# Optimization experiments

Hardware: AMD Instinct MI355X
Metric: run time of the kernel (lower is better)

## Reference

```python
"""Hybrid diffusion / flow-matching backbone: 4 interleaved layers over latent tokens with a context prefix.

Layer i uses token mixer (i mod 3): 0 = multi-head latent attention (DeepSeek-V3 style, 2-D axial rotary
decoupled key, QK-norm), 1 = bidirectional S5 diagonal complex state-space layer + GLU, 2 = bidirectional
Hawk/Griffin RG-LRU recurrent block. Every layer is followed by a squared-ReLU MLP. All sub-layers are
pre-RMSNorm + adaLN (shift, scale, gate) from SiLU(c) for latent tokens and SiLU(c_ctx) for context tokens.
Context tokens run through the same weights but read only context; latent tokens read context + latent.

Inputs: x (BATCH, SEQ, D_MODEL), c (BATCH, D_MODEL), ctx (BATCH, CTX_LEN, D_MODEL), c_ctx (D_MODEL,), weights.
Output: latent stream (BATCH, SEQ, D_MODEL).
"""
import math
import jax, jax.numpy as jnp
from jax import lax

D_MODEL = 1024
BATCH = 4
SEQ = 4096
DEPTH = 4

GRID_W = 64
CTX_LEN = 256
N_MIXERS = 3
D_FF = 4 * D_MODEL
EPS = 1e-6
ROPE_THETA = 10000.0

MLA_HEADS = 8
MLA_NOPE = 128
MLA_ROPE = 64
MLA_V = 128
MLA_Q_LORA = 384
MLA_KV_LORA = 256
MLA_SCALE = 1.0 / math.sqrt(MLA_NOPE + MLA_ROPE)
Q_BLOCK = 128

S5_GROUP = 16
S5_GROUPS = D_MODEL // S5_GROUP
S5_STATE = 64
S5_DT_MIN = 1e-3
S5_DT_MAX = 1e-1

LRU_WIDTH = 5 * D_MODEL // 4
LRU_BLOCKS = 10
LRU_BW = LRU_WIDTH // LRU_BLOCKS
LRU_C = 8.0
CONV_W = 4
CONV_LEFT = 1

N_A = (DEPTH + 2) // 3
N_B = (DEPTH + 1) // 3
N_C = DEPTH // 3


def rmsnorm(x, g):
    xf = x.astype(jnp.float32)
    inv = lax.rsqrt(jnp.mean(xf * xf, axis=-1, keepdims=True) + EPS)
    return (xf * inv * g.astype(jnp.float32)).astype(x.dtype)


def modulate(x, shift, scale):
    return x * (1 + scale) + shift


def sq_relu_mlp(h, w1, w2):
    return jnp.square(jax.nn.relu(h @ w1)) @ w2


def axial_rope_tables(n_tokens):
    rows = n_tokens // GRID_W
    row = jnp.repeat(jnp.arange(rows, dtype=jnp.float32), GRID_W)
    col = jnp.tile(jnp.arange(GRID_W, dtype=jnp.float32), rows)
    n_freq = MLA_ROPE // 4
    freqs = ROPE_THETA ** (-jnp.arange(n_freq, dtype=jnp.float32) / n_freq)
    ang_r = row[:, None] * freqs[None, :]
    ang_c = col[:, None] * freqs[None, :]
    ang = jnp.concatenate([ang_r, ang_r, ang_c, ang_c], axis=-1)
    return jnp.cos(ang), jnp.sin(ang)


def apply_axial_rope(x, cos, sin):
    x1, x2, x3, x4 = jnp.split(x, 4, axis=-1)
    rot = jnp.concatenate([-x2, x1, -x4, x3], axis=-1)
    return x * cos + rot * sin


def mla_queries(h, w_dq, g_q, w_uq, g_qk):
    bsz, n, _ = h.shape
    q = (rmsnorm(h @ w_dq, g_q) @ w_uq).reshape(bsz, n, MLA_HEADS, MLA_NOPE + MLA_ROPE)
    q_nope = rmsnorm(q[..., :MLA_NOPE], g_qk[0, :MLA_NOPE])
    q_rope = rmsnorm(q[..., MLA_NOPE:], g_qk[0, MLA_NOPE:])
    return q_nope, q_rope


def mla_keys(h, w_dkv, g_kv, w_ukv, g_qk):
    bsz, n, _ = h.shape
    kv = h @ w_dkv
    c_kv = rmsnorm(kv[..., :MLA_KV_LORA], g_kv)
    k_rope = rmsnorm(kv[..., MLA_KV_LORA:], g_qk[1, MLA_NOPE:])
    kvu = (c_kv @ w_ukv).reshape(bsz, n, MLA_HEADS, MLA_NOPE + MLA_V)
    k_nope = rmsnorm(kvu[..., :MLA_NOPE], g_qk[1, :MLA_NOPE])
    v = kvu[..., MLA_NOPE:]
    return k_nope, k_rope, v


def mla_attend(q_nope, q_rope, k_nope, k_rope, v):
    s = (jnp.einsum('bqhd,bkhd->bhqk', q_nope, k_nope)
         + jnp.einsum('bqhr,bkr->bhqk', q_rope, k_rope))
    p = jax.nn.softmax(s.astype(jnp.float32) * MLA_SCALE, axis=-1).astype(v.dtype)
    return jnp.einsum('bhqk,bkhd->bqhd', p, v)


def mla_mixer(h, hc, cos, sin, w_dq, g_q, w_uq, w_dkv, g_kv, w_ukv, g_qk, w_o, need_ctx):
    bsz, n_tok, _ = h.shape
    n_ctx = hc.shape[1]
    qn, qr = mla_queries(h, w_dq, g_q, w_uq, g_qk)
    qr = apply_axial_rope(qr, cos[:, None, :], sin[:, None, :])
    kn, kr, v = mla_keys(h, w_dkv, g_kv, w_ukv, g_qk)
    kr = apply_axial_rope(kr, cos, sin)
    ckn, ckr, cv = mla_keys(hc, w_dkv, g_kv, w_ukv, g_qk)
    kn_all = jnp.concatenate([ckn, kn], axis=1)
    kr_all = jnp.concatenate([ckr, kr], axis=1)
    v_all = jnp.concatenate([cv, v], axis=1)
    n_blk = n_tok // Q_BLOCK

    def to_blocks(t):
        return t.reshape((bsz, n_blk, Q_BLOCK) + t.shape[2:]).swapaxes(0, 1)

    o = lax.map(lambda qs: mla_attend(qs[0], qs[1], kn_all, kr_all, v_all),
                (to_blocks(qn), to_blocks(qr)))
    o = o.swapaxes(0, 1).reshape(bsz, n_tok, MLA_HEADS * MLA_V)
    y = o @ w_o
    yc = None
    if need_ctx:
        cqn, cqr = mla_queries(hc, w_dq, g_q, w_uq, g_qk)
        yc = mla_attend(cqn, cqr, ckn, ckr, cv).reshape(bsz, n_ctx, MLA_HEADS * MLA_V) @ w_o
    return y, yc


def _affine_combine(e1, e2):
    a1, b1 = e1
    a2, b2 = e2
    return a2 * a1, a2 * b1 + b2


def linear_scan(a, b, h0, reverse):
    if h0 is not None:
        edge = b.shape[1] - 1 if reverse else 0
        b = b.at[:, edge].add(a[:, edge] * h0)
    _, h = lax.associative_scan(_affine_combine, (a, b), axis=1, reverse=reverse)
    return h


def s5_discretize(a_re, a_im, log_dt, b_re, b_im):
    lam = lax.complex(a_re.astype(jnp.float32), a_im.astype(jnp.float32))
    dt = jnp.exp(log_dt.astype(jnp.float32))[:, None]
    a_bar = jnp.exp(lam * dt)
    b_mat = lax.complex(b_re.astype(jnp.float32), b_im.astype(jnp.float32))
    b_bar = ((a_bar - 1) / lam)[..., None] * b_mat
    return a_bar, b_bar


def s5_glu(y, w_glu, dtype):
    z = jax.nn.gelu(y).astype(dtype)
    zv, zg = jnp.split(z @ w_glu, 2, axis=-1)
    return zv * jax.nn.sigmoid(zg)


def s5_mixer(h, hc, a_re, a_im, log_dt, b_re, b_im, c_re, c_im, d, w_glu, need_ctx):
    bsz, n_tok, _ = h.shape
    n_ctx = hc.shape[1]
    hf = h.astype(jnp.float32)
    hcf = hc.astype(jnp.float32)
    dd = d.astype(jnp.float32)
    u = hf.reshape(bsz, n_tok, S5_GROUPS, S5_GROUP).astype(jnp.complex64)
    uc = hcf.reshape(bsz, n_ctx, S5_GROUPS, S5_GROUP).astype(jnp.complex64)
    y = hf * dd
    yc = hcf * dd if need_ctx else None
    for direction, reverse in enumerate((False, True)):
        a_bar, b_bar = s5_discretize(a_re[direction], a_im[direction], log_dt[direction],
                                     b_re[direction], b_im[direction])
        c_mat = lax.complex(c_re[direction].astype(jnp.float32), c_im[direction].astype(jnp.float32))
        sc = linear_scan(jnp.broadcast_to(a_bar, (1, n_ctx) + a_bar.shape),
                         jnp.einsum('blgi,gpi->blgp', uc, b_bar), None, reverse)
        s0 = sc[:, 0] if reverse else sc[:, -1]
        s = linear_scan(jnp.broadcast_to(a_bar, (1, n_tok) + a_bar.shape),
                        jnp.einsum('blgi,gpi->blgp', u, b_bar), s0, reverse)
        y = y + jnp.real(jnp.einsum('blgp,gip->blgi', s, c_mat)).reshape(bsz, n_tok, D_MODEL)
        if need_ctx:
            yc = yc + jnp.real(jnp.einsum('blgp,gip->blgi', sc, c_mat)).reshape(bsz, n_ctx, D_MODEL)
    out = s5_glu(y, w_glu, h.dtype)
    out_c = s5_glu(yc, w_glu, h.dtype) if need_ctx else None
    return out, out_c


def depthwise_conv(x, w, b):
    out = lax.conv_general_dilated(x, w[:, None, :], window_strides=(1,),
                                   padding=[(CONV_LEFT, CONV_W - 1 - CONV_LEFT)],
                                   dimension_numbers=('NWC', 'WIO', 'NWC'),
                                   feature_group_count=x.shape[-1])
    return out + b


def rglru_coeffs(x, w_gate, b_gate, lam):
    bsz, n, _ = x.shape
    xf = x.astype(jnp.float32)
    xb = xf.reshape(bsz, n, LRU_BLOCKS, LRU_BW)
    gates = jnp.einsum('blnj,gnjk->gblnk', xb, w_gate.astype(jnp.float32)).reshape(2, bsz, n, LRU_WIDTH)
    gates = gates + b_gate.astype(jnp.float32)[:, None, None, :]
    r = jax.nn.sigmoid(gates[0])
    i_gate = jax.nn.sigmoid(gates[1])
    log_a = -LRU_C * r * jax.nn.softplus(-lam.astype(jnp.float32))
    a = jnp.exp(log_a)
    b = jnp.sqrt(-jnp.expm1(2.0 * log_a)) * (i_gate * xf)
    return a, b


def lru_mixer(h, hc, w_in, conv_w, conv_b, w_gate, b_gate, lam, w_out, need_ctx):
    w_g, w_x = w_in[:, :LRU_WIDTH], w_in[:, LRU_WIDTH:]
    xr = depthwise_conv(h @ w_x, conv_w, conv_b)
    xrc = depthwise_conv(hc @ w_x, conv_w, conv_b)
    hs = None
    hsc = None
    for direction, reverse in enumerate((False, True)):
        ac, bc = rglru_coeffs(xrc, w_gate[direction], b_gate[direction], lam[direction])
        sc = linear_scan(ac, bc, None, reverse)
        s0 = sc[:, 0] if reverse else sc[:, -1]
        a, b = rglru_coeffs(xr, w_gate[direction], b_gate[direction], lam[direction])
        s = linear_scan(a, b, s0, reverse)
        hs = s if hs is None else hs + s
        hsc = sc if hsc is None else hsc + sc
    y = (jax.nn.gelu(h @ w_g) * hs.astype(h.dtype)) @ w_out
    yc = (jax.nn.gelu(hc @ w_g) * hsc.astype(hc.dtype)) @ w_out if need_ctx else None
    return y, yc


def setup_inputs(seed: int = 0) -> dict:
    key = jax.random.key(seed)
    keys = iter(jax.random.split(key, 48))
    f32 = jnp.float32
    D = D_MODEL

    def nrm(shape, scale=1.0):
        return jax.random.normal(next(keys), shape, f32) * scale

    def gain(shape):
        return 1.0 + nrm(shape, 0.02)

    n_idx = jnp.arange(S5_STATE, dtype=f32)
    lru_u = jax.random.uniform(next(keys), (N_C, 2, LRU_WIDTH), f32, 0.9, 0.999)
    lru_a = lru_u ** (1.0 / LRU_C)
    return {
        'x': nrm((BATCH, SEQ, D)),
        'c': nrm((BATCH, D)),
        'ctx': nrm((BATCH, CTX_LEN, D)),
        'c_ctx': nrm((D,)),
        'ada_w': nrm((DEPTH, D, 6 * D), 0.5 * D ** -0.5),
        'ada_b': nrm((DEPTH, 6 * D), 0.01),
        'norm_g': gain((DEPTH, 2, D)),
        'mla_w_dq': nrm((N_A, D, MLA_Q_LORA), D ** -0.5),
        'mla_g_q': gain((N_A, MLA_Q_LORA)),
        'mla_w_uq': nrm((N_A, MLA_Q_LORA, MLA_HEADS * (MLA_NOPE + MLA_ROPE)), MLA_Q_LORA ** -0.5),
        'mla_w_dkv': nrm((N_A, D, MLA_KV_LORA + MLA_ROPE), D ** -0.5),
        'mla_g_kv': gain((N_A, MLA_KV_LORA)),
        'mla_w_ukv': nrm((N_A, MLA_KV_LORA, MLA_HEADS * (MLA_NOPE + MLA_V)), MLA_KV_LORA ** -0.5),
        'mla_g_qk': gain((N_A, 2, MLA_NOPE + MLA_ROPE)),
        'mla_w_o': nrm((N_A, MLA_HEADS * MLA_V, D), (MLA_HEADS * MLA_V) ** -0.5),
        's5_a_re': -0.5 + nrm((N_B, 2, S5_GROUPS, S5_STATE), 0.01),
        's5_a_im': math.pi * n_idx + nrm((N_B, 2, S5_GROUPS, S5_STATE), 0.01),
        's5_log_dt': jax.random.uniform(next(keys), (N_B, 2, S5_GROUPS), f32,
                                        math.log(S5_DT_MIN), math.log(S5_DT_MAX)),
        's5_b_re': nrm((N_B, 2, S5_GROUPS, S5_STATE, S5_GROUP), (2 * S5_GROUP) ** -0.5),
        's5_b_im': nrm((N_B, 2, S5_GROUPS, S5_STATE, S5_GROUP), (2 * S5_GROUP) ** -0.5),
        's5_c_re': nrm((N_B, 2, S5_GROUPS, S5_GROUP, S5_STATE), S5_STATE ** -0.5),
        's5_c_im': nrm((N_B, 2, S5_GROUPS, S5_GROUP, S5_STATE), S5_STATE ** -0.5),
        's5_d': nrm((N_B, D)),
        's5_w_glu': nrm((N_B, D, 2 * D), D ** -0.5),
        'lru_w_in': nrm((N_C, D, 2 * LRU_WIDTH), D ** -0.5),
        'lru_conv_w': nrm((N_C, CONV_W, LRU_WIDTH), CONV_W ** -0.5),
        'lru_conv_b': nrm((N_C, LRU_WIDTH), 0.01),
        'lru_w_gate': nrm((N_C, 2, 2, LRU_BLOCKS, LRU_BW, LRU_BW), LRU_BW ** -0.5),
        'lru_b_gate': nrm((N_C, 2, 2, LRU_WIDTH), 0.01),
        'lru_lambda': jnp.log(lru_a) - jnp.log1p(-lru_a),
        'lru_w_out': nrm((N_C, LRU_WIDTH, D), LRU_WIDTH ** -0.5),
        'mlp_w1': nrm((DEPTH, D, D_FF), D ** -0.5),
        'mlp_w2': nrm((DEPTH, D_FF, D), D_FF ** -0.5),
    }


def reference(x, c, ctx, c_ctx, ada_w, ada_b, norm_g,
              mla_w_dq, mla_g_q, mla_w_uq, mla_w_dkv, mla_g_kv, mla_w_ukv, mla_g_qk, mla_w_o,
              s5_a_re, s5_a_im, s5_log_dt, s5_b_re, s5_b_im, s5_c_re, s5_c_im, s5_d, s5_w_glu,
              lru_w_in, lru_conv_w, lru_conv_b, lru_w_gate, lru_b_gate, lru_lambda, lru_w_out,
              mlp_w1, mlp_w2):
    n_tok = x.shape[1]
    cos, sin = axial_rope_tables(n_tok)
    cos = cos.astype(x.dtype)
    sin = sin.astype(x.dtype)
    s_c = jax.nn.silu(c)
    s_cc = jax.nn.silu(c_ctx)
    lat, cx = x, ctx
    for i in range(DEPTH):
        need_ctx = i < DEPTH - 1
        mod = (s_c @ ada_w[i] + ada_b[i])[:, None, :]
        mod_c = (s_cc @ ada_w[i] + ada_b[i])[None, None, :]
        sh_a, sc_a, g_a, sh_m, sc_m, g_m = jnp.split(mod, 6, axis=-1)
        csh_a, csc_a, cg_a, csh_m, csc_m, cg_m = jnp.split(mod_c, 6, axis=-1)
        h = modulate(rmsnorm(lat, norm_g[i, 0]), sh_a, sc_a)
        hc = modulate(rmsnorm(cx, norm_g[i, 0]), csh_a, csc_a)
        kind, j = i % N_MIXERS, i // N_MIXERS
        if kind == 0:
            y, yc = mla_mixer(h, hc, cos, sin, mla_w_dq[j], mla_g_q[j], mla_w_uq[j], mla_w_dkv[j],
                              mla_g_kv[j], mla_w_ukv[j], mla_g_qk[j], mla_w_o[j], need_ctx)
        elif kind == 1:
            y, yc = s5_mixer(h, hc, s5_a_re[j], s5_a_im[j], s5_log_dt[j], s5_b_re[j], s5_b_im[j],
                             s5_c_re[j], s5_c_im[j], s5_d[j], s5_w_glu[j], need_ctx)
        else:
            y, yc = lru_mixer(h, hc, lru_w_in[j], lru_conv_w[j], lru_conv_b[j], lru_w_gate[j],
                              lru_b_gate[j], lru_lambda[j], lru_w_out[j], need_ctx)
        lat = lat + g_a * y
        lat = lat + g_m * sq_relu_mlp(modulate(rmsnorm(lat, norm_g[i, 1]), sh_m, sc_m), mlp_w1[i], mlp_w2[i])
        if need_ctx:
            cx = cx + cg_a * yc
            cx = cx + cg_m * sq_relu_mlp(modulate(rmsnorm(cx, norm_g[i, 1]), csh_m, csc_m),
                                         mlp_w1[i], mlp_w2[i])
    return lat
```

## Files before the change

### kernel.hip

```cpp
#include <hip/hip_runtime.h>
#include <hip/hip_cooperative_groups.h>
#include <cstdio>
#include <cstdint>
namespace cg = cooperative_groups;

#ifndef NAIVE_GEMM
#define NAIVE_GEMM 0
#endif

#define DI __device__ __forceinline__
#define LAS __attribute__((address_space(3)))
typedef unsigned short bf16_t;
typedef short bf16x8 __attribute__((ext_vector_type(8)));
typedef short s16x4 __attribute__((ext_vector_type(4)));
typedef float f32x4 __attribute__((ext_vector_type(4)));
typedef float f32x2 __attribute__((ext_vector_type(2)));
typedef float f32x16 __attribute__((ext_vector_type(16)));
typedef unsigned u32x4 __attribute__((ext_vector_type(4)));
typedef unsigned u32x2 __attribute__((ext_vector_type(2)));

constexpr int DM = 1024, NB = 4, SEQ = 4096, CTXL = 256, RPB = SEQ + CTXL  , MROWS = NB * RPB  ;
constexpr int NTHREADS = 512, NWAVES = 8;
constexpr int LRUW = 1280;
constexpr float EPS = 1e-6f;
constexpr float QSCALE = 0.07216878364870323f * 1.4426950408889634f;

constexpr size_t MiB = 1u << 20;
constexpr size_t WS_MOD = 1 * MiB;
constexpr size_t WS_ROPE = 1 * MiB + 512 * 1024;
constexpr size_t WS_S5C = 2 * MiB;
constexpr size_t WS_CTXLAT = 4 * MiB;
constexpr size_t WS_WMIX = 8 * MiB;
constexpr size_t WS_WMLP = 19 * MiB;
constexpr size_t WS_RL = 35 * MiB;
constexpr size_t WS_T = 69 * MiB;
constexpr size_t WS_END = WS_T + 270 * MiB;
constexpr size_t T_DQKV = 0, T_CQ = 51 * MiB, T_CKV = 64 * MiB, T_KR = 73 * MiB, T_QPRE = 76 * MiB, T_KVPRE = 127 * MiB;
constexpr size_t T_Z = 0, T_S5E = 40 * MiB, T_S5S = 50 * MiB;
constexpr size_t T_GX = 0  , T_LA = 43 * MiB  , T_BB = 129 * MiB, T_XPRE = 43 * MiB  ,
                 T_XR = 215 * MiB, T_GH = 215 * MiB  , T_LP = 258 * MiB, T_LE = 261 * MiB, T_LS = 264 * MiB;
constexpr size_t LRU_DIRSTRIDE = 43 * MiB;
constexpr size_t T_HID = 0;
constexpr size_t T_SLAB_M = 140 * MiB  , T_SLAB_A = 200 * MiB  , T_SLAB_A_LRU = 172 * MiB  ;
constexpr size_t WM_D = 0  , WM_UQ = 1572864  , WM_UKV = WM_UQ + 1179648  , WM_O = WM_UKV + 1048576  ;
constexpr size_t WM_GLU = 0;
constexpr size_t WM_X = 0  , WM_G = 2621440, WM_GATE = 2 * 2621440  , WM_OUT = 3 * 2621440  ;

struct KArgs {
    const float* in[33];
    float* out;
    unsigned char* ws;
};
constexpr int PTAB_OFF = 163072;
struct Params {
    float* out;
    unsigned char* ws;
    const LAS unsigned long long* tab;
};
__device__ __forceinline__ const float* IN(const Params& p, int k) {
    const unsigned long long v = p.tab[k];
    const unsigned lo = __builtin_amdgcn_readfirstlane((unsigned)v), hi = __builtin_amdgcn_readfirstlane((unsigned)(v >> 32));
    return (const float*)(const __attribute__((address_space(1))) float*)(((unsigned long long)hi << 32) | lo);
}

DI float ZF() { float z; asm volatile("v_mov_b32 %0, 0" : "=v"(z)); return z; }
DI int TIDX() { int t = threadIdx.x; asm volatile("" : "+v"(t)); return t; }
DI int BIDX() { int t = blockIdx.x; asm volatile("" : "+s"(t)); return t; }
DI int GDIM() { int t = gridDim.x; asm volatile("" : "+s"(t)); return t; }
typedef __bf16 bf16x2_t __attribute__((ext_vector_type(2)));
DI unsigned pk2(float lo, float hi) { f32x2 v = {lo, hi}; bf16x2_t b = __builtin_convertvector(v, bf16x2_t); return __builtin_bit_cast(unsigned, b); }
DI unsigned f2bf(float f) { return pk2(f, 0.f) & 0xffffu; }
DI float bflo(unsigned w) { return __uint_as_float(w << 16); }
DI float bfhi(unsigned w) { return __uint_as_float(w & 0xffff0000u); }
DI float bf2f(bf16_t h) { return __uint_as_float((unsigned)h << 16); }
DI float wave_sum(float v) {
#pragma unroll
    for (int o = 32; o; o >>= 1) v += __shfl_xor(v, o);
    return v;
}
DI float sigmoidf_(float x) { return __builtin_amdgcn_rcpf(1.f + __builtin_amdgcn_exp2f(-1.4426950408889634f * x)); }
DI float gelu_tanh(float x) {
    const float t = fmaf(x * x, 0.10294324f, 2.3022082f); return x * __builtin_amdgcn_rcpf(1.f + __builtin_amdgcn_exp2f(-x * t));
}
#define LDS_FENCE() asm volatile("s_waitcnt lgkmcnt(0)" ::: "memory")

DI bf16_t* hbuf(const Params& p) { return (bf16_t*)p.out; }

DI void mod_phase(const Params& p, char* lds) {
    float* sv = (float*)lds;
    float* red = (float*)(lds + 20480);
    const int tid = TIDX();
    for (int i = tid; i < 5 * 1024; i += NTHREADS) { const int mi = i >> 10, k = i & 1023; const float x = mi < 4 ? IN(p, 1)[mi * 1024 + k] : IN(p, 3)[k]; sv[i] = x / (1.f + __expf(-x)); }
    __syncthreads();
    float* modv = (float*)(p.ws + WS_MOD);
    for (int grp = BIDX(); grp < 256; grp += GDIM()) {
        const int ks = tid / 24, cq = tid % 24;
        const int col = grp * 96 + cq * 4, layer = col / 6144, cc = col % 6144;
        if (ks < 16) {
            const float* w = IN(p, 4) + (size_t)layer * 1024 * 6144 + cc;
            f32x4 a0 = {0, 0, 0, 0}, a1 = a0, a2 = a0, a3 = a0, a4 = a0;
            for (int k0 = ks * 64; k0 < ks * 64 + 64; k0 += 16) {
                f32x4 wv[16];
#pragma unroll
                for (int u = 0; u < 16; ++u) wv[u] = *(const f32x4*)(w + (size_t)(k0 + u) * 6144);
#pragma unroll
                for (int u = 0; u < 16; ++u) { const int k = k0 + u; a0 += sv[k] * wv[u]; a1 += sv[1024 + k] * wv[u]; a2 += sv[2048 + k] * wv[u]; a3 += sv[3072 + k] * wv[u]; a4 += sv[4096 + k] * wv[u]; }
            }
            f32x4* r = (f32x4*)red + (ks * 24 + cq) * 5;
            r[0] = a0; r[1] = a1; r[2] = a2; r[3] = a3; r[4] = a4;
        }
        __syncthreads();
        if (tid < 120) {
            const int q = tid / 5, mi = tid % 5; const int c2 = grp * 96 + q * 4, l2 = c2 / 6144, cc2 = c2 % 6144;
            f32x4 s = *(const f32x4*)(IN(p, 5) + l2 * 6144 + cc2);
            for (int k2 = 0; k2 < 16; ++k2) s += ((const f32x4*)red)[(k2 * 24 + q) * 5 + mi];
            *(f32x4*)(modv + (size_t)(mi * 4 + l2) * 6144 + cc2) = s;
        }
        __syncthreads();
    }
}

struct PrepCtx { char* ldsw; int gw, nw, lane, tcount; };
DI void prep_T(PrepCtx& c, const float* src, int lds_, int K, int N, bf16_t* dst, int ldd, int zero_delta = 0, int hi_stride = 32, const float* kscale = nullptr) {
    const int ntn = N / 64, nt = (K / 64) * ntn;
    unsigned* T = (unsigned*)c.ldsw;
    const int lane = c.lane, c4 = (lane & 15) * 4, r = lane >> 4, rr = lane >> 3, kc = lane & 7;
    int first = (c.gw - c.tcount) % c.nw; if (first < 0) first += c.nw;
    for (int t = first; t < nt; t += c.nw) {
        const int kt = t / ntn, nn = t - kt * ntn;
        const float* s = src + (size_t)(kt * 64 + 2 * r) * lds_ + nn * 64 + c4;
        f32x4 v0[8], v1[8];
#pragma unroll
        for (int i = 0; i < 8; ++i) { v0[i] = *(const f32x4*)(s + (size_t)(8 * i) * lds_); v1[i] = *(const f32x4*)(s + (size_t)(8 * i + 1) * lds_); }
        if (kscale) {
#pragma unroll
            for (int i = 0; i < 8; ++i) { v0[i] = v0[i] * kscale[kt * 64 + 2 * r + 8 * i]; v1[i] = v1[i] * kscale[kt * 64 + 2 * r + 8 * i + 1]; }
        }
        LDS_FENCE();
#pragma unroll
        for (int i = 0; i < 8; ++i)
#pragma unroll
            for (int e = 0; e < 4; ++e) T[(c4 + e) * 33 + 4 * i + r] = pk2(v0[i][e], v1[i][e]);
        LDS_FENCE();
#pragma unroll
        for (int i = 0; i < 8; ++i) {
            const unsigned* Tr = T + (8 * i + rr) * 33 + 4 * kc;
            const u32x4 w = {Tr[0], Tr[1], Tr[2], Tr[3]};
            const int nrow = 8 * i + rr;
            bf16_t* d = dst + (size_t)(nn * 64 + (nrow >> 5) * hi_stride + (nrow & 31)) * ldd + kt * 64 + 8 * kc;
            *(u32x4*)d = w;
            if (zero_delta) { const unsigned z = __float_as_uint(ZF()); *(u32x4*)(d + zero_delta) = (u32x4){z, z, z, z}; }
        }
    }
    c.tcount += nt;
}
DI void prep_zero_rows(bf16_t* dst, size_t nelem, int first_block = 0) {
    const size_t n8 = nelem / 8; const unsigned z0 = __float_as_uint(ZF()); const u32x4 z = {z0, z0, z0, z0};
    for (size_t i = (size_t)(BIDX() - first_block) * NTHREADS + TIDX(); i < n8; i += (size_t)(GDIM() - first_block) * NTHREADS) ((u32x4*)dst)[i] = z;
}
DI PrepCtx prep_ctx(char* lds, int first_block = 0) {
    PrepCtx c; const int wave = TIDX() >> 6; c.lane = TIDX() & 63; c.ldsw = lds + wave * 8448; c.gw = (BIDX() - first_block) * NWAVES + wave; c.nw = (GDIM() - first_block) * NWAVES; c.tcount = 0; return c;
}
DI void prep_mixer(const Params& p, int layer, char* lds, int first_block = 0) {
    PrepCtx c = prep_ctx(lds, first_block);
    unsigned char* wm = p.ws + WS_WMIX;
    const int kind = layer % 3, j = layer / 3;
    if (kind == 0) {
        bf16_t* Wd = (bf16_t*)(wm + WM_D);
        prep_T(c, IN(p, 7) + (size_t)j * 1024 * 384, 384, 1024, 384, Wd, 1024);
        prep_T(c, IN(p, 10) + (size_t)j * 1024 * 320, 320, 1024, 256, Wd + (size_t)512 * 1024, 1024);
        prep_T(c, IN(p, 10) + (size_t)j * 1024 * 320 + 256, 320, 1024, 64, Wd + (size_t)384 * 1024, 1024);
        prep_zero_rows(Wd + (size_t)448 * 1024, 64 * 1024, first_block);
        for (int hh = 0; hh < 8; ++hh) {
            const float* wsrc = IN(p, 9) + (size_t)j * 384 * 1536 + hh * 192;
            prep_T(c, wsrc, 1536, 384, 128, (bf16_t*)(wm + WM_UQ) + (size_t)(256 * (hh >> 1) + 128 * (hh & 1)) * 384, 384, 0, 32, IN(p, 8) + j * 384);
            prep_T(c, wsrc + 128, 1536, 384, 64, (bf16_t*)(wm + WM_UQ) + (size_t)(256 * (4 + (hh >> 2)) + 32 * (hh & 3)) * 384, 384, 0, 128, IN(p, 8) + j * 384);
        }
        prep_T(c, IN(p, 12) + (size_t)j * 256 * 2048, 2048, 256, 2048, (bf16_t*)(wm + WM_UKV), 256);
        prep_T(c, IN(p, 14) + (size_t)j * 1024 * 1024, 1024, 1024, 1024, (bf16_t*)(wm + WM_O), 1024);
    } else if (kind == 1) {
        bf16_t* Wg = (bf16_t*)(wm + WM_GLU);
        for (int pn = 0; pn < 8; ++pn)
            for (int bj = 0; bj < 2; ++bj)
                prep_T(c, IN(p, 23) + (size_t)j * 1024 * 2048 + bj * 1024 + 128 * pn, 2048, 1024, 128, Wg + (size_t)(256 * pn + 128 * bj) * 1024, 1024);
    } else {
        const float* win = IN(p, 24) + (size_t)j * 1024 * 2560;
        prep_T(c, win + 1280, 2560, 1024, 1280, (bf16_t*)(wm + WM_X), 1024);
        prep_T(c, win, 2560, 1024, 1280, (bf16_t*)(wm + WM_G), 1024);
        bf16_t* Wt = (bf16_t*)(wm + WM_GATE);
        const float* wg = IN(p, 27) + (size_t)j * 2 * 2 * 10 * 128 * 128;
        for (int pr = 0; pr < 5; ++pr)
            for (int bip = 0; bip < 2; ++bip)
                for (int dir = 0; dir < 2; ++dir)
                    for (int gate = 0; gate < 2; ++gate)
                        prep_T(c, wg + (size_t)(((dir * 2 + gate) * 10) + 2 * pr + bip) * 128 * 128, 128, 128, 128,
                               Wt + (size_t)(1024 * pr + ((bip * 2 + dir) * 2 + gate) * 128) * 256 + 128 * bip, 256, bip ? -128 : 128);
        prep_T(c, IN(p, 30) + (size_t)j * 1280 * 1024, 1024, 1280, 1024, (bf16_t*)(wm + WM_OUT), 1280);
    }
}
constexpr size_t T_WMLP1 = 250 * MiB;
DI bf16_t* mlp_wbuf(const Params& p, int layer) { return (bf16_t*)((layer & 1) ? p.ws + WS_T + T_WMLP1 : p.ws + WS_WMLP); }
DI void prep_mlp(const Params& p, int layer, char* lds, int first_block = 0) {
    PrepCtx c = prep_ctx(lds, first_block);
    bf16_t* W1 = mlp_wbuf(p, layer); bf16_t* W2 = W1 + (size_t)4096 * 1024;
    prep_T(c, IN(p, 31) + (size_t)layer * 1024 * 4096, 4096, 1024, 4096, W1, 1024);
    prep_T(c, IN(p, 32) + (size_t)layer * 4096 * 1024, 1024, 4096, 1024, W2, 4096);
}

DI void norm_phase(const Params& p, int layer, int which, bool first, bool latonly, int nslab, const float* slab, const float* sgate, bool glu) {
    const int lane = TIDX() & 63, gw = BIDX() * NWAVES + (TIDX() >> 6), nw = GDIM() * NWAVES;
    const float* modv = (const float*)(p.ws + WS_MOD);
    const float* g = IN(p, 6) + (size_t)(layer * 2 + which) * 1024;
    bf16_t* h = hbuf(p);
    for (int qd = gw; qd < NB * SEQ / 4; qd += nw) {
        const int b = qd / (SEQ / 4), t0 = (qd - b * (SEQ / 4)) * 4;
        const float* src = IN(p, 0) + (size_t)(b * SEQ + t0) * DM;
        const bf16_t* rl = (const bf16_t*)(p.ws + WS_RL) + (size_t)(b * SEQ + t0) * DM;
        const float* md = modv + (size_t)(b * 4 + layer) * 6144 + which * 3072;
        f32x4 v[4][4]; float ss[4];
        if (first) {
#pragma unroll
            for (int r = 0; r < 4; ++r)
#pragma unroll
                for (int j = 0; j < 4; ++j) v[r][j] = *(const f32x4*)(src + (size_t)r * DM + j * 256 + lane * 4);
        } else {
            u32x2 w[4][4];
#pragma unroll
            for (int r = 0; r < 4; ++r)
#pragma unroll
                for (int j = 0; j < 4; ++j) w[r][j] = *(const u32x2*)(rl + (size_t)r * DM + j * 256 + lane * 4);
#pragma unroll
            for (int r = 0; r < 4; ++r)
#pragma unroll
                for (int j = 0; j < 4; ++j) v[r][j] = (f32x4){bflo(w[r][j][0]), bfhi(w[r][j][0]), bflo(w[r][j][1]), bfhi(w[r][j][1])};
        }
        f32x4 mul[4], sh[4];
#pragma unroll
        for (int j = 0; j < 4; ++j) { const int col = j * 256 + lane * 4; mul[j] = *(const f32x4*)(g + col) * (1.f + *(const f32x4*)(md + 1024 + col)); sh[j] = *(const f32x4*)(md + col); }
#pragma unroll
        for (int r = 0; r < 4; ++r) { float a = 0.f;
#pragma unroll
            for (int j = 0; j < 4; ++j) a += v[r][j][0] * v[r][j][0] + v[r][j][1] * v[r][j][1] + v[r][j][2] * v[r][j][2] + v[r][j][3] * v[r][j][3];
            ss[r] = a; }
#pragma unroll
        for (int o = 32; o; o >>= 1) {
#pragma unroll
            for (int r = 0; r < 4; ++r) ss[r] += __shfl_xor(ss[r], o);
        }
        const size_t hrow = (size_t)(b * RPB + CTXL + t0);
#pragma unroll
        for (int r = 0; r < 4; ++r) {
            const float inv = rsqrtf(ss[r] * (1.f / 1024.f) + EPS);
#pragma unroll
            for (int j = 0; j < 4; ++j) {
                const int col = j * 256 + lane * 4;
                const f32x4 o = v[r][j] * inv * mul[j] + sh[j];
                u32x2 w = {pk2(o[0], o[1]), pk2(o[2], o[3])};
                *(u32x2*)(h + (hrow + r) * DM + col) = w;
            }
        }
    }
    if (latonly) return;
    const float* md = modv + (size_t)(4 * 4 + layer) * 6144 + which * 3072;
    for (int cr = gw; cr < NB * CTXL; cr += nw) {
        const int b = cr / CTXL, rb = cr - b * CTXL;
        float* lp = (float*)(p.ws + WS_CTXLAT) + (size_t)cr * DM;
        const float* src = first ? IN(p, 2) + (size_t)cr * DM : lp;
        f32x4 v[4]; float ss = 0.f;
#pragma unroll
        for (int j = 0; j < 4; ++j) v[j] = *(const f32x4*)(src + j * 256 + lane * 4);
        if (nslab) {
#pragma unroll
            for (int j = 0; j < 4; ++j) {
                const int col = j * 256 + lane * 4; f32x4 a = {0.f, 0.f, 0.f, 0.f};
                if (glu) {
                    const float* sp = slab + (size_t)cr * 2048 + (col >> 7) * 256 + (col & 127); f32x4 gz = {0.f, 0.f, 0.f, 0.f};
                    for (int ks = 0; ks < nslab; ++ks) { a += *(const f32x4*)(sp + (size_t)ks * 1024 * 2048); gz += *(const f32x4*)(sp + (size_t)ks * 1024 * 2048 + 128); }
#pragma unroll
                    for (int e = 0; e < 4; ++e) a[e] *= sigmoidf_(gz[e]);
                } else {
                    const float* sp = slab + (size_t)cr * 1024 + col;
                    for (int ks = 0; ks < nslab; ++ks) a += *(const f32x4*)(sp + (size_t)ks * 1024 * 1024);
                }
                v[j] += *(const f32x4*)(sgate + col) * a;
                *(f32x4*)(lp + col) = v[j];
            }
        }
#pragma unroll
        for (int j = 0; j < 4; ++j) ss += v[j][0] * v[j][0] + v[j][1] * v[j][1] + v[j][2] * v[j][2] + v[j][3] * v[j][3];
        ss = wave_sum(ss);
        const float inv = rsqrtf(ss * (1.f / 1024.f) + EPS);
#pragma unroll
        for (int j = 0; j < 4; ++j) {
            const int col = j * 256 + lane * 4;
            if (first) *(f32x4*)(lp + col) = v[j];
            const f32x4 gg = *(const f32x4*)(g + col), sh = *(const f32x4*)(md + col), sc = *(const f32x4*)(md + 1024 + col);
            const f32x4 o = v[j] * inv * gg * (1.f + sc) + sh;
            u32x2 w = {pk2(o[0], o[1]), pk2(o[2], o[3])};
            *(u32x2*)(h + (size_t)(b * RPB + rb) * DM + col) = w;
        }
    }
}

constexpr int BM = 256, BK = 64, HALF = 128, HTB = HALF * BK * 2, NXCD = 8, WGM = 8;
struct Unit { int pm, pn, k0, nt, split, ks; };
enum { EPI_F32 = 0, EPI_BF16 = 1, EPI_RES = 2, EPI_RELU2 = 3, EPI_GLU = 4, EPI_GATES = 5, EPI_GELUMUL = 6, EPI_QN = 8, EPI_KVN = 9, EPI_DQKV = 10 };
struct GemmD {
    const bf16_t* A; const bf16_t* Bt; int lda, ldb, K, nN; int latonly; int koff_shift, koff_mul;
    int kind; int rev; int splitk; float* slab;
    void* out; int ldc;
    const float* gate; int gate_off;
    int layer;
    const float* res_x;
    int final;
    const float* aux0; const float* aux1; const void* aux2; void* out2;
};
DI int lds_byte(int r, int c) { const int st = (r >> 4) * 2 + (c >> 5), rr = r & 15, cc = c & 31, ob = rr * 64 + cc * 2; return st * 1024 + (ob ^ (((ob >> 9) & 1) << 5)); }
DI void stage_rc(int b, int& R, int& C) { const int st = b / 1024, sb = b % 1024, swz = sb ^ (((sb >> 9) & 1) << 5); R = (st >> 1) * 16 + swz / 64; C = (st & 1) * 32 + (swz % 64) / 2; }

DI bool unit_next(const GemmD& g, int i, Unit& u) {
    const bool sk = g.splitk > 0 && !g.latonly;
    const int nM = (g.latonly || sk) ? 64 : 68, nN = g.nN, nwg = nM * nN, G = GDIM(), c = g.rev ? GDIM() - 1 - BIDX() : BIDX();
    const long L = (long)i * G + c;
    u.k0 = 0; u.nt = g.K / BK; u.split = 0; u.ks = 0;
    if (L >= nwg) {
        if (!sk) return false;
        const int tt = (int)(L - nwg); if (tt >= 4 * nN * g.splitk) return false;
        const int ks = tt / (4 * nN), r = tt - ks * 4 * nN;
        u.pm = 17 * (r & 3); u.pn = r >> 2; u.nt = g.K / BK / g.splitk; u.k0 = ks * u.nt * BK; u.split = 1; u.ks = ks; return true;
    }
    int wgid = (int)L; { const int q = nwg / NXCD, r = nwg % NXCD, xcd = wgid % NXCD, off = wgid / NXCD; wgid = (xcd < r ? xcd * (q + 1) : r * (q + 1) + (xcd - r) * q) + off; }
    const int nig = WGM * nN, gid = wgid / nig, fm = gid * WGM, gsz = (nM - fm) < WGM ? (nM - fm) : WGM;
    int pm = fm + ((wgid % nig) % gsz); u.pn = (wgid % nig) / gsz;
    if (nM == 64) pm = 17 * (pm >> 4) + 1 + (pm & 15);
    u.pm = pm; return true;
}

template <int KIND>
DI void epi_loop(const Params& p, const GemmD& g, const f32x4 (&acc)[2][2][4][2], const Unit& u, int wr, int wc, int fr, int fq) {
    const int b = u.pm / 17, tpm = u.pm - 17 * b, mi = tpm == 0 ? 4 : b;
    const float* gatep = nullptr;
    if (KIND == EPI_RES || KIND == EPI_GLU) gatep = g.gate + (size_t)(mi * 4 + g.layer) * 6144 + g.gate_off;
    f32x4 gbias[2][2], gsp[2];
    if (KIND == EPI_GATES) {
        const int dir = u.pn & 1;
#pragma unroll
        for (int n = 0; n < 2; ++n) {
            const int ch = (u.pn >> 1) * 128 + wc * 32 + n * 16 + fq * 4;
            gbias[n][0] = *(const f32x4*)(g.aux0 + (dir * 2 + 0) * LRUW + ch); gbias[n][1] = *(const f32x4*)(g.aux0 + (dir * 2 + 1) * LRUW + ch);
            const f32x4 lam = *(const f32x4*)(g.aux1 + dir * LRUW + ch);
#pragma unroll
            for (int e = 0; e < 4; ++e) gsp[n][e] = -8.f * log1pf(__expf(-lam[e]));
        }
    }
#pragma unroll
    for (int ai = 0; ai < 2; ++ai)
#pragma unroll
        for (int m = 0; m < 4; ++m) {
            const int rb = tpm * 256 + ai * 128 + wr * 64 + m * 16 + fr;
            const int row = b * RPB + rb;
            bf16_t* lb = nullptr; const size_t lrow = (size_t)(b * SEQ + rb - CTXL) * DM;
            if (KIND == EPI_RES || KIND == EPI_GLU) lb = (bf16_t*)(p.ws + WS_RL) + lrow;
#pragma unroll
            for (int n = 0; n < 2; ++n) {
                const int cw = wc * 32 + n * 16 + fq * 4;
                if (KIND == EPI_F32) {
#pragma unroll
                    for (int bj = 0; bj < 2; ++bj) *(f32x4*)((float*)g.out + (size_t)row * g.ldc + u.pn * 256 + bj * 128 + cw) = acc[ai][bj][m][n];
                } else if (KIND == EPI_BF16) {
#pragma unroll
                    for (int bj = 0; bj < 2; ++bj) { const f32x4 v = acc[ai][bj][m][n]; u32x2 w = {pk2(v[0], v[1]), pk2(v[2], v[3])};
                        *(u32x2*)((bf16_t*)g.out + (size_t)row * g.ldc + u.pn * 256 + bj * 128 + cw) = w; }
                } else if (KIND == EPI_RELU2) {
#pragma unroll
                    for (int bj = 0; bj < 2; ++bj) { f32x4 v = acc[ai][bj][m][n];
#pragma unroll
                        for (int e = 0; e < 4; ++e) { const float r = fmaxf(v[e], 0.f); v[e] = r * r; }
                        u32x2 w = {pk2(v[0], v[1]), pk2(v[2], v[3])};
                        *(u32x2*)((bf16_t*)g.out + (size_t)row * g.ldc + u.pn * 256 + bj * 128 + cw) = w; }
                } else if (KIND == EPI_RES) {
#pragma unroll
                    for (int bj = 0; bj < 2; ++bj) { const int col = u.pn * 256 + bj * 128 + cw;
                        const f32x4 gt = *(const f32x4*)(gatep + col);
                        f32x4 v;
                        if (g.res_x) v = *(const f32x4*)(g.res_x + lrow + col);
                        else { const u32x2 w = *(const u32x2*)(lb + col); v = (f32x4){bflo(w[0]), bfhi(w[0]), bflo(w[1]), bfhi(w[1])}; }
                        v += gt * acc[ai][bj][m][n];
                        if (g.final) *(f32x4*)(p.out + lrow + col) = v;
                        else { const u32x2 o = {pk2(v[0], v[1]), pk2(v[2], v[3])}; *(u32x2*)(lb + col) = o; } }
                } else if (KIND == EPI_GLU) {
                    const int col = u.pn * 128 + cw;
                    const f32x4 zv = acc[ai][0][m][n], zg = acc[ai][1][m][n];
                    const f32x4 gt = *(const f32x4*)(gatep + col); const u32x2 w = *(const u32x2*)(lb + col);
                    f32x4 v = {bflo(w[0]), bfhi(w[0]), bflo(w[1]), bfhi(w[1])};
#pragma unroll
                    for (int e = 0; e < 4; ++e) v[e] += gt[e] * zv[e] * sigmoidf_(zg[e]);
                    const u32x2 o = {pk2(v[0], v[1]), pk2(v[2], v[3])}; *(u32x2*)(lb + col) = o;
                } else if (KIND == EPI_GATES) {
                    const int dir = u.pn & 1;
                    const int ch = (u.pn >> 1) * 128 + cw;
                    const u32x2 xw = *(const u32x2*)((const bf16_t*)g.aux2 + (size_t)row * LRUW + ch);
                    const float xr[4] = {bflo(xw[0]), bfhi(xw[0]), bflo(xw[1]), bfhi(xw[1])};
                    float la[4], bb[4];
#pragma unroll
                    for (int e = 0; e < 4; ++e) {
                        const float r = __builtin_amdgcn_rcpf(1.f + __expf(-(acc[ai][0][m][n][e] + gbias[n][0][e]))), ig = __builtin_amdgcn_rcpf(1.f + __expf(-(acc[ai][1][m][n][e] + gbias[n][1][e])));
                        const float l = gsp[n][e] * r;
                        const float x = 2.f * l;
                        const float om = -x * (1.f + x * (0.5f + x * (0.16666667f + x * (0.041666668f + x * 0.008333334f))));
                        la[e] = l; bb[e] = __builtin_amdgcn_sqrtf(fmaxf(om, 0.f)) * (ig * xr[e]);
                    }
                    u32x2 wl = {pk2(la[0], la[1]), pk2(la[2], la[3])}, wb = {pk2(bb[0], bb[1]), pk2(bb[2], bb[3])};
                    *(u32x2*)((bf16_t*)((unsigned char*)g.out + dir * LRU_DIRSTRIDE) + (size_t)row * LRUW + ch) = wl;
                    *(u32x2*)((bf16_t*)((unsigned char*)g.out2 + dir * LRU_DIRSTRIDE) + (size_t)row * LRUW + ch) = wb;
                } else if (KIND == EPI_GELUMUL) {
#pragma unroll
                    for (int bj = 0; bj < 2; ++bj) { const int col = u.pn * 256 + bj * 128 + cw; f32x4 v = acc[ai][bj][m][n];
#pragma unroll
                        for (int e = 0; e < 4; ++e) v[e] = gelu_tanh(v[e]);
                        u32x2 w = {pk2(v[0], v[1]), pk2(v[2], v[3])};
                        *(u32x2*)((bf16_t*)g.out + (size_t)row * g.ldc + col) = w; }
                }
            }
        }
}

constexpr int XCH_OFF = 131072;
DI void epi_rowstats(const f32x4 (&acc)[2][2][4][2], float (&ps)[2][4][2]) {
#pragma unroll
    for (int ai = 0; ai < 2; ++ai)
#pragma unroll
        for (int m = 0; m < 4; ++m)
#pragma unroll
            for (int bj = 0; bj < 2; ++bj) {
                float s = 0.f;
#pragma unroll
                for (int n = 0; n < 2; ++n) { const f32x4 v = acc[ai][bj][m][n]; s += v[0] * v[0] + v[1] * v[1] + v[2] * v[2] + v[3] * v[3]; }
                s += __shfl_xor(s, 16); s += __shfl_xor(s, 32);
                ps[ai][m][bj] = s;
            }
}
DI void epi_exchange(LAS unsigned char* lds, const float (&ps)[2][4][2], float (&tot)[2][4][2], int wr, int wc, int fr, int fq) {
    LAS float* X = (LAS float*)(lds + XCH_OFF);
    if (fq == 0) {
#pragma unroll
        for (int ai = 0; ai < 2; ++ai)
#pragma unroll
            for (int m = 0; m < 4; ++m)
#pragma unroll
                for (int bj = 0; bj < 2; ++bj) X[((ai * 128 + wr * 64 + m * 16 + fr) * 2 + bj) * 4 + wc] = ps[ai][m][bj];
    }
    asm volatile("s_waitcnt lgkmcnt(0)" ::: "memory"); __builtin_amdgcn_s_barrier(); asm volatile("" ::: "memory");
#pragma unroll
    for (int ai = 0; ai < 2; ++ai)
#pragma unroll
        for (int m = 0; m < 4; ++m)
#pragma unroll
            for (int bj = 0; bj < 2; ++bj) { const f32x4 t = *(const LAS f32x4*)(X + ((ai * 128 + wr * 64 + m * 16 + fr) * 2 + bj) * 4); tot[ai][m][bj] = (t[0] + t[1]) + (t[2] + t[3]); }
}
DI void epi_qn(const Params& p, const GemmD& g, LAS unsigned char* lds, const f32x4 (&acc)[2][2][4][2], const Unit& u, int wr, int wc, int fr, int fq) {
    const int b = u.pm / 17, tpm = u.pm - 17 * b;
    float ps[2][4][2]; epi_rowstats(acc, ps);
    bf16_t* Q = (bf16_t*)g.out; const float* gqk = g.aux0;
    const float* DQSS = (const float*)(p.ws + WS_T + T_DQKV);
    if (u.pn < 4) {
        float tot[2][4][2]; epi_exchange(lds, ps, tot, wr, wc, fr, fq);
        f32x4 gn[2];
#pragma unroll
        for (int n = 0; n < 2; ++n) gn[n] = *(const f32x4*)(gqk + wc * 32 + n * 16 + fq * 4);
#pragma unroll
        for (int ai = 0; ai < 2; ++ai)
#pragma unroll
            for (int m = 0; m < 4; ++m) {
                const int row = b * RPB + tpm * 256 + ai * 128 + wr * 64 + m * 16 + fr;
                float epsq;
                { const f32x4 d0 = *(const f32x4*)(DQSS + (size_t)row * 16), d1 = *(const f32x4*)(DQSS + (size_t)row * 16 + 4), d2 = *(const f32x4*)(DQSS + (size_t)row * 16 + 8);
                  const float ms = (((d0[0] + d0[1]) + (d0[2] + d0[3])) + ((d1[0] + d1[1]) + (d1[2] + d1[3])) + ((d2[0] + d2[1]) + (d2[2] + d2[3]))) * (1.f / 384.f); epsq = EPS * (ms + EPS); }
#pragma unroll
                for (int bj = 0; bj < 2; ++bj) {
                    const float inv = rsqrtf(tot[ai][m][bj] * (1.f / 128.f) + epsq) * QSCALE;
#pragma unroll
                    for (int n = 0; n < 2; ++n) { const f32x4 v = acc[ai][bj][m][n] * inv * gn[n]; u32x2 w = {pk2(v[0], v[1]), pk2(v[2], v[3])};
                        *(u32x2*)(Q + (size_t)row * 1536 + (2 * u.pn + bj) * 192 + wc * 32 + n * 16 + fq * 4) = w; }
                }
            }
    } else {
        const int hh = 4 * (u.pn - 4) + wc; const float* tb = (const float*)(p.ws + WS_ROPE);
        f32x4 gr[2][2];
#pragma unroll
        for (int bj = 0; bj < 2; ++bj)
#pragma unroll
            for (int n = 0; n < 2; ++n) gr[bj][n] = *(const f32x4*)(gqk + 128 + bj * 32 + n * 16 + fq * 4);
#pragma unroll
        for (int ai = 0; ai < 2; ++ai)
#pragma unroll
            for (int m = 0; m < 4; ++m) {
                const int rb = tpm * 256 + ai * 128 + wr * 64 + m * 16 + fr, row = b * RPB + rb, t = rb - CTXL;
                float epsq;
                { const f32x4 d0 = *(const f32x4*)(DQSS + (size_t)row * 16), d1 = *(const f32x4*)(DQSS + (size_t)row * 16 + 4), d2 = *(const f32x4*)(DQSS + (size_t)row * 16 + 8);
                  const float ms = (((d0[0] + d0[1]) + (d0[2] + d0[3])) + ((d1[0] + d1[1]) + (d1[2] + d1[3])) + ((d2[0] + d2[1]) + (d2[2] + d2[3]))) * (1.f / 384.f); epsq = EPS * (ms + EPS); }
                const float inv = rsqrtf((ps[ai][m][0] + ps[ai][m][1]) * (1.f / 64.f) + epsq);
#pragma unroll
                for (int bj = 0; bj < 2; ++bj) {
                    f32x4 x0 = acc[ai][bj][m][0] * inv * gr[bj][0], x1 = acc[ai][bj][m][1] * inv * gr[bj][1];
                    if (tpm != 0) {
                        const int pos = bj == 0 ? (t >> 6) : (t & 63);
                        const f32x4 cs = *(const f32x4*)(tb + pos * 32 + fq * 4), sn = *(const f32x4*)(tb + pos * 32 + 16 + fq * 4);
                        const f32x4 y0 = x0 * cs - x1 * sn, y1 = x1 * cs + x0 * sn; x0 = y0; x1 = y1;
                    }
                    x0 = x0 * QSCALE; x1 = x1 * QSCALE;
                    u32x2 w0 = {pk2(x0[0], x0[1]), pk2(x0[2], x0[3])}, w1 = {pk2(x1[0], x1[1]), pk2(x1[2], x1[3])};
                    bf16_t* qd = Q + (size_t)row * 1536 + hh * 192 + 128 + bj * 32 + fq * 4;
                    *(u32x2*)qd = w0; *(u32x2*)(qd + 16) = w1;
                }
            }
    }
}

DI void epi_dqkv(const Params& p, const GemmD& g, LAS unsigned char* lds, const f32x4 (&acc)[2][2][4][2], const Unit& u, int wr, int wc, int fr, int fq) {
    const int b = u.pm / 17, tpm = u.pm - 17 * b;
    float ps[2][4][2]; epi_rowstats(acc, ps);
    bf16_t* CQ = (bf16_t*)(p.ws + WS_T + T_CQ); bf16_t* CKV = (bf16_t*)(p.ws + WS_T + T_CKV); bf16_t* KR = (bf16_t*)(p.ws + WS_T + T_KR);
    float* DQSS = (float*)(p.ws + WS_T + T_DQKV);
    float tot[2][4][2];
    if (u.pn != 0) epi_exchange(lds, ps, tot, wr, wc, fr, fq);
    f32x4 gk[2]; const float* tb = (const float*)(p.ws + WS_ROPE);
    if (u.pn == 1) { gk[0] = wc < 2 ? *(const f32x4*)(g.aux1 + wc * 32 + fq * 4) : (f32x4){0.f, 0.f, 0.f, 0.f}; gk[1] = wc < 2 ? *(const f32x4*)(g.aux1 + wc * 32 + 16 + fq * 4) : (f32x4){0.f, 0.f, 0.f, 0.f}; }
#pragma unroll
    for (int ai = 0; ai < 2; ++ai)
#pragma unroll
        for (int m = 0; m < 4; ++m) {
            const int rb = tpm * 256 + ai * 128 + wr * 64 + m * 16 + fr, row = b * RPB + rb;
            if (u.pn == 0 || u.pn == 1) {
                const int nh = u.pn == 0 ? 2 : 1;
#pragma unroll
                for (int bj = 0; bj < 2; ++bj) {
                    if (bj < nh) {
#pragma unroll
                        for (int n = 0; n < 2; ++n) { const f32x4 v = acc[ai][bj][m][n]; u32x2 w = {pk2(v[0], v[1]), pk2(v[2], v[3])};
                            *(u32x2*)(CQ + (size_t)row * 384 + u.pn * 256 + bj * 128 + wc * 32 + n * 16 + fq * 4) = w; }
                        if (fq == 0) DQSS[(size_t)row * 16 + u.pn * 8 + bj * 4 + wc] = ps[ai][m][bj];
                    }
                }
            }
            if (u.pn == 1 && wc < 2) {
                const float inv = rsqrtf(tot[ai][m][1] * (1.f / 64.f) + EPS);
                f32x4 x0 = acc[ai][1][m][0] * inv * gk[0], x1 = acc[ai][1][m][1] * inv * gk[1];
                if (tpm != 0) {
                    const int t = rb - CTXL, pos = wc == 0 ? (t >> 6) : (t & 63);
                    const f32x4 cs = *(const f32x4*)(tb + pos * 32 + fq * 4), sn = *(const f32x4*)(tb + pos * 32 + 16 + fq * 4);
                    const f32x4 y0 = x0 * cs - x1 * sn, y1 = x1 * cs + x0 * sn; x0 = y0; x1 = y1;
                }
                u32x2 w0 = {pk2(x0[0], x0[1]), pk2(x0[2], x0[3])}, w1 = {pk2(x1[0], x1[1]), pk2(x1[2], x1[3])};
                bf16_t* kd = KR + (size_t)row * 64 + wc * 32 + fq * 4;
                *(u32x2*)kd = w0; *(u32x2*)(kd + 16) = w1;
            }
            if (u.pn == 2) {
                const float inv = rsqrtf((tot[ai][m][0] + tot[ai][m][1]) * (1.f / 256.f) + EPS);
#pragma unroll
                for (int bj = 0; bj < 2; ++bj)
#pragma unroll
                    for (int n = 0; n < 2; ++n) { const int col = bj * 128 + wc * 32 + n * 16 + fq * 4;
                        const f32x4 v = acc[ai][bj][m][n] * inv * *(const f32x4*)(g.aux0 + col); u32x2 w = {pk2(v[0], v[1]), pk2(v[2], v[3])};
                        *(u32x2*)(CKV + (size_t)row * 256 + col) = w; }
            }
        }
}
DI void epi_kvn(const Params& p, const GemmD& g, LAS unsigned char* lds, const f32x4 (&acc)[2][2][4][2], const Unit& u, int wr, int wc, int fr, int fq) {
    const int b = u.pm / 17, tpm = u.pm - 17 * b;
    float ps[2][4][2], tot[2][4][2]; epi_rowstats(acc, ps); epi_exchange(lds, ps, tot, wr, wc, fr, fq);
    bf16_t* KV = (bf16_t*)g.out; const float* gk = g.aux0;
    f32x4 gn[2];
#pragma unroll
    for (int n = 0; n < 2; ++n) gn[n] = *(const f32x4*)(gk + wc * 32 + n * 16 + fq * 4);
#pragma unroll
    for (int ai = 0; ai < 2; ++ai)
#pragma unroll
        for (int m = 0; m < 4; ++m) {
            const int row = b * RPB + tpm * 256 + ai * 128 + wr * 64 + m * 16 + fr;
            const float inv = rsqrtf(tot[ai][m][0] * (1.f / 128.f) + EPS);
            bf16_t* kd = KV + (size_t)row * 2048 + u.pn * 256 + wc * 32 + fq * 4;
#pragma unroll
            for (int n = 0; n < 2; ++n) {
                const f32x4 k = acc[ai][0][m][n] * inv * gn[n], v = acc[ai][1][m][n];
                u32x2 wk = {pk2(k[0], k[1]), pk2(k[2], k[3])}, wv = {pk2(v[0], v[1]), pk2(v[2], v[3])};
                *(u32x2*)(kd + n * 16) = wk; *(u32x2*)(kd + 128 + n * 16) = wv;
            }
        }
}
DI void epilogue(const Params& p, const GemmD& g, LAS unsigned char* lds, const f32x4 (&acc)[2][2][4][2], const Unit& u, int wr, int wc, int fr, int fq) {
    asm volatile("" : "+v"(fr), "+v"(fq));
    if (u.split) {
        const int b = u.pm / 17;
#pragma unroll
        for (int ai = 0; ai < 2; ++ai)
#pragma unroll
            for (int m = 0; m < 4; ++m) {
                float* sp = g.slab + ((size_t)u.ks * 1024 + (b * CTXL + ai * 128 + wr * 64 + m * 16 + fr)) * (size_t)(g.nN * 256) + u.pn * 256 + wc * 32 + fq * 4;
#pragma unroll
                for (int bj = 0; bj < 2; ++bj)
#pragma unroll
                    for (int n = 0; n < 2; ++n) *(f32x4*)(sp + bj * 128 + n * 16) = acc[ai][bj][m][n];
            }
        return;
    }
    switch (g.kind) {
        case EPI_F32: epi_loop<EPI_F32>(p, g, acc, u, wr, wc, fr, fq); break;
        case EPI_BF16: epi_loop<EPI_BF16>(p, g, acc, u, wr, wc, fr, fq); break;
        case EPI_RES: epi_loop<EPI_RES>(p, g, acc, u, wr, wc, fr, fq); break;
        case EPI_RELU2: epi_loop<EPI_RELU2>(p, g, acc, u, wr, wc, fr, fq); break;
        case EPI_GLU: epi_loop<EPI_GLU>(p, g, acc, u, wr, wc, fr, fq); break;
        case EPI_GATES: epi_loop<EPI_GATES>(p, g, acc, u, wr, wc, fr, fq); break;
        case EPI_QN: epi_qn(p, g, lds, acc, u, wr, wc, fr, fq); break;
        case EPI_KVN: epi_kvn(p, g, lds, acc, u, wr, wc, fr, fq); break;
        case EPI_DQKV: epi_dqkv(p, g, lds, acc, u, wr, wc, fr, fq); break;
        default: epi_loop<EPI_GELUMUL>(p, g, acc, u, wr, wc, fr, fq); break;
    }
}

struct GemmD;
DI GemmD make_gemm(const Params& p, int gid, int layer, bool dry);
#if NAIVE_GEMM
DI void gemm_phase(const Params& p, LAS unsigned char* lds, const GemmD& g, int gid, int layer, bool dry) {
    const int tid = TIDX(), wid = tid >> 6, lane = tid & 63, wr = wid >> 2, wc = wid & 3, fr = lane & 15, fq = lane >> 4;
    Unit u;
    for (int ui = 0; unit_next(g, ui, u); ++ui) {
        f32x4 acc[2][2][4][2];
#pragma unroll
        for (int a = 0; a < 2; ++a)
#pragma unroll
            for (int b = 0; b < 2; ++b)
#pragma unroll
                for (int m = 0; m < 4; ++m)
#pragma unroll
                    for (int n = 0; n < 2; ++n) { const float z = ZF(); acc[a][b][m][n] = (f32x4){z, z, z, z}; }
        const bf16_t* A = g.A + (size_t)u.pm * 256 * g.lda + (size_t)((u.pn >> g.koff_shift) * g.koff_mul);
        const bf16_t* B = g.Bt + (size_t)u.pn * 256 * g.ldb;
        for (int k0 = u.k0; k0 < u.k0 + u.nt * BK; k0 += 32) {
            bf16x8 af[2][4], bfr[2][2];
#pragma unroll
            for (int ai = 0; ai < 2; ++ai)
#pragma unroll
                for (int m = 0; m < 4; ++m) af[ai][m] = *(const bf16x8*)(A + (size_t)(ai * 128 + wr * 64 + m * 16 + fr) * g.lda + k0 + fq * 8);
#pragma unroll
            for (int bj = 0; bj < 2; ++bj)
#pragma unroll
                for (int n = 0; n < 2; ++n) bfr[bj][n] = *(const bf16x8*)(B + (size_t)(bj * 128 + wc * 32 + n * 16 + fr) * g.ldb + k0 + fq * 8);
#pragma unroll
            for (int ai = 0; ai < 2; ++ai)
#pragma unroll
                for (int bj = 0; bj < 2; ++bj)
#pragma unroll
                    for (int m = 0; m < 4; ++m)
#pragma unroll
                        for (int n = 0; n < 2; ++n) acc[ai][bj][m][n] = __builtin_amdgcn_mfma_f32_16x16x32_bf16(bfr[bj][n], af[ai][m], acc[ai][bj][m][n], 0, 0, 0);
        }
        epilogue(p, g, lds, acc, u, wr, wc, fr, fq);
    }
}
#else
DI void gemm_phase(const Params& p, LAS unsigned char* lds, const GemmD& g, int gid, int layer, bool dry) {
    const int tid = TIDX(), wid = __builtin_amdgcn_readfirstlane(tid >> 6), lane = tid & 63, wr = wid >> 2, wc = wid & 3, fr = lane & 15, fq = lane >> 4;
    unsigned voffA[2], voffB[2];
#pragma unroll
    for (int i = 0; i < 2; ++i) { int R, C; stage_rc(tid * 16 + i * 8192, R, C); voffA[i] = (unsigned)(R * g.lda + C) * 2u; voffB[i] = (unsigned)(R * g.ldb + C) * 2u; }
    const size_t kstep = (size_t)(BK * 2);
    const size_t hstepA = (size_t)HALF * g.lda * 2, hstepB = (size_t)HALF * g.ldb * 2;
    const unsigned ldsw = (unsigned)wid * 1024u;
    const int aoff = lds_byte(wr * 64 + fr, fq * 8), boff = lds_byte(wc * 32 + fr, fq * 8);
#define PG8_SA(b, h) (((b) * 2 + (h)) * HTB)
#define PG8_SB(b, h) ((4 + (b) * 2 + (h)) * HTB)
#define PG8_STAGE(bufoff, gbase, voff) do { _Pragma("unroll") for (int _i = 0; _i < 2; ++_i) \
        __builtin_amdgcn_global_load_lds((const unsigned*)((const char*)(gbase) + (voff)[_i]), (LAS unsigned*)(lds + (bufoff) + ldsw + _i * 8192), 16, 0, 0); } while (0)
#define PG8_LDA(dst, b, h) do { _Pragma("unroll") for (int m = 0; m < 4; ++m) _Pragma("unroll") for (int k = 0; k < 2; ++k) dst[m][k] = *(const LAS bf16x8*)(lds + PG8_SA(b, h) + aoff + m * 2048 + k * 1024); } while (0)
#define PG8_LDB(dst, b, h) do { _Pragma("unroll") for (int n = 0; n < 2; ++n) _Pragma("unroll") for (int k = 0; k < 2; ++k) dst[n][k] = *(const LAS bf16x8*)(lds + PG8_SB(b, h) + boff + n * 2048 + k * 1024); } while (0)
#define PG8_MMA(ai, bj, At, Bt) do { __builtin_amdgcn_s_setprio(1); _Pragma("unroll") for (int m = 0; m < 4; ++m) _Pragma("unroll") for (int n = 0; n < 2; ++n) _Pragma("unroll") for (int k = 0; k < 2; ++k) \
        acc[ai][bj][m][n] = __builtin_amdgcn_mfma_f32_16x16x32_bf16(Bt[n][k], At[m][k], acc[ai][bj][m][n], 0, 0, 0); __builtin_amdgcn_s_setprio(0); } while (0)
#define PG8_WAIT_V(n) asm volatile("s_waitcnt vmcnt(" #n ")" ::: "memory")
#define PG8_WAIT_L(n) asm volatile("s_waitcnt lgkmcnt(" #n ")" ::: "memory")
#define PG8_BAR __builtin_amdgcn_s_barrier()
#define PG8_SCHED __builtin_amdgcn_sched_barrier(0)
    Unit cur, nxt; int ui = 0;
    if (!unit_next(g, 0, cur)) return;
    f32x4 acc[2][2][4][2];
#pragma unroll
    for (int a = 0; a < 2; ++a)
#pragma unroll
        for (int b = 0; b < 2; ++b)
#pragma unroll
            for (int m = 0; m < 4; ++m)
#pragma unroll
                for (int n = 0; n < 2; ++n) { const float z = ZF(); acc[a][b][m][n] = (f32x4){z, z, z, z}; }
    bf16x8 At[4][2], B0[2][2], B1[2][2];
    const char* cA = (const char*)g.A + (size_t)cur.pm * 2 * hstepA + (size_t)((cur.pn >> g.koff_shift) * g.koff_mul + cur.k0) * 2;
    const char* cB = (const char*)g.Bt + (size_t)cur.pn * 2 * hstepB + (size_t)cur.k0 * 2;
    PG8_STAGE(PG8_SB(0, 0), cB, voffB); PG8_STAGE(PG8_SB(0, 1), cB + hstepB, voffB); PG8_STAGE(PG8_SA(0, 0), cA, voffA); PG8_STAGE(PG8_SA(0, 1), cA + hstepA, voffA);
    if (wr == 1) PG8_BAR;
    PG8_WAIT_V(2); PG8_BAR;
    PG8_STAGE(PG8_SB(1, 0), cB + kstep, voffB); PG8_STAGE(PG8_SA(1, 0), cA + kstep, voffA); PG8_STAGE(PG8_SB(1, 1), cB + hstepB + kstep, voffB);
    PG8_WAIT_V(6); PG8_BAR;
    for (;;) {
        const bool has_next = unit_next(g, ui + 1, nxt);
        const char* nA = has_next ? (const char*)g.A + (size_t)nxt.pm * 2 * hstepA + (size_t)((nxt.pn >> g.koff_shift) * g.koff_mul + nxt.k0) * 2 : cA;
        const char* nB = has_next ? (const char*)g.Bt + (size_t)nxt.pn * 2 * hstepB + (size_t)nxt.k0 * 2 : cB;
        const int nt = cur.nt;
        for (int t = 0; t < nt; t += 2) {
            const bool last = (t == nt - 2);
            const char* a1 = cA + (size_t)(t + 1) * kstep;
            const char* a2 = last ? nA : cA + (size_t)(t + 2) * kstep; const char* b2 = last ? nB : cB + (size_t)(t + 2) * kstep;
            const char* a3 = a2 + kstep; const char* b3 = b2 + kstep;
            PG8_LDB(B0, 0, 0); PG8_LDB(B1, 0, 1); PG8_SCHED; PG8_LDA(At, 0, 0); PG8_STAGE(PG8_SA(1, 1), a1 + hstepA, voffA);
            PG8_WAIT_V(8); PG8_WAIT_L(0); PG8_BAR; PG8_MMA(0, 0, At, B0); PG8_MMA(0, 1, At, B1); PG8_BAR; PG8_SCHED;
            PG8_LDA(At, 0, 1); PG8_STAGE(PG8_SB(0, 0), b2, voffB); PG8_STAGE(PG8_SB(0, 1), b2 + hstepB, voffB); PG8_STAGE(PG8_SA(0, 0), a2, voffA);
            PG8_WAIT_V(8); PG8_WAIT_L(0); PG8_BAR; PG8_MMA(1, 0, At, B0); PG8_MMA(1, 1, At, B1); PG8_BAR; PG8_SCHED;
            PG8_LDB(B0, 1, 0); PG8_LDB(B1, 1, 1); PG8_SCHED; PG8_LDA(At, 1, 0); PG8_STAGE(PG8_SA(0, 1), a2 + hstepA, voffA);
            PG8_WAIT_V(8); PG8_WAIT_L(0); PG8_BAR; PG8_MMA(0, 0, At, B0); PG8_MMA(0, 1, At, B1); PG8_BAR; PG8_SCHED;
            PG8_LDA(At, 1, 1); PG8_STAGE(PG8_SB(1, 0), b3, voffB); PG8_STAGE(PG8_SB(1, 1), b3 + hstepB, voffB); PG8_STAGE(PG8_SA(1, 0), a3, voffA);
            PG8_WAIT_V(8); PG8_WAIT_L(0); PG8_BAR; PG8_MMA(1, 0, At, B0); PG8_MMA(1, 1, At, B1); PG8_BAR; PG8_SCHED;
        }
        if (wr == 0) PG8_BAR;
        { int g2 = gid; asm volatile("" : "+s"(g2));
          const GemmD ge = make_gemm(p, g2, layer, dry); epilogue(p, ge, lds, acc, cur, wr, wc, fr, fq); }
        if (!has_next) break;
#pragma unroll
        for (int a = 0; a < 2; ++a)
#pragma unroll
            for (int b = 0; b < 2; ++b)
#pragma unroll
                for (int m = 0; m < 4; ++m)
#pragma unroll
                    for (int n = 0; n < 2; ++n) { const float z = ZF(); acc[a][b][m][n] = (f32x4){z, z, z, z}; }
        cur = nxt; cA = nA; cB = nB; ++ui;
        if (wr == 1) PG8_BAR;
    }
    PG8_WAIT_V(0);
    PG8_BAR;
#undef PG8_SA
#undef PG8_SB
#undef PG8_STAGE
#undef PG8_LDA
#undef PG8_LDB
#undef PG8_MMA
#undef PG8_WAIT_V
#undef PG8_WAIT_L
#undef PG8_BAR
#undef PG8_SCHED
}
#endif

DI void rope_cs(int pos, int k, float& cs, float& sn) { const float f = exp2f(-(float)k * (13.287712379549449f / 16.f)); sincosf((float)pos * f, &sn, &cs); }

DI void rope_table(const Params& p) {
    const int gt = BIDX() * NTHREADS + TIDX();
    if (gt < 64 * 16) { const int pos = gt >> 4, k = gt & 15; float cs, sn; rope_cs(pos, k, cs, sn); float* tb = (float*)(p.ws + WS_ROPE); tb[pos * 32 + k] = cs; tb[pos * 32 + 16 + k] = sn; }
}
DI float sum8(float v) { v += __shfl_xor(v, 1); v += __shfl_xor(v, 2); v += __shfl_xor(v, 4); return v; }
DI void mla_rowop_a3(const Params& p, int j) {
    const int lane = TIDX() & 63, gw = BIDX() * NWAVES + (TIDX() >> 6), nw = GDIM() * NWAVES;
    const float* dq = (const float*)(p.ws + WS_T + T_DQKV);
    bf16_t* cq = (bf16_t*)(p.ws + WS_T + T_CQ); bf16_t* ckv = (bf16_t*)(p.ws + WS_T + T_CKV); bf16_t* kr = (bf16_t*)(p.ws + WS_T + T_KR);
    const float* tb = (const float*)(p.ws + WS_ROPE);
    const float* gq = IN(p, 8) + j * 384; const float* gkv = IN(p, 11) + j * 256; const float* gkr = IN(p, 13) + j * 384 + 192 + 128;
    const bool isq1 = lane < 32, iskr = lane >= 32 && lane < 48;
    const f32x4 g0 = *(const f32x4*)(gq + 4 * lane);
    const f32x4 g1 = isq1 ? *(const f32x4*)(gq + 256 + 4 * lane) : *(const f32x4*)(gkv + 4 * (lane - 32));
    f32x4 g2 = {0.f, 0.f, 0.f, 0.f}; if (lane < 32) g2 = *(const f32x4*)(gkv + 128 + 4 * lane); else if (iskr) g2 = *(const f32x4*)(gkr + 4 * (lane - 32));
    for (int r0 = gw * 2; r0 < MROWS; r0 += nw * 2) {
        f32x4 v[2][3]; float s0[2], s1[2], s2[2];
#pragma unroll
        for (int rr = 0; rr < 2; ++rr) {
            const float* s = dq + (size_t)(r0 + rr) * 768 + 4 * lane;
            v[rr][0] = *(const f32x4*)s; v[rr][1] = *(const f32x4*)(s + 256); v[rr][2] = lane < 48 ? *(const f32x4*)(s + 512) : (f32x4){0.f, 0.f, 0.f, 0.f};
        }
#pragma unroll
        for (int rr = 0; rr < 2; ++rr) {
            const float q0 = v[rr][0][0] * v[rr][0][0] + v[rr][0][1] * v[rr][0][1] + v[rr][0][2] * v[rr][0][2] + v[rr][0][3] * v[rr][0][3];
            const float q1 = v[rr][1][0] * v[rr][1][0] + v[rr][1][1] * v[rr][1][1] + v[rr][1][2] * v[rr][1][2] + v[rr][1][3] * v[rr][1][3];
            const float q2 = v[rr][2][0] * v[rr][2][0] + v[rr][2][1] * v[rr][2][1] + v[rr][2][2] * v[rr][2][2] + v[rr][2][3] * v[rr][2][3];
            s0[rr] = q0 + (isq1 ? q1 : 0.f); s1[rr] = (isq1 ? 0.f : q1) + (lane < 32 ? q2 : 0.f); s2[rr] = iskr ? q2 : 0.f;
        }
#pragma unroll
        for (int o = 32; o; o >>= 1) {
#pragma unroll
            for (int rr = 0; rr < 2; ++rr) { s0[rr] += __shfl_xor(s0[rr], o); s1[rr] += __shfl_xor(s1[rr], o); s2[rr] += __shfl_xor(s2[rr], o); }
        }
#pragma unroll
        for (int rr = 0; rr < 2; ++rr) {
            const int row = r0 + rr, b = row / RPB, rb = row - b * RPB;
            const float i0 = rsqrtf(s0[rr] * (1.f / 384.f) + EPS), i1 = rsqrtf(s1[rr] * (1.f / 256.f) + EPS), i2 = rsqrtf(s2[rr] * (1.f / 64.f) + EPS);
            { const f32x4 o = v[rr][0] * i0 * g0; u32x2 w = {pk2(o[0], o[1]), pk2(o[2], o[3])}; *(u32x2*)(cq + (size_t)row * 384 + 4 * lane) = w; }
            if (isq1) { const f32x4 o = v[rr][1] * i0 * g1; u32x2 w = {pk2(o[0], o[1]), pk2(o[2], o[3])}; *(u32x2*)(cq + (size_t)row * 384 + 256 + 4 * lane) = w; }
            else { const f32x4 o = v[rr][1] * i1 * g1; u32x2 w = {pk2(o[0], o[1]), pk2(o[2], o[3])}; *(u32x2*)(ckv + (size_t)row * 256 + 4 * (lane - 32)) = w; }
            if (lane < 32) { const f32x4 o = v[rr][2] * i1 * g2; u32x2 w = {pk2(o[0], o[1]), pk2(o[2], o[3])}; *(u32x2*)(ckv + (size_t)row * 256 + 128 + 4 * lane) = w; }
            f32x4 x = v[rr][2] * i2 * g2;
            f32x4 xp; xp[0] = __shfl_xor(x[0], 4); xp[1] = __shfl_xor(x[1], 4); xp[2] = __shfl_xor(x[2], 4); xp[3] = __shfl_xor(x[3], 4);
            if (iskr) {
                if (rb >= CTXL) {
                    const int t = rb - CTXL, d0 = 4 * (lane - 32), q4 = d0 >> 4, k0 = d0 & 15, pos = q4 < 2 ? (t >> 6) : (t & 63);
                    const f32x4 cs = *(const f32x4*)(tb + pos * 32 + k0), sn = *(const f32x4*)(tb + pos * 32 + 16 + k0);
                    x = x * cs + ((q4 & 1) ? xp : -xp) * sn;
                }
                u32x2 w = {pk2(x[0], x[1]), pk2(x[2], x[3])}; *(u32x2*)(kr + (size_t)row * 64 + 4 * (lane - 32)) = w;
            }
        }
    }
}
DI void mla_rowop_a5(const Params& p, int j, bool latonly) {
    const int lane = TIDX() & 63, gw = BIDX() * NWAVES + (TIDX() >> 6), nw = GDIM() * NWAVES;
    const int hg = lane >> 3, l8 = lane & 7, q4 = l8 >> 1, k0 = 8 * (l8 & 1);
    bf16_t* qp = (bf16_t*)(p.ws + WS_T + T_QPRE); bf16_t* kv = (bf16_t*)(p.ws + WS_T + T_KVPRE);
    const float* tb = (const float*)(p.ws + WS_ROPE);
    const float* gqk = IN(p, 13) + j * 384;
    f32x4 gqn[4], gqr[2], gkn[4];
#pragma unroll
    for (int i = 0; i < 4; ++i) { gqn[i] = *(const f32x4*)(gqk + 16 * l8 + 4 * i); gkn[i] = *(const f32x4*)(gqk + 192 + 16 * l8 + 4 * i); }
    gqr[0] = *(const f32x4*)(gqk + 128 + 8 * l8); gqr[1] = *(const f32x4*)(gqk + 128 + 8 * l8 + 4);
    for (int r0 = gw * 2; r0 < MROWS; r0 += nw * 2) {
        const int b = r0 / RPB, rb0 = r0 - b * RPB; const bool isctx = rb0 < CTXL;
        const bool doq = !(latonly && isctx);
        u32x4 qn[2][2], qrp[2], kn[2][2];
#pragma unroll
        for (int rr = 0; rr < 2; ++rr) {
            const bf16_t* qr = qp + (size_t)(r0 + rr) * 1536 + hg * 192; const bf16_t* kr_ = kv + (size_t)(r0 + rr) * 2048 + hg * 256 + 16 * l8;
            if (doq) { qn[rr][0] = *(const u32x4*)(qr + 16 * l8); qn[rr][1] = *(const u32x4*)(qr + 16 * l8 + 8); qrp[rr] = *(const u32x4*)(qr + 128 + 8 * l8); }
            else { qn[rr][0] = qn[rr][1] = qrp[rr] = (u32x4){0, 0, 0, 0}; }
            kn[rr][0] = *(const u32x4*)kr_; kn[rr][1] = *(const u32x4*)(kr_ + 8);
        }
#pragma unroll
        for (int rr = 0; rr < 2; ++rr) {
            const int row = r0 + rr;
            float a[16], r[8], k[16];
#pragma unroll
            for (int i = 0; i < 4; ++i) { a[2 * i] = bflo(qn[rr][0][i]); a[2 * i + 1] = bfhi(qn[rr][0][i]); a[8 + 2 * i] = bflo(qn[rr][1][i]); a[8 + 2 * i + 1] = bfhi(qn[rr][1][i]);
                r[2 * i] = bflo(qrp[rr][i]); r[2 * i + 1] = bfhi(qrp[rr][i]);
                k[2 * i] = bflo(kn[rr][0][i]); k[2 * i + 1] = bfhi(kn[rr][0][i]); k[8 + 2 * i] = bflo(kn[rr][1][i]); k[8 + 2 * i + 1] = bfhi(kn[rr][1][i]); }
            float sa = 0.f, sr = 0.f, sk = 0.f;
#pragma unroll
            for (int i = 0; i < 16; ++i) { sa += a[i] * a[i]; sk += k[i] * k[i]; }
#pragma unroll
            for (int i = 0; i < 8; ++i) sr += r[i] * r[i];
            sa = sum8(sa); sr = sum8(sr); sk = sum8(sk);
            const float ia = rsqrtf(sa * (1.f / 128.f) + EPS) * QSCALE, ir = rsqrtf(sr * (1.f / 64.f) + EPS), ik = rsqrtf(sk * (1.f / 128.f) + EPS);
            if (doq) {
                bf16_t* qr = qp + (size_t)row * 1536 + hg * 192;
                u32x4 w0, w1;
#pragma unroll
                for (int i = 0; i < 4; ++i) { w0[i] = pk2(a[2 * i] * ia * gqn[i >> 1][(2 * i) & 3], a[2 * i + 1] * ia * gqn[i >> 1][(2 * i + 1) & 3]);
                    w1[i] = pk2(a[8 + 2 * i] * ia * gqn[2 + (i >> 1)][(2 * i) & 3], a[8 + 2 * i + 1] * ia * gqn[2 + (i >> 1)][(2 * i + 1) & 3]); }
                *(u32x4*)(qr + 16 * l8) = w0; *(u32x4*)(qr + 16 * l8 + 8) = w1;
                float x[8];
#pragma unroll
                for (int i = 0; i < 8; ++i) x[i] = r[i] * ir * gqr[i >> 2][i & 3];
                if (!isctx) {
                    const int t = rb0 + rr - CTXL, pos = q4 < 2 ? (t >> 6) : (t & 63);
                    const f32x4 c0 = *(const f32x4*)(tb + pos * 32 + k0), c1 = *(const f32x4*)(tb + pos * 32 + k0 + 4), s0 = *(const f32x4*)(tb + pos * 32 + 16 + k0), s1 = *(const f32x4*)(tb + pos * 32 + 16 + k0 + 4);
#pragma unroll
                    for (int i = 0; i < 8; ++i) { const float xp = __shfl_xor(x[i], 2); const float cs = i < 4 ? c0[i & 3] : c1[i & 3], sn = i < 4 ? s0[i & 3] : s1[i & 3];
                        x[i] = x[i] * cs + ((q4 & 1) ? xp : -xp) * sn; }
                }
                u32x4 wr_;
#pragma unroll
                for (int i = 0; i < 4; ++i) wr_[i] = pk2(x[2 * i] * QSCALE, x[2 * i + 1] * QSCALE);
                *(u32x4*)(qr + 128 + 8 * l8) = wr_;
            }
            bf16_t* kr_ = kv + (size_t)row * 2048 + hg * 256 + 16 * l8;
            u32x4 k0w, k1w;
#pragma unroll
            for (int i = 0; i < 4; ++i) { k0w[i] = pk2(k[2 * i] * ik * gkn[i >> 1][(2 * i) & 3], k[2 * i + 1] * ik * gkn[i >> 1][(2 * i + 1) & 3]);
                k1w[i] = pk2(k[8 + 2 * i] * ik * gkn[2 + (i >> 1)][(2 * i) & 3], k[8 + 2 * i + 1] * ik * gkn[2 + (i >> 1)][(2 * i + 1) & 3]); }
            *(u32x4*)kr_ = k0w; *(u32x4*)(kr_ + 8) = k1w;
        }
    }
}

namespace attn {
constexpr int LDQ = 1536, LDKN = 2048, LDKR = 64, LDO = 1024, KVBLK = 64;
constexpr int SHM_V = KVBLK * 128 * 2, SHM_KN = KVBLK * 128 * 2, SHM_KR = KVBLK * 64 * 2;
constexpr int OFF_V = 0, OFF_KN = 2 * SHM_V, OFF_KR = OFF_KN + 2 * SHM_KN, OFF_WS = OFF_KR + 2 * SHM_KR, OFF_QR = OFF_WS + NWAVES * 64 * 4, LDS_BYTES = OFF_QR + NWAVES * 4096;
constexpr float THRL = 8.f * 1.4426950408889634f;
#define KSWZ(row, colB) ((row) * 256 + ((colB) ^ (((row) & 7) << 4)))
#define RSWZ(row, colB) ((row) * 128 + ((colB) ^ ((((row) >> 1) & 7) << 4)))
#define SBAR() __builtin_amdgcn_sched_barrier(0)
DI int crow(int r, int hi) { return (r & 3) + 8 * (r >> 2) + 4 * hi; }
DI unsigned cvtpk(float lo, float hi) { unsigned r; asm volatile("v_cvt_pk_bf16_f32 %0, %1, %2" : "=v"(r) : "v"(lo), "v"(hi)); return r; }

DI void partialSM(f32x16& p0, f32x16& p1, float& m_reg, float& mn, float& alpha) {
    float pmax = p0[0];
#pragma unroll
    for (int r = 1; r < 16; ++r) pmax = fmaxf(pmax, p0[r]);
#pragma unroll
    for (int r = 0; r < 16; ++r) pmax = fmaxf(pmax, p1[r]);
    { auto rr = __builtin_amdgcn_permlane32_swap(__float_as_uint(pmax), __float_as_uint(pmax), false, false);
      pmax = fmaxf(__uint_as_float(rr[0]), __uint_as_float(rr[1])); }
    if (__builtin_expect(__all(pmax - m_reg <= THRL), 1)) { mn = m_reg; alpha = 1.f; }
    else { mn = fmaxf(m_reg, pmax); alpha = __builtin_amdgcn_exp2f(m_reg - mn); m_reg = mn; }
#pragma unroll
    for (int r = 0; r < 16; ++r) p0[r] = p0[r] - mn;
#pragma unroll
    for (int r = 0; r < 16; ++r) p1[r] = p1[r] - mn;
#pragma unroll
    for (int r = 0; r < 16; ++r) p0[r] = __builtin_amdgcn_exp2f(p0[r]);
}
DI void finishSM(f32x16& p0, f32x16& p1, float alpha, float& l_reg, bf16x8& pa0, bf16x8& pa1, bf16x8& pa2, bf16x8& pa3) {
#pragma unroll
    for (int r = 0; r < 16; ++r) p1[r] = __builtin_amdgcn_exp2f(p1[r]);
    float ps = 0;
#pragma unroll
    for (int r = 0; r < 16; ++r) ps += p0[r];
#pragma unroll
    for (int r = 0; r < 16; ++r) ps += p1[r];
    { auto rr = __builtin_amdgcn_permlane32_swap(__float_as_uint(ps), __float_as_uint(ps), false, false);
      ps = __uint_as_float(rr[0]) + __uint_as_float(rr[1]); }
    l_reg = l_reg * alpha + ps;
#define PK4(P, BASE, OUT) do { unsigned a0 = cvtpk(P[BASE + 0], P[BASE + 1]), a1 = cvtpk(P[BASE + 2], P[BASE + 3]);   \
    unsigned b0 = cvtpk(P[BASE + 4], P[BASE + 5]), b1 = cvtpk(P[BASE + 6], P[BASE + 7]);                              \
    auto r0 = __builtin_amdgcn_permlane32_swap(a0, b0, false, false); auto r1 = __builtin_amdgcn_permlane32_swap(a1, b1, false, false); \
    u32x4 w = {r0[0], r1[0], r0[1], r1[1]}; OUT = *reinterpret_cast<bf16x8*>(&w); } while (0)
    PK4(p0, 0, pa0); PK4(p0, 8, pa1); PK4(p1, 0, pa2); PK4(p1, 8, pa3);
#undef PK4
}
DI void qkt(f32x16& p0, f32x16& p1, const char* Kn, const char* Kr, const bf16x8* qr, const char* qrl, int r32, int hi) {
    p0 = f32x16{}; p1 = f32x16{};
#pragma unroll
    for (int d0 = 0; d0 < 8; ++d0) { const int cb = (d0 * 16 + hi * 8) * 2;
        const bf16x8 b0 = *reinterpret_cast<const bf16x8*>(Kn + KSWZ(r32, cb));
        const bf16x8 b1 = *reinterpret_cast<const bf16x8*>(Kn + KSWZ(32 + r32, cb));
        p0 = __builtin_amdgcn_mfma_f32_32x32x16_bf16(b0, qr[d0], p0, 0, 0, 0);
        p1 = __builtin_amdgcn_mfma_f32_32x32x16_bf16(b1, qr[d0], p1, 0, 0, 0); }
#pragma unroll
    for (int d0 = 0; d0 < 4; ++d0) { const int cb = (d0 * 16 + hi * 8) * 2;
        const bf16x8 b0 = *reinterpret_cast<const bf16x8*>(Kr + RSWZ(r32, cb));
        const bf16x8 b1 = *reinterpret_cast<const bf16x8*>(Kr + RSWZ(32 + r32, cb));
        const bf16x8 qf = *reinterpret_cast<const bf16x8*>(qrl + d0 * 1024);
        p0 = __builtin_amdgcn_mfma_f32_32x32x16_bf16(b0, qf, p0, 0, 0, 0);
        p1 = __builtin_amdgcn_mfma_f32_32x32x16_bf16(b1, qf, p1, 0, 0, 0); }
}
DI int v_st(int k, int c) { const int kk = (k & ~0xC) | ((k & 4) << 1) | ((k & 8) >> 1); return ((kk >> 3) * 4 + (c >> 5)) * 512 + ((kk & 7) * 32 + (c & 31)) * 2; }
DI int v_rd_base(int lane) { return ((lane & 3) << 3) | (((lane >> 2) & 3) << 6) | (((lane >> 4) & 1) << 5) | (((lane >> 5) & 1) << 8); }
constexpr int v_rd_off(int d0, int ks, int half) { return d0 * 512 + ks * 4096 + half * 2048; }
template <int OFF> DI s16x4 tr_read(int vb) { s16x4 r; asm volatile("ds_read_b64_tr_b16 %0, %1 offset:%2" : "=&v"(r) : "v"(vb), "i"(OFF) : "memory"); return r; }
template <int D0> DI void pv_one(f32x16& od, int vb, bf16x8 pa0, bf16x8 pa1, bf16x8 pa2, bf16x8 pa3) {
    const s16x4 l0 = tr_read<v_rd_off(D0, 0, 0)>(vb), h0 = tr_read<v_rd_off(D0, 0, 1)>(vb), l1 = tr_read<v_rd_off(D0, 1, 0)>(vb), h1 = tr_read<v_rd_off(D0, 1, 1)>(vb);
    const s16x4 l2 = tr_read<v_rd_off(D0, 2, 0)>(vb), h2 = tr_read<v_rd_off(D0, 2, 1)>(vb), l3 = tr_read<v_rd_off(D0, 3, 0)>(vb), h3 = tr_read<v_rd_off(D0, 3, 1)>(vb);
    asm volatile("s_waitcnt lgkmcnt(0)" ::: "memory"); SBAR();
#define PK(L, H) (bf16x8){L[0], L[1], L[2], L[3], H[0], H[1], H[2], H[3]}
    od = __builtin_amdgcn_mfma_f32_32x32x16_bf16(pa0, PK(l0, h0), od, 0, 0, 0);
    od = __builtin_amdgcn_mfma_f32_32x32x16_bf16(pa1, PK(l1, h1), od, 0, 0, 0);
    od = __builtin_amdgcn_mfma_f32_32x32x16_bf16(pa2, PK(l2, h2), od, 0, 0, 0);
    od = __builtin_amdgcn_mfma_f32_32x32x16_bf16(pa3, PK(l3, h3), od, 0, 0, 0);
#undef PK
}
DI void pv_d0(f32x16* o, int vb, bf16x8 pa0, bf16x8 pa1, bf16x8 pa2, bf16x8 pa3) {
    pv_one<0>(o[0], vb, pa0, pa1, pa2, pa3); pv_one<1>(o[1], vb, pa0, pa1, pa2, pa3); pv_one<2>(o[2], vb, pa0, pa1, pa2, pa3); pv_one<3>(o[3], vb, pa0, pa1, pa2, pa3);
}
DI void attn_unit(const bf16_t* __restrict__ Qb, const bf16_t* __restrict__ Knb, const bf16_t* __restrict__ Krb, const bf16_t* __restrict__ Vb, bf16_t* __restrict__ Ob, int seq, char* lds) {
    const int tid = TIDX(), wid = tid >> 6, lane = tid & 63, r32 = lane & 31, hi = lane >> 5;
    char* V_lds = lds + OFF_V; char* Kn_lds = lds + OFF_KN; char* Kr_lds = lds + OFF_KR;
    float* ws = (float*)(lds + OFF_WS) + wid * 64; float* li_l = ws; float* al_l = ws + 32;
    float m_reg = -1e30f, l_reg = 0; f32x16 o[4] = {}; bf16x8 qr[8];
    const bf16_t* Qw = Qb + (long)(wid * 32 + r32) * LDQ + hi * 8;
    char* qrl = lds + OFF_QR + wid * 4096 + lane * 16;
#pragma unroll
    for (int d0 = 0; d0 < 8; ++d0) qr[d0] = *reinterpret_cast<const bf16x8*>(Qw + d0 * 16);
#pragma unroll
    for (int d0 = 0; d0 < 4; ++d0) *reinterpret_cast<bf16x8*>(qrl + d0 * 1024) = *reinterpret_cast<const bf16x8*>(Qw + 128 + d0 * 16);
    const int sr = tid >> 4, sc = (tid & 15) * 8, vst0 = v_st(sr, sc), vst1 = v_st(32 + sr, sc);
    const int rr_ = tid >> 3, rc_ = (tid & 7) * 8;
    const int vb0 = (int)(uintptr_t)V_lds + v_rd_base(lane);
    struct { bf16x8 vs0, vs1, ks0, ks1, kr; } sr_[1];
#define SLOAD(i, k0) do { sr_[i].vs0 = *(const bf16x8*)(&Vb[(long)((k0) + sr) * LDKN + sc]); sr_[i].vs1 = *(const bf16x8*)(&Vb[(long)((k0) + 32 + sr) * LDKN + sc]); \
    sr_[i].ks0 = *(const bf16x8*)(&Knb[(long)((k0) + sr) * LDKN + sc]); sr_[i].ks1 = *(const bf16x8*)(&Knb[(long)((k0) + 32 + sr) * LDKN + sc]); \
    sr_[i].kr = *(const bf16x8*)(&Krb[(long)((k0) + rr_) * LDKR + rc_]); } while (0)
#define SWRITE(b, i) do { *(bf16x8*)(V_lds + (b) * SHM_V + vst0) = sr_[i].vs0; *(bf16x8*)(V_lds + (b) * SHM_V + vst1) = sr_[i].vs1; const int kc = sc * 2; \
    *(bf16x8*)(Kn_lds + (b) * SHM_KN + KSWZ(sr, kc)) = sr_[i].ks0; *(bf16x8*)(Kn_lds + (b) * SHM_KN + KSWZ(32 + sr, kc)) = sr_[i].ks1; \
    *(bf16x8*)(Kr_lds + (b) * SHM_KR + RSWZ(rr_, rc_ * 2)) = sr_[i].kr; } while (0)
#define SWAIT() asm volatile("s_waitcnt vmcnt(0)" ::: "memory")
#define RESC(a) do { if (__any((a) < 1.f)) { if (hi == 0) al_l[r32] = (a); asm volatile("s_waitcnt lgkmcnt(0)" ::: "memory"); \
    _Pragma("unroll") for (int d = 0; d < 4; ++d) _Pragma("unroll") for (int r = 0; r < 16; ++r) o[d][r] *= al_l[crow(r, hi)]; } } while (0)
    f32x16 pA0, pA1, pB0, pB1; float mnA, mnB, alA, alB; bf16x8 pa0, pa1, pa2, pa3; const int NT = seq / KVBLK;
    constexpr int SE = 0, SO = 0;
    SLOAD(SE, 0); asm volatile("s_waitcnt vmcnt(0)" ::: "memory"); SWRITE(0, SE); __syncthreads();
    qkt(pA0, pA1, Kn_lds, Kr_lds, qr, qrl, r32, hi); partialSM(pA0, pA1, m_reg, mnA, alA);
    SLOAD(SO, KVBLK);
    SWAIT(); SWRITE(1, SO); __syncthreads();
    for (int j = 1; j + 1 < NT; j += 2) {
        SBAR(); qkt(pB0, pB1, Kn_lds + SHM_KN, Kr_lds + SHM_KR, qr, qrl, r32, hi);
        finishSM(pA0, pA1, alA, l_reg, pa0, pa1, pa2, pa3); SBAR();
        SLOAD(SE, (j + 1) * KVBLK); SBAR();
        pv_d0(o, vb0, pa0, pa1, pa2, pa3); partialSM(pB0, pB1, m_reg, mnB, alB);
        __syncthreads(); SWAIT(); SWRITE(0, SE);
        RESC(alB); __syncthreads();
        SBAR(); qkt(pA0, pA1, Kn_lds, Kr_lds, qr, qrl, r32, hi);
        finishSM(pB0, pB1, alB, l_reg, pa0, pa1, pa2, pa3); SBAR();
        SLOAD(SO, (j + 2) * KVBLK); SBAR();
        pv_d0(o, vb0 + SHM_V, pa0, pa1, pa2, pa3); partialSM(pA0, pA1, m_reg, mnA, alA);
        __syncthreads(); SWAIT(); SWRITE(1, SO);
        RESC(alA); __syncthreads();
    }
    SBAR(); qkt(pB0, pB1, Kn_lds + SHM_KN, Kr_lds + SHM_KR, qr, qrl, r32, hi);
    finishSM(pA0, pA1, alA, l_reg, pa0, pa1, pa2, pa3); SBAR();
    pv_d0(o, vb0, pa0, pa1, pa2, pa3); partialSM(pB0, pB1, m_reg, mnB, alB);
    __syncthreads(); RESC(alB);
    finishSM(pB0, pB1, alB, l_reg, pa0, pa1, pa2, pa3); SBAR();
    pv_d0(o, vb0 + SHM_V, pa0, pa1, pa2, pa3);
    if (hi == 0) li_l[r32] = l_reg; asm volatile("s_waitcnt lgkmcnt(0)" ::: "memory");
    float rli[16];
#pragma unroll
    for (int r = 0; r < 16; ++r) rli[r] = __builtin_amdgcn_rcpf(li_l[crow(r, hi)]);
    bf16_t* Ow = Ob + (long)(wid * 32) * LDO;
#pragma unroll
    for (int r = 0; r < 16; ++r) { const int orow = crow(r, hi);
#pragma unroll
        for (int d0 = 0; d0 < 4; ++d0) Ow[(long)orow * LDO + d0 * 32 + r32] = (bf16_t)f2bf(o[d0][r] * rli[r]); }
// ... 114 lines not shown
    for (int task = gw; task < NB * S5_NCH * 64; task += nw) {
        const int g = task & 63, bc = task >> 6, c = bc % S5_NCH, b = bc / S5_NCH;
        const int row0 = b * RPB + c * S5_CH;
        bf16x8 uf[8]; s5_load_u(h, row0, g, lane, uf);
        for (int dir = 0; dir < 2; ++dir) {
            bf16x8 bf[8], cf[4]; f32x2 ab, a128; s5_load_frags(p, dir, g, lane, bf, cf, ab, a128);
            f32x2 st = {0.f, 0.f}; f32x4 dummy = {0, 0, 0, 0};
            if (dir == 0) {
#pragma unroll
                for (int sb = 0; sb < 8; ++sb) s5_sub<false, false>(uf[sb], bf, cf, ab, st, dummy, wl, lane);
            } else {
#pragma unroll
                for (int sb = 0; sb < 8; ++sb) s5_sub<false, true>(uf[7 - sb], bf, cf, ab, st, dummy, wl, lane);
            }
            E[(((size_t)(b * 64 + g) * 2 + dir) * S5_NCH + c) * 64 + lane] = st;
        }
    }
}
template <int DIR> DI void s5_chain(const f32x2* Eb, f32x2* Sb, f32x2 a128) {
    f32x2 e[S5_NCH];
#pragma unroll
    for (int k = 0; k < S5_NCH; ++k) e[k] = Eb[k * 64];
    float zz = 0.f; asm volatile("" : "+v"(zz));
    f32x2 st = {zz, zz};
#pragma unroll
    for (int k = 0; k < S5_NCH; ++k) {
        const int c = DIR == 0 ? k : (k < 2 ? 1 - k : S5_NCH + 1 - k);
        Sb[c * 64] = st;
        st = cmul(a128, st); st.x += e[c].x; st.y += e[c].y;
    }
}
DI void s5_carry(const Params& p) {
    const int lane = TIDX() & 63, gw = BIDX() * NWAVES + (TIDX() >> 6), nw = GDIM() * NWAVES;
    for (int w = gw; w < NB * 64 * 2; w += nw) {
        const int dir = w & 1, g = (w >> 1) & 63;
        const f32x2 a128 = ((const f32x2*)(p.ws + WS_S5C + S5_A128))[(dir * 64 + g) * 64 + lane];
        const f32x2* Eb = (const f32x2*)(p.ws + WS_T + T_S5E) + (size_t)w * S5_NCH * 64 + lane;
        f32x2* Sb = (f32x2*)(p.ws + WS_T + T_S5S) + (size_t)w * S5_NCH * 64 + lane;
        if (dir == 0) s5_chain<0>(Eb, Sb, a128); else s5_chain<1>(Eb, Sb, a128);
    }
}
DI void s5_pass3(const Params& p, int j, bool latonly, char* lds) {
    const int lane = TIDX() & 63, wave = TIDX() >> 6, gw = BIDX() * NWAVES + wave, nw = GDIM() * NWAVES;
    char* wl = lds + wave * S5_WLDS;
    const bf16_t* h = hbuf(p);
    const f32x2* S = (const f32x2*)(p.ws + WS_T + T_S5S);
    bf16_t* z = (bf16_t*)(p.ws + WS_T + T_Z);
    const float* dd = IN(p, 22) + j * 1024;
    for (int task = gw; task < NB * S5_NCH * 64; task += nw) {
        const int g = task & 63, bc = task >> 6, c = bc % S5_NCH, b = bc / S5_NCH;
        if (latonly && c < 2) continue;
        const int row0 = b * RPB + c * S5_CH;
        bf16x8 uf[8]; s5_load_u(h, row0, g, lane, uf);
        f32x4 yacc[8];
#pragma unroll
        for (int i = 0; i < 8; ++i) { const float z = ZF(); yacc[i] = (f32x4){z, z, z, z}; }
        for (int dir = 0; dir < 2; ++dir) {
            bf16x8 bf[8], cf[4]; f32x2 ab, a128; s5_load_frags(p, dir, g, lane, bf, cf, ab, a128);
            f32x2 st = S[(((size_t)(b * 64 + g) * 2 + dir) * S5_NCH + c) * 64 + lane];
            if (dir == 0) {
#pragma unroll
                for (int sb = 0; sb < 8; ++sb) s5_sub<true, false>(uf[sb], bf, cf, ab, st, yacc[sb], wl, lane);
            } else {
#pragma unroll
                for (int sb = 0; sb < 8; ++sb) s5_sub<true, true>(uf[7 - sb], bf, cf, ab, st, yacc[7 - sb], wl, lane);
            }
        }
        const int i = lane & 15, q = lane >> 4; const float dv = dd[16 * g + i];
#pragma unroll
        for (int sb = 0; sb < 8; ++sb)
#pragma unroll
            for (int r = 0; r < 4; ++r) {
                const size_t off = (size_t)(row0 + 16 * sb + 4 * q + r) * DM + 16 * g + i;
                const float y = bf2f(h[off]) * dv + yacc[sb][r];
                z[off] = (bf16_t)f2bf(gelu_tanh(y));
            }
    }
}


#ifndef S5_PROBE
#define S5_PROBE 0
#endif
#ifndef S5_REPS
#define S5_REPS 1
#endif
namespace s5v2 {
constexpr size_t C_APOW = 0, C_A128 = 589824, C_COEF = C_A128 + 65536;
constexpr size_t T_XS = 40 * MiB;
constexpr int L_WE = 0, L_CA = 0, L_TEND = 69632, L_CARRY = 69632  , L_BBAR = 69632  , L_KP = 104448, L_PW = 120832, L_APOW = 137216, L_C = 146432, RS = 136;
DI f32x2 cexp_(float re, float im) { float sn, cs; sincosf(im, &sn, &cs); const float e = expf(re); return (f32x2){e * cs, e * sn}; }
DI void prep(const Params& p) {
    const int gt = BIDX() * NTHREADS + TIDX(), ntot = GDIM() * NTHREADS;
    unsigned char* base = p.ws + WS_S5C;
    for (int idx = gt; idx < 2 * 64 * 64; idx += ntot) {
        const int dg = idx >> 6, s = idx & 63;
        const float are = IN(p, 15)[idx], aim = IN(p, 16)[idx], dt = expf(IN(p, 17)[dg]);
        for (int e = 0; e < 9; ++e) ((f32x2*)(base + C_APOW))[(dg * 9 + e) * 64 + s] = cexp_(are * dt * (float)e, aim * dt * (float)e);
        ((f32x2*)(base + C_A128))[idx] = cexp_(are * dt * 128.f, aim * dt * 128.f);
        const f32x2 ab = cexp_(are * dt, aim * dt); const f32x2 num = {ab.x - 1.f, ab.y}; const float den = are * are + aim * aim;
        ((f32x2*)(base + C_COEF))[idx] = (f32x2){(num.x * are + num.y * aim) / den, (num.y * are - num.x * aim) / den};
    }
}
template <int CTRL> DI float dppf(float v) { return __int_as_float(__builtin_amdgcn_update_dpp(0, __float_as_int(v), CTRL, 0xf, 0xf, false)); }
template <int DIR, int D> DI void scan_step(f32x4 (&e)[8], const char* lds, int q) {
    constexpr int CTRL = (DIR == 0 ? 0x110 : 0x100) + D;
    const f32x4* mk = (const f32x4*)(lds + L_PW) + (DIR * 16 + D) * 32;
#pragma unroll
    for (int blk = 0; blk < 8; ++blk) {
        const f32x4 m = mk[4 * blk + q];
        f32x4 sh; sh[0] = dppf<CTRL>(e[blk][0]); sh[1] = dppf<CTRL>(e[blk][1]); sh[2] = dppf<CTRL>(e[blk][2]); sh[3] = dppf<CTRL>(e[blk][3]);
        e[blk][0] += m[0] * sh[0] - m[1] * sh[1]; e[blk][1] += m[0] * sh[1] + m[1] * sh[0];
        e[blk][2] += m[2] * sh[2] - m[3] * sh[3]; e[blk][3] += m[2] * sh[3] + m[3] * sh[2];
    }
}
template <int DIR> DI void tile_stage1(const Params& p, int wgi, int g, int J, const bf16x8 (&uf)[4], char* lds, int lane) {
    const int n = lane & 15, q = lane >> 4;
    f32x4 e[8];
#pragma unroll
    for (int blk = 0; blk < 8; ++blk) { const float z = ZF(); e[blk] = (f32x4){z, z, z, z}; }
    const bf16_t* WE = (const bf16_t*)(lds + L_WE) + DIR * 128 * RS;
#pragma unroll
    for (int ks = 0; ks < 4; ++ks) {
        bf16x8 af[8];
#pragma unroll
        for (int blk = 0; blk < 8; ++blk) af[blk] = *(const bf16x8*)(WE + (16 * blk + n) * RS + 32 * ks + 8 * q);
        __builtin_amdgcn_sched_barrier(0);
#pragma unroll
        for (int blk = 0; blk < 8; ++blk) e[blk] = __builtin_amdgcn_mfma_f32_16x16x32_bf16(af[blk], uf[ks], e[blk], 0, 0, 0);
        __builtin_amdgcn_sched_barrier(0);
    }
    scan_step<DIR, 1>(e, lds, q); scan_step<DIR, 2>(e, lds, q); scan_step<DIR, 4>(e, lds, q); scan_step<DIR, 8>(e, lds, q);
    if (n == (DIR == 0 ? 15 : 0)) {
        float* te = (float*)(lds + L_TEND) + (DIR * 34 + J) * 128;
#pragma unroll
        for (int blk = 0; blk < 8; ++blk) *(f32x4*)(te + 16 * blk + 4 * q) = e[blk];
    }
    u32x4* xs = (u32x4*)(p.ws + WS_T + T_XS) + ((size_t)((wgi * 2 + DIR) * 34 + J) * 4) * 64 + lane;
    constexpr int C1 = (DIR == 0 ? 0x110 : 0x100) + 1;
#pragma unroll
    for (int ks = 0; ks < 4; ++ks) {
        u32x4 w;
#pragma unroll
        for (int hh = 0; hh < 2; ++hh) { const f32x4 v = e[2 * ks + hh];
            w[2 * hh] = pk2(dppf<C1>(v[0]), dppf<C1>(v[1])); w[2 * hh + 1] = pk2(dppf<C1>(v[2]), dppf<C1>(v[3])); }
        xs[ks * 64] = w;
    }
}
DI void load_u(const bf16_t* h, int row0, int g, int lane, bf16x8 (&uf)[4]) {
    const int n = lane & 15, q = lane >> 4;
#pragma unroll
    for (int ks = 0; ks < 4; ++ks) uf[ks] = *(const bf16x8*)(h + (size_t)(row0 + 8 * n + 2 * ks + (q >> 1)) * DM + 16 * g + 8 * (q & 1));
}
template <int DIR> DI void tile_stage3(const Params& p, int wgi, int J, const bf16x8 (&uf)[4], f32x4 (&Y)[8], char* lds, int lane) {
    const int n = lane & 15, q = lane >> 4;
    const u32x4* xs = (const u32x4*)(p.ws + WS_T + T_XS) + ((size_t)((wgi * 2 + DIR) * 34 + J) * 4) * 64 + lane;
    const f32x4* pw = (const f32x4*)(lds + L_PW) + (DIR * 16 + (DIR == 0 ? n : 15 - n)) * 32;
    const f32x4* cr = (const f32x4*)(lds + L_CARRY) + (DIR * 34 + J) * 32;
    bf16x8 sf[4];
#pragma unroll
    for (int ks = 0; ks < 4; ++ks) {
        const u32x4 xw = xs[ks * 64]; u32x4 w;
#pragma unroll
        for (int hh = 0; hh < 2; ++hh) {
            const int blk = 2 * ks + hh;
            const f32x4 a = pw[4 * blk + q], c = cr[4 * blk + q];
            const float s0 = bflo(xw[2 * hh]) + a[0] * c[0] - a[1] * c[1], s1 = bfhi(xw[2 * hh]) + a[0] * c[1] + a[1] * c[0];
            const float s2 = bflo(xw[2 * hh + 1]) + a[2] * c[2] - a[3] * c[3], s3 = bfhi(xw[2 * hh + 1]) + a[2] * c[3] + a[3] * c[2];
            w[2 * hh] = pk2(s0, s1); w[2 * hh + 1] = pk2(s2, s3);
        }
        sf[ks] = __builtin_bit_cast(bf16x8, w);
    }
    const bf16_t* CA = (const bf16_t*)(lds + L_CA) + DIR * 128 * RS;
    const bf16_t* KP = (const bf16_t*)(lds + L_KP) + DIR * 8 * 512;
#pragma unroll
    for (int t = 0; t < 8; ++t) {
        bf16x8 af[4], kf[4];
#pragma unroll
        for (int ks = 0; ks < 4; ++ks) {
            af[ks] = *(const bf16x8*)(CA + (16 * t + n) * RS + 32 * ks + 8 * q);
            const int idx = DIR == 0 ? t - 2 * ks : 2 * ks + 1 - t;
            if (idx >= 0) kf[ks] = *(const bf16x8*)(KP + idx * 512 + n * 32 + 8 * q);
        }
        __builtin_amdgcn_sched_barrier(0);
#pragma unroll
        for (int ks = 0; ks < 4; ++ks) {
            Y[t] = __builtin_amdgcn_mfma_f32_16x16x32_bf16(af[ks], sf[ks], Y[t], 0, 0, 0);
            const int idx = DIR == 0 ? t - 2 * ks : 2 * ks + 1 - t;
            if (idx >= 0) Y[t] = __builtin_amdgcn_mfma_f32_16x16x32_bf16(kf[ks], uf[ks], Y[t], 0, 0, 0);
        }
        __builtin_amdgcn_sched_barrier(0);
    }
}
DI void phase(const Params& p, int jl, char* lds) {
    const bf16_t* h = hbuf(p); bf16_t* z = (bf16_t*)(p.ws + WS_T + T_Z);
    const unsigned char* cb = p.ws + WS_S5C;
    for (int wg0 = BIDX(); wg0 < NB * 64; wg0 += GDIM()) {
        const int tid = TIDX(), lane = tid & 63, wave = __builtin_amdgcn_readfirstlane(tid >> 6);
        const int wgi = (GDIM() == NB * 64) ? (wg0 & 7) * 32 + (wg0 >> 3) : wg0;
        const int b = wgi >> 6, g = wgi & 63;
        f32x2* Lap = (f32x2*)(lds + L_APOW); f32x2* Lbb = (f32x2*)(lds + L_BBAR); f32x2* Lc = (f32x2*)(lds + L_C);
        for (int rep3 = 0; rep3 < (S5_PROBE == 3 ? S5_REPS : 1); ++rep3) {
        for (int idx = tid; idx < 2 * 9 * 64; idx += NTHREADS) { const int dir = idx / 576, r = idx - dir * 576; Lap[idx] = ((const f32x2*)(cb + C_APOW))[(dir * 64 + g) * 576 + r]; }
        for (int idx = tid; idx < 2 * 1024; idx += NTHREADS) {
            const int dir = idx >> 10, r = idx & 1023;
            const size_t gi = (size_t)(dir * 64 + g) * 1024 + r;
            Lbb[idx] = cmul(((const f32x2*)(cb + C_COEF))[(dir * 64 + g) * 64 + (r >> 4)], (f32x2){IN(p, 18)[gi], IN(p, 19)[gi]});
            Lc[idx] = (f32x2){IN(p, 20)[gi], IN(p, 21)[gi]};
        }
        __syncthreads();
        for (int idx = tid; idx < 2 * 128 * 64; idx += NTHREADS) {
            const int dir = idx >> 13, kp = (idx >> 6) & 127, c2 = (idx & 63) * 2, pp = kp >> 1, part = kp & 1, t = c2 >> 4, i = c2 & 15;
            const f32x2 ap = Lap[(dir * 9 + (dir == 0 ? 7 - t : t)) * 64 + pp];
            const f32x2 b0 = cmul(ap, Lbb[(dir * 64 + pp) * 16 + i]), b1 = cmul(ap, Lbb[(dir * 64 + pp) * 16 + i + 1]);
            *(unsigned*)((bf16_t*)(lds + L_WE) + (dir * 128 + kp) * RS + c2) = part == 0 ? pk2(b0.x, b1.x) : pk2(b0.y, b1.y);
        }
        {
            const int dir = tid >> 8, ip = (tid >> 4) & 15, i = tid & 15;
            float acc[8];
#pragma unroll
            for (int t = 0; t < 8; ++t) acc[t] = 0.f;
#pragma unroll 4
            for (int pp = 0; pp < 64; ++pp) {
                const f32x2 a1 = Lap[(dir * 9 + 1) * 64 + pp];
                f32x2 w = cmul(Lc[(dir * 16 + ip) * 64 + pp], Lbb[(dir * 64 + pp) * 16 + i]);
#pragma unroll
                for (int t = 0; t < 8; ++t) { acc[t] += w.x; w = cmul(w, a1); }
            }
            bf16_t* KP = (bf16_t*)(lds + L_KP) + dir * 8 * 512;
#pragma unroll
            for (int t = 0; t < 8; ++t) {
                const bf16_t v = (bf16_t)f2bf(acc[t]);
                if (dir == 0) { KP[t * 512 + ip * 32 + i] = v; if (t < 7) KP[(t + 1) * 512 + ip * 32 + 16 + i] = v; }
                else { KP[t * 512 + ip * 32 + 16 + i] = v; if (t < 7) KP[(t + 1) * 512 + ip * 32 + i] = v; }
            }
            if (dir == 0) KP[0 * 512 + ip * 32 + 16 + i] = 0; else KP[0 * 512 + ip * 32 + i] = 0;
            if (tid < 128) {
                const int d2 = tid >> 6, s = tid & 63; const f32x2 a8 = Lap[(d2 * 9 + 8) * 64 + s];
                f32x2 w = {1.f, 0.f}; f32x2* pwt = (f32x2*)(lds + L_PW) + d2 * 16 * 64 + s;
#pragma unroll 1
                for (int nn = 0; nn < 16; ++nn) { pwt[nn * 64] = w; w = cmul(w, a8); }
            }
        }
        __syncthreads();
        }
        for (int rep = 0; rep < (S5_PROBE == 1 ? S5_REPS : 1); ++rep)
        for (int J = wave; J < 34; J += NWAVES) {
            const int ln = TIDX() & 63;
            bf16x8 uf[4]; load_u(h, b * RPB + 128 * J, g, ln, uf);
            tile_stage1<0>(p, wgi, g, J, uf, lds, ln);
            __builtin_amdgcn_sched_barrier(0);
            tile_stage1<1>(p, wgi, g, J, uf, lds, ln);
            __builtin_amdgcn_sched_barrier(0);
        }
        __syncthreads();
        if (wave < 2) {
            const int dir = wave;
            const f32x2 a128 = ((const f32x2*)(cb + C_A128))[(dir * 64 + g) * 64 + lane];
            f32x2* cr = (f32x2*)(lds + L_CARRY) + dir * 34 * 64 + lane;
            float zz = ZF(); f32x2 c = {zz, zz};
#pragma unroll 1
            for (int k = 0; k < 34; ++k) { const int J = dir == 0 ? k : (k < 2 ? 1 - k : 35 - k); const f32x2 e = cr[J * 64]; cr[J * 64] = c; c = cmul(a128, c); c.x += e.x; c.y += e.y; }
        } else {
            for (int idx = tid - 128; idx < 2 * 128 * 64; idx += NTHREADS - 128) {
                const int dir = idx >> 13, r = (idx >> 6) & 127, kpos = (idx & 63) * 2, t = r >> 4, ip = r & 15;
                const int ks = kpos >> 5, q = (kpos >> 3) & 3, jj = kpos & 7, kk = 32 * ks + 16 * (jj >> 2) + 4 * q + (jj & 3), pp = kk >> 1;
                const f32x2 cc = cmul(Lc[(dir * 16 + ip) * 64 + pp], Lap[(dir * 9 + (dir == 0 ? t + 1 : 8 - t)) * 64 + pp]);
                *(unsigned*)((bf16_t*)(lds + L_CA) + (dir * 128 + r) * RS + kpos) = pk2(cc.x, -cc.y);
            }
        }
        __syncthreads();
        const float* dd = IN(p, 22) + jl * 1024;
        for (int rep = 0; rep < (S5_PROBE == 2 ? S5_REPS : 1); ++rep)
        for (int J = wave; J < 34; J += NWAVES) {
            const int lane = TIDX() & 63;
            const int row0 = b * RPB + 128 * J;
            bf16x8 uf[4]; load_u(h, row0, g, lane, uf);
            f32x4 Y[8];
#pragma unroll
            for (int t = 0; t < 8; ++t) { const float zf = ZF(); Y[t] = (f32x4){zf, zf, zf, zf}; }
            tile_stage3<0>(p, wgi, J, uf, Y, lds, lane);
            __builtin_amdgcn_sched_barrier(0);
            tile_stage3<1>(p, wgi, J, uf, Y, lds, lane);
            __builtin_amdgcn_sched_barrier(0);
            const int n = lane & 15, q = lane >> 4; const f32x4 dv = *(const f32x4*)(dd + 16 * g + 4 * q);
#pragma unroll
            for (int t = 0; t < 8; ++t) {
                const size_t off = (size_t)(row0 + 8 * n + t) * DM + 16 * g + 4 * q;
                const u32x2 hw = *(const u32x2*)(h + off);
                const float y0 = bflo(hw[0]) * dv[0] + Y[t][0], y1 = bfhi(hw[0]) * dv[1] + Y[t][1], y2 = bflo(hw[1]) * dv[2] + Y[t][2], y3 = bfhi(hw[1]) * dv[3] + Y[t][3];
                u32x2 w = {pk2(gelu_tanh(y0), gelu_tanh(y1)), pk2(gelu_tanh(y2), gelu_tanh(y3))};
                *(u32x2*)(z + off) = w;
            }
        }
        __syncthreads();
    }
}
}

DI void lru_conv(const Params& p, int j) {
    const int lane = TIDX() & 63, gw = BIDX() * NWAVES + (TIDX() >> 6), nw = GDIM() * NWAVES;
    const bf16_t* xp = (const bf16_t*)(p.ws + WS_T + T_XPRE); bf16_t* xr = (bf16_t*)(p.ws + WS_T + T_XR);
    const float* cw = IN(p, 25) + j * 4 * LRUW; const float* cb = IN(p, 26) + j * LRUW;
    for (int row = gw; row < MROWS; row += nw) {
        const int b = row / RPB, rb = row - b * RPB; const bool isctx = rb < CTXL;
        const int t = isctx ? rb : rb - CTXL, L = isctx ? CTXL : SEQ;
        for (int cc = lane * 4; cc < LRUW; cc += 256) {
            f32x4 acc = *(const f32x4*)(cb + cc);
#pragma unroll
            for (int k = 0; k < 4; ++k) { const int tt = t + k - 1; if (tt < 0 || tt >= L) continue;
                const u32x2 w = *(const u32x2*)(xp + (size_t)(row + k - 1) * LRUW + cc); const f32x4 wk = *(const f32x4*)(cw + k * LRUW + cc);
                acc[0] += wk[0] * bflo(w[0]); acc[1] += wk[1] * bfhi(w[0]); acc[2] += wk[2] * bflo(w[1]); acc[3] += wk[3] * bfhi(w[1]); }
            u32x2 o = {pk2(acc[0], acc[1]), pk2(acc[2], acc[3])};
            *(u32x2*)(xr + (size_t)row * LRUW + cc) = o;
        }
    }
}
constexpr int LR_CH = 64, LR_NCH = RPB / LR_CH;
DI int lr_chain_chunk(int dir, int k) { return dir == 0 ? k : (k < 4 ? 3 - k : 71 - k); }
DI int lr_chain_pos(int dir, int c) { return dir == 0 ? c : (c < 4 ? 3 - c : 71 - c); }
DI void lru_pass1(const Params& p) {
    const int gt = BIDX() * NTHREADS + TIDX(), ntot = GDIM() * NTHREADS;
    float* P = (float*)(p.ws + WS_T + T_LP); float* E = (float*)(p.ws + WS_T + T_LE);
    for (int it = gt; it < NB * 2 * LR_NCH * 160; it += ntot) {
        const int c8 = it % 160, r1 = it / 160, c = r1 % LR_NCH, r2 = r1 / LR_NCH, dir = r2 & 1, b = r2 >> 1;
        const bf16_t* la = (const bf16_t*)(p.ws + WS_T + T_LA + dir * LRU_DIRSTRIDE) + (size_t)(b * RPB + c * LR_CH) * LRUW + c8 * 8;
        const bf16_t* bb = (const bf16_t*)(p.ws + WS_T + T_BB + dir * LRU_DIRSTRIDE) + (size_t)(b * RPB + c * LR_CH) * LRUW + c8 * 8;
        float s[8], ps[8];
#pragma unroll
        for (int e = 0; e < 8; ++e) { s[e] = 0.f; ps[e] = 0.f; }
        for (int k0 = 0; k0 < LR_CH; k0 += 8) {
            u32x4 lw[8], bw[8];
#pragma unroll
            for (int u = 0; u < 8; ++u) { const int t = dir ? LR_CH - 1 - (k0 + u) : k0 + u; lw[u] = *(const u32x4*)(la + (size_t)t * LRUW); bw[u] = *(const u32x4*)(bb + (size_t)t * LRUW); }
#pragma unroll
            for (int u = 0; u < 8; ++u)
#pragma unroll
                for (int e = 0; e < 4; ++e) {
                    const float l0 = bflo(lw[u][e]), l1 = bfhi(lw[u][e]);
                    ps[2 * e] += l0; ps[2 * e + 1] += l1;
                    s[2 * e] = __expf(l0) * s[2 * e] + bflo(bw[u][e]); s[2 * e + 1] = __expf(l1) * s[2 * e + 1] + bfhi(bw[u][e]);
                }
        }
        const size_t o = ((size_t)((b * 2 + dir) * LR_NCH + c)) * LRUW + c8 * 8;
        *(f32x4*)(P + o) = (f32x4){ps[0], ps[1], ps[2], ps[3]}; *(f32x4*)(P + o + 4) = (f32x4){ps[4], ps[5], ps[6], ps[7]};
        *(f32x4*)(E + o) = (f32x4){s[0], s[1], s[2], s[3]}; *(f32x4*)(E + o + 4) = (f32x4){s[4], s[5], s[6], s[7]};
    }
}
DI void lru_carry(const Params& p) {
    const int gt = BIDX() * NTHREADS + TIDX(), ntot = GDIM() * NTHREADS;
    const float* P = (const float*)(p.ws + WS_T + T_LP); const float* E = (const float*)(p.ws + WS_T + T_LE); float* S = (float*)(p.ws + WS_T + T_LS);
    for (int it = gt; it < NB * 2 * LRUW; it += ntot) {
        const int ch = it % LRUW, bd = it / LRUW, dir = bd & 1;
        const size_t base = (size_t)bd * LR_NCH * LRUW + ch;
        float s = 0.f;
        for (int k0 = 0; k0 < LR_NCH; k0 += 17) {
            float pv[17], ev[17];
#pragma unroll
            for (int u = 0; u < 17; ++u) { const size_t o = base + (size_t)lr_chain_chunk(dir, k0 + u) * LRUW; pv[u] = P[o]; ev[u] = E[o]; }
#pragma unroll
            for (int u = 0; u < 17; ++u) { S[base + (size_t)lr_chain_chunk(dir, k0 + u) * LRUW] = s; s = __expf(pv[u]) * s + ev[u]; }
        }
    }
}
DI void lru_pass3(const Params& p, bool latonly) {
    const int gt = BIDX() * NTHREADS + TIDX(), ntot = GDIM() * NTHREADS;
    const float* S = (const float*)(p.ws + WS_T + T_LS);
    const bf16_t* gx = (const bf16_t*)(p.ws + WS_T + T_GX); bf16_t* gh = (bf16_t*)(p.ws + WS_T + T_GH);
    for (int it = gt; it < NB * LR_NCH * 640; it += ntot) {
        const int c2 = it % 640, r1 = it / 640, c = r1 % LR_NCH, b = r1 / LR_NCH;
        if (latonly && c < 4) continue;
        const size_t rowoff = (size_t)(b * RPB + c * LR_CH) * LRUW + c2 * 2;
        f32x2 fw[LR_CH];
        {
            const size_t o = ((size_t)((b * 2 + 0) * LR_NCH + c)) * LRUW + c2 * 2;
            f32x2 s = *(const f32x2*)(S + o);
            const bf16_t* la = (const bf16_t*)(p.ws + WS_T + T_LA) + rowoff; const bf16_t* bb = (const bf16_t*)(p.ws + WS_T + T_BB) + rowoff;
#pragma unroll
            for (int k0 = 0; k0 < LR_CH; k0 += 16) {
                unsigned lw[16], bw[16];
#pragma unroll
                for (int u = 0; u < 16; ++u) { lw[u] = *(const unsigned*)(la + (size_t)(k0 + u) * LRUW); bw[u] = *(const unsigned*)(bb + (size_t)(k0 + u) * LRUW); }
#pragma unroll
                for (int u = 0; u < 16; ++u) { s.x = __expf(bflo(lw[u])) * s.x + bflo(bw[u]); s.y = __expf(bfhi(lw[u])) * s.y + bfhi(bw[u]); fw[k0 + u] = s; }
            }
        }
        {
            const size_t o = ((size_t)((b * 2 + 1) * LR_NCH + c)) * LRUW + c2 * 2;
            f32x2 s = *(const f32x2*)(S + o);
            const bf16_t* la = (const bf16_t*)(p.ws + WS_T + T_LA + LRU_DIRSTRIDE) + rowoff; const bf16_t* bb = (const bf16_t*)(p.ws + WS_T + T_BB + LRU_DIRSTRIDE) + rowoff;
#pragma unroll
            for (int k0 = 0; k0 < LR_CH; k0 += 16) {
                unsigned lw[16], bw[16], gw_[16];
#pragma unroll
                for (int u = 0; u < 16; ++u) { const int t = LR_CH - 1 - (k0 + u); lw[u] = *(const unsigned*)(la + (size_t)t * LRUW); bw[u] = *(const unsigned*)(bb + (size_t)t * LRUW); gw_[u] = *(const unsigned*)(gx + rowoff + (size_t)t * LRUW); }
#pragma unroll
                for (int u = 0; u < 16; ++u) { const int t = LR_CH - 1 - (k0 + u);
                    s.x = __expf(bflo(lw[u])) * s.x + bflo(bw[u]); s.y = __expf(bfhi(lw[u])) * s.y + bfhi(bw[u]);
                    *(unsigned*)(gh + rowoff + (size_t)t * LRUW) = pk2(bflo(gw_[u]) * (fw[t].x + s.x), bfhi(gw_[u]) * (fw[t].y + s.y)); }
            }
        }
    }
}

#define XB_TMO      128
#define XB_XCNT(j)  (256  + 64 * (j))
#define XB_XSUB(j)  (1280 + 64 * (j))
#define XB_XGEN(j)  (2304 + 64 * (j))
#define XB_TOP      3328
#define XB_TOPGEN   3392
#define XCD_BAR_WORDS 3456
#define XB_SPIN_CAP (1u << 24)
DI unsigned xb_ld(unsigned* p)              { return __hip_atomic_load(p, __ATOMIC_RELAXED, __HIP_MEMORY_SCOPE_AGENT); }
DI unsigned xb_add(unsigned* p, unsigned v) { return __hip_atomic_fetch_add(p, v, __ATOMIC_RELAXED, __HIP_MEMORY_SCOPE_AGENT); }
DI unsigned xb_xcc_id() { return (unsigned)__builtin_amdgcn_s_getreg((3 << 11) | 20) & 0xFu; }
#define XB_SPIN(cond, bar) do { unsigned _sp = 0; while (cond) { __builtin_amdgcn_s_sleep(1); \
    if ((++_sp & 255u) == 0u) { if (xb_ld(&(bar)[XB_TMO])) break; if (_sp > XB_SPIN_CAP) { atomicAdd(&(bar)[XB_TMO], 1u); break; } } } } while (0)
struct XcdBarrier { unsigned* bar; unsigned x; volatile LAS unsigned* st; };
DI XcdBarrier xcd_barrier_post(unsigned* bar, volatile LAS unsigned* st) {
    XcdBarrier b; b.bar = bar; b.x = xb_xcc_id(); b.st = st;
    if (threadIdx.x == 0) (void)xb_add(&bar[XB_XCNT(b.x)], 1u);
    return b;
}
DI void xcd_barrier_complete(unsigned* bar, unsigned x, unsigned& nloc, unsigned& nx) {
    const unsigned G = gridDim.x * gridDim.y * gridDim.z;
    unsigned sum, cnt, mine, sp = 0u;
    for (;;) {
        sum = 0u; cnt = 0u; mine = 0u;
#pragma unroll
        for (unsigned j = 0; j < 16; ++j) { const unsigned c = xb_ld(&bar[XB_XCNT(j)]); sum += c; cnt += (c > 0u) ? 1u : 0u; mine = (j == x) ? c : mine; }
        if (sum == G) break;
        __builtin_amdgcn_s_sleep(1);
        if ((++sp & 255u) == 0u) { if (xb_ld(&bar[XB_TMO])) break; if (sp > XB_SPIN_CAP) { atomicAdd(&bar[XB_TMO], 1u); break; } }
    }
    nloc = mine > 0u ? mine : 1u; nx = cnt > 0u ? cnt : 1u;
}
DI void xcd_barrier(const XcdBarrier& b) {
    asm volatile("s_waitcnt vmcnt(0)" ::: "memory");
    __syncthreads();
    if (threadIdx.x == 0) {
        unsigned* bar = b.bar;
        __builtin_amdgcn_s_waitcnt(0);
        unsigned nloc = b.st[0], nx = b.st[1];
        if (nloc == 0u) { xcd_barrier_complete(bar, b.x, nloc, nx); b.st[0] = nloc; b.st[1] = nx; }
        const unsigned old = xb_add(&bar[XB_XSUB(b.x)], 1u);
        const unsigned gen = old / nloc;
        if (old + 1u == (gen + 1u) * nloc) {
            __builtin_amdgcn_fence(__ATOMIC_RELEASE, "agent");
            asm volatile("s_waitcnt vmcnt(0)" ::: "memory");
            const unsigned og = xb_add(&bar[XB_TOP], 1u);
            const unsigned tg = og / nx;
            if (og + 1u == (tg + 1u) * nx) xb_add(&bar[XB_TOPGEN], 1u);
            else XB_SPIN(xb_ld(&bar[XB_TOPGEN]) == tg, bar);
            __builtin_amdgcn_fence(__ATOMIC_ACQUIRE, "agent");
            xb_add(&bar[XB_XGEN(b.x)], 1u);
            asm volatile("s_waitcnt vmcnt(0)" ::: "memory");
        } else {
            XB_SPIN(xb_ld(&bar[XB_XGEN(b.x)]) == gen, bar);
            __builtin_amdgcn_fence(__ATOMIC_ACQUIRE, "agent");
            asm volatile("s_waitcnt vmcnt(0)" ::: "memory");
        }
    }
    __syncthreads();
}

enum { ST_INIT = 0, ST_NORM0, ST_NORM1, ST_GEMM, ST_A3, ST_A5, ST_ATTN, ST_S5P1, ST_S5P3, ST_CONV, ST_LRU1, ST_LRU3, ST_S5C, ST_LRUC, ST_S5 };
enum { G_DQKV = 0, G_UQ, G_UKV, G_WO, G_GLU, G_WX, G_WG, G_GATES, G_WOUT, G_W1, G_W2 };
struct Step { unsigned char type, layer, gid, ng; };
#define MLA_STEPS(L) {ST_NORM0, L, 0, 0}, {ST_GEMM, L, G_DQKV, 1}, {ST_GEMM, L, G_UQ, 2}, {ST_ATTN, L, 0, 0}, {ST_GEMM, L, G_WO, 1}, \
                     {ST_NORM1, L, 0, 0}, {ST_GEMM, L, G_W1, 1}, {ST_GEMM, L, G_W2, 1}
#define S5_STEPS(L)  {ST_NORM0, L, 0, 0}, {ST_S5, L, 0, 0}, {ST_GEMM, L, G_GLU, 1}, {ST_NORM1, L, 0, 0}, {ST_GEMM, L, G_W1, 1}, {ST_GEMM, L, G_W2, 1}
#define LRU_STEPS(L) {ST_NORM0, L, 0, 0}, {ST_GEMM, L, G_WX, 2}, {ST_CONV, L, 0, 0}, {ST_GEMM, L, G_GATES, 1}, {ST_LRU1, L, 0, 0}, {ST_LRUC, L, 0, 0}, {ST_LRU3, L, 0, 0}, {ST_GEMM, L, G_WOUT, 1}, \
                     {ST_NORM1, L, 0, 0}, {ST_GEMM, L, G_W1, 1}, {ST_GEMM, L, G_W2, 1}
__constant__ Step PROGRAM[] = { {ST_INIT, 0, 0, 0}, MLA_STEPS(0), S5_STEPS(1), LRU_STEPS(2), MLA_STEPS(3) };
constexpr int NSTEPS = 1 + 8 + 6 + 11 + 8;

#ifndef PROBE_MASK
#define PROBE_MASK 0
#endif
#ifndef PROBE_GMASK
#define PROBE_GMASK 0
#endif
#ifndef PROBE_REPS
#define PROBE_REPS 2
#endif
DI GemmD make_gemm(const Params& p, int gid, int layer, bool dry) {
    unsigned char* ws = p.ws; unsigned char* T = ws + WS_T; unsigned char* wm = ws + WS_WMIX;
    const bf16_t* H = hbuf(p); const float* modv = (const float*)(ws + WS_MOD);
    const int lo = layer < 3 ? 0 : 1, j = layer / 3;
    GemmD g; g.koff_shift = 30; g.koff_mul = 0; g.out = nullptr; g.ldc = 0; g.gate = modv; g.gate_off = 2 * 1024; g.layer = layer; g.aux0 = nullptr; g.aux1 = nullptr; g.aux2 = nullptr; g.out2 = nullptr; g.latonly = lo; g.rev = 0; g.splitk = 0; g.slab = nullptr; g.res_x = nullptr; g.final = 0;
    switch (gid) {
        case G_DQKV: g.A = H; g.lda = 1024; g.Bt = (const bf16_t*)(wm + WM_D); g.ldb = 1024; g.K = 1024; g.nN = 3; g.latonly = 0; g.kind = EPI_DQKV; g.aux0 = IN(p, 11) + j * 256; g.aux1 = IN(p, 13) + j * 384 + 192 + 128; break;
        case G_UQ: g.A = (const bf16_t*)(T + T_CQ); g.lda = 384; g.Bt = (const bf16_t*)(wm + WM_UQ); g.ldb = 384; g.K = 384; g.nN = 6; g.kind = EPI_QN; g.out = T + T_QPRE; g.ldc = 1536; g.aux0 = IN(p, 13) + j * 384; break;
        case G_UKV: g.A = (const bf16_t*)(T + T_CKV); g.lda = 256; g.Bt = (const bf16_t*)(wm + WM_UKV); g.ldb = 256; g.K = 256; g.nN = 8; g.latonly = 0; g.rev = 1; g.kind = EPI_KVN; g.out = T + T_KVPRE; g.ldc = 2048; g.aux0 = IN(p, 13) + j * 384 + 192; break;
        case G_WO: if (layer == 0) g.res_x = IN(p, 0); g.A = H; g.lda = 1024; g.Bt = (const bf16_t*)(wm + WM_O); g.ldb = 1024; g.K = 1024; g.nN = 4; g.kind = EPI_RES; g.splitk = 4; g.slab = (float*)(T + T_SLAB_A); break;
        case G_GLU: g.A = (const bf16_t*)(T + T_Z); g.lda = 1024; g.Bt = (const bf16_t*)(wm + WM_GLU); g.ldb = 1024; g.K = 1024; g.nN = 8; g.kind = EPI_GLU; g.splitk = 4; g.slab = (float*)(T + T_SLAB_A); break;
        case G_WX: g.A = H; g.lda = 1024; g.Bt = (const bf16_t*)(wm + WM_X); g.ldb = 1024; g.K = 1024; g.nN = 5; g.latonly = 0; g.kind = EPI_BF16; g.out = T + T_XPRE; g.ldc = LRUW; break;
        case G_GATES: g.A = (const bf16_t*)(T + T_XR); g.lda = LRUW; g.Bt = (const bf16_t*)(wm + WM_GATE); g.ldb = 256; g.K = 256; g.nN = 20; g.latonly = 0; g.kind = EPI_GATES; g.koff_shift = 2; g.koff_mul = 256;
            g.out = T + T_LA; g.out2 = T + T_BB; g.aux0 = IN(p, 28) + j * 4 * LRUW; g.aux1 = IN(p, 29) + j * 2 * LRUW; g.aux2 = T + T_XR; break;
        case G_WG: g.A = H; g.lda = 1024; g.Bt = (const bf16_t*)(wm + WM_G); g.ldb = 1024; g.K = 1024; g.nN = 5; g.latonly = 0; g.rev = 1; g.kind = EPI_GELUMUL; g.out = T + T_GX; g.ldc = LRUW; break;
        case G_WOUT: g.A = (const bf16_t*)(T + T_GH); g.lda = LRUW; g.Bt = (const bf16_t*)(wm + WM_OUT); g.ldb = LRUW; g.K = LRUW; g.nN = 4; g.kind = EPI_RES; g.splitk = 5; g.slab = (float*)(T + T_SLAB_A_LRU); break;
        case G_W1: g.A = H; g.lda = 1024; g.Bt = mlp_wbuf(p, layer); g.ldb = 1024; g.K = 1024; g.nN = 16; g.kind = EPI_RELU2; g.out = T + T_HID; g.ldc = 4096; break;
        default: g.A = (const bf16_t*)(T + T_HID); g.lda = 4096; g.Bt = mlp_wbuf(p, layer) + (size_t)4096 * 1024; g.ldb = 4096; g.K = 4096; g.nN = 4; g.kind = EPI_RES; g.gate_off = 5 * 1024; g.splitk = 16; g.slab = (float*)(T + T_SLAB_M); g.final = layer == 3; break;
    }
    if (dry && (g.kind == EPI_RES || g.kind == EPI_GLU)) { g.kind = EPI_RELU2; g.out = T + 204 * MiB; g.ldc = 1024; }
    return g;
}
constexpr int LDS_BYTES = 163840;

__global__ void __launch_bounds__(NTHREADS, 2) hybrid_fwd(KArgs ka) {
    extern __shared__ __attribute__((aligned(16))) unsigned char lds_raw[];
    char* lds = (char*)lds_raw;
    LAS unsigned char* ldsl = (LAS unsigned char*)lds_raw;
    if (threadIdx.x < 33) ((LAS unsigned long long*)(ldsl + PTAB_OFF))[threadIdx.x] = (unsigned long long)ka.in[threadIdx.x];
    if (threadIdx.x < 4) ((LAS unsigned*)(ldsl + PTAB_OFF + 512))[threadIdx.x] = 0u;
    __syncthreads();
    const XcdBarrier xbar = xcd_barrier_post((unsigned*)ka.ws, (volatile LAS unsigned*)(ldsl + PTAB_OFF + 512));
    for (int step = 0; step < NSTEPS; ++step) {
        Params p; p.tab = (const LAS unsigned long long*)(ldsl + PTAB_OFF);
        { unsigned long long oi = (unsigned long long)ka.out, wi = (unsigned long long)ka.ws;
          asm volatile("" : "+s"(oi), "+s"(wi));
          p.out = (float*)(__attribute__((address_space(1))) float*)oi; p.ws = (unsigned char*)(__attribute__((address_space(1))) unsigned char*)wi; }
        const Step st = PROGRAM[step];
        const int layer = st.layer, j = layer / 3; const bool need_ctx = layer < 3;
        const int nrep = (PROBE_MASK != 0 && ((PROBE_MASK >> st.type) & 1) && (st.type != ST_GEMM || ((PROBE_GMASK >> st.gid) & 1))) ? PROBE_REPS : 1;
        for (int rr = 0; rr < nrep; ++rr) {
        switch (st.type) {
#ifndef NO_INIT
            case ST_INIT: mod_phase(p, lds); rope_table(p); s5v2::prep(p); prep_mixer(p, 0, lds); prep_mlp(p, 0, lds); break;
#endif
#ifndef NO_NORM
            case ST_NORM0: norm_phase(p, layer, 0, layer == 0, false, (layer > 0 && rr == 0) ? 16 : 0, (const float*)(p.ws + WS_T + T_SLAB_M), (const float*)(p.ws + WS_MOD) + (size_t)(4 * 4 + layer - 1) * 6144 + 5 * 1024, false); break;
            case ST_NORM1: norm_phase(p, layer, 1, false, !need_ctx, (need_ctx && rr == 0) ? (layer % 3 == 2 ? 5 : 4) : 0, (const float*)(p.ws + WS_T + (layer % 3 == 2 ? T_SLAB_A_LRU : T_SLAB_A)), (const float*)(p.ws + WS_MOD) + (size_t)(4 * 4 + layer) * 6144 + 2 * 1024, layer % 3 == 1); break;
#endif
#ifndef NO_GEMM
            case ST_GEMM: for (int gi = 0; gi < st.ng; ++gi) { const GemmD g = make_gemm(p, st.gid + gi, layer, rr != 0); gemm_phase(p, ldsl, g, st.gid + gi, layer, rr != 0); }
                if (st.gid == G_W1 && layer < 3 && rr == 0 && BIDX() >= 64) { prep_mixer(p, layer + 1, lds, 64); prep_mlp(p, layer + 1, lds, 64); }
                break;
#endif
#ifndef NO_ROWOP
            case ST_A3: mla_rowop_a3(p, j); break;
            case ST_A5: mla_rowop_a5(p, j, !need_ctx); break;
#endif
#ifndef NO_ATTN
            case ST_ATTN: attn_phase(p, need_ctx, lds); break;
#endif
#ifndef NO_S5
            case ST_S5: s5v2::phase(p, j, lds); break;
#endif
#ifndef NO_LRU
            case ST_CONV: lru_conv(p, j); break;
            case ST_LRU1: lru_pass1(p); break;
            case ST_LRUC: lru_carry(p); break;
            case ST_LRU3: lru_pass3(p, false); break;
#endif
            default: break;
        }
        if (step + 1 < NSTEPS) xcd_barrier(xbar);
        }
    }
}

extern "C" void kernel_launch(void* const* d_in, const int* in_sizes, int n_in, void* d_out, int out_size, void* d_ws, size_t ws_size, hipStream_t stream) {
    static int grid_blocks = 0;
    if (grid_blocks == 0) {
        if (n_in != 33 || out_size != NB * SEQ * DM || ws_size < WS_END) { fprintf(stderr, "kernel_launch: unexpected shapes n_in %d out %d ws %zu (need %zu)\n", n_in, out_size, ws_size, (size_t)WS_END); grid_blocks = -1; return; }
        int dev = 0, cus = 0, per_cu = 0;
        hipGetDevice(&dev);
        hipDeviceGetAttribute(&cus, hipDeviceAttributeMultiprocessorCount, dev);
        if (hipFuncSetAttribute((const void*)hybrid_fwd, hipFuncAttributeMaxDynamicSharedMemorySize, LDS_BYTES) != hipSuccess) { fprintf(stderr, "kernel_launch: hipFuncSetAttribute failed\n"); grid_blocks = -1; return; }
        if (hipOccupancyMaxActiveBlocksPerMultiprocessor(&per_cu, (const void*)hybrid_fwd, NTHREADS, LDS_BYTES) != hipSuccess || per_cu < 1) { fprintf(stderr, "kernel_launch: occupancy query failed (%d)\n", per_cu); per_cu = 1; (void)hipGetLastError(); }
        if (per_cu > 1) per_cu = 1;
        grid_blocks = cus * per_cu;
    }
    if (grid_blocks < 0) return;
    KArgs p{};
    for (int i = 0; i < 33; ++i) p.in[i] = (const float*)d_in[i];
    p.out = (float*)d_out; p.ws = (unsigned char*)d_ws;
    if (hipMemsetAsync(d_ws, 0, 16384, stream) != hipSuccess) { fprintf(stderr, "kernel_launch: memset of the barrier words failed\n"); return; }
    void* args[] = {&p};
    hipError_t e = hipLaunchCooperativeKernel((const void*)hybrid_fwd, dim3(grid_blocks), dim3(NTHREADS), args, LDS_BYTES, stream);
    if (e != hipSuccess) fprintf(stderr, "cooperative launch failed: %s (grid %d)\n", hipGetErrorString(e), grid_blocks);
}
```

Baseline: 3.414 ms.

## Distribute adaLN mod computation into idle blocks and restructure norm, conv, epilogue phases

Splits the adaLN modulation GEMV into per-layer chunks and schedules each chunk on blocks that sit idle during later phases (init, DQKV, UQ, attention, LRU gates), taking it off the init critical path. Norm processes 8 rows per wave, and the context rows now use a block-wide LDS reduction over 4 waves per row. The LRU conv becomes a sliding-window per-chunk scan, the gates GEMM changes its K split, and weight rows are permuted for the rope parts. An LDS exchange region is added for epilogues. The block-index-specific scheduling assumes a 256-block grid and adds coupling risk between phases.

```diff
diff --git a/kernel.hip b/kernel.hip
--- a/kernel.hip
+++ b/kernel.hip
@@ -86,14 +86,15 @@
 
 DI bf16_t* hbuf(const Params& p) { return (bf16_t*)p.out; }
 
-DI void mod_phase(const Params& p, char* lds) {
+DI void mod_phase(const Params& p, char* lds, int ml, int rank, int nr) {
     float* sv = (float*)lds;
     float* red = (float*)(lds + 20480);
     const int tid = TIDX();
+    __syncthreads();
     for (int i = tid; i < 5 * 1024; i += NTHREADS) { const int mi = i >> 10, k = i & 1023; const float x = mi < 4 ? IN(p, 1)[mi * 1024 + k] : IN(p, 3)[k]; sv[i] = x / (1.f + __expf(-x)); }
     __syncthreads();
     float* modv = (float*)(p.ws + WS_MOD);
-    for (int grp = BIDX(); grp < 256; grp += GDIM()) {
+    for (int grp = ml * 64 + rank; grp < ml * 64 + 64; grp += nr) {
         const int ks = tid / 24, cq = tid % 24;
         const int col = grp * 96 + cq * 4, layer = col / 6144, cc = col % 6144;
         if (ks < 16) {
@@ -121,7 +122,7 @@
 }
 
 struct PrepCtx { char* ldsw; int gw, nw, lane, tcount; };
-DI void prep_T(PrepCtx& c, const float* src, int lds_, int K, int N, bf16_t* dst, int ldd, int zero_delta = 0, int hi_stride = 32, const float* kscale = nullptr) {
+DI void prep_T(PrepCtx& c, const float* src, int lds_, int K, int N, bf16_t* dst, int ldd, int zero_delta = 0, int hi_stride = 32, const float* kscale = nullptr, bool rp = false) {
     const int ntn = N / 64, nt = (K / 64) * ntn;
     unsigned* T = (unsigned*)c.ldsw;
     const int lane = c.lane, c4 = (lane & 15) * 4, r = lane >> 4, rr = lane >> 3, kc = lane & 7;
@@ -147,7 +148,8 @@
             const unsigned* Tr = T + (8 * i + rr) * 33 + 4 * kc;
             const u32x4 w = {Tr[0], Tr[1], Tr[2], Tr[3]};
             const int nrow = 8 * i + rr;
-            bf16_t* d = dst + (size_t)(nn * 64 + (nrow >> 5) * hi_stride + (nrow & 31)) * ldd + kt * 64 + 8 * kc;
+            const int r31 = nrow & 31, rin = rp ? 8 * ((r31 & 15) >> 2) + 4 * (r31 >> 4) + (r31 & 3) : r31;
+            bf16_t* d = dst + (size_t)(nn * 64 + (nrow >> 5) * hi_stride + rin) * ldd + kt * 64 + 8 * kc;
             *(u32x4*)d = w;
             if (zero_delta) { const unsigned z = __float_as_uint(ZF()); *(u32x4*)(d + zero_delta) = (u32x4){z, z, z, z}; }
         }
@@ -169,12 +171,12 @@
         bf16_t* Wd = (bf16_t*)(wm + WM_D);
         prep_T(c, IN(p, 7) + (size_t)j * 1024 * 384, 384, 1024, 384, Wd, 1024);
         prep_T(c, IN(p, 10) + (size_t)j * 1024 * 320, 320, 1024, 256, Wd + (size_t)512 * 1024, 1024);
-        prep_T(c, IN(p, 10) + (size_t)j * 1024 * 320 + 256, 320, 1024, 64, Wd + (size_t)384 * 1024, 1024);
+        prep_T(c, IN(p, 10) + (size_t)j * 1024 * 320 + 256, 320, 1024, 64, Wd + (size_t)384 * 1024, 1024, 0, 32, nullptr, true);
         prep_zero_rows(Wd + (size_t)448 * 1024, 64 * 1024, first_block);
         for (int hh = 0; hh < 8; ++hh) {
             const float* wsrc = IN(p, 9) + (size_t)j * 384 * 1536 + hh * 192;
             prep_T(c, wsrc, 1536, 384, 128, (bf16_t*)(wm + WM_UQ) + (size_t)(256 * (hh >> 1) + 128 * (hh & 1)) * 384, 384, 0, 32, IN(p, 8) + j * 384);
-            prep_T(c, wsrc + 128, 1536, 384, 64, (bf16_t*)(wm + WM_UQ) + (size_t)(256 * (4 + (hh >> 2)) + 32 * (hh & 3)) * 384, 384, 0, 128, IN(p, 8) + j * 384);
+            prep_T(c, wsrc + 128, 1536, 384, 64, (bf16_t*)(wm + WM_UQ) + (size_t)(256 * (4 + (hh >> 2)) + 32 * (hh & 3)) * 384, 384, 0, 128, IN(p, 8) + j * 384, true);
         }
         prep_T(c, IN(p, 12) + (size_t)j * 256 * 2048, 2048, 256, 2048, (bf16_t*)(wm + WM_UKV), 256);
         prep_T(c, IN(p, 14) + (size_t)j * 1024 * 1024, 1024, 1024, 1024, (bf16_t*)(wm + WM_O), 1024);
@@ -207,98 +209,127 @@
     prep_T(c, IN(p, 32) + (size_t)layer * 4096 * 1024, 1024, 4096, 1024, W2, 4096);
 }
 
-DI void norm_phase(const Params& p, int layer, int which, bool first, bool latonly, int nslab, const float* slab, const float* sgate, bool glu) {
+DI void norm_phase(const Params& p, int layer, int which, bool first, bool latonly, int nslab, const float* slab, const float* sgate, bool glu, char* lds) {
     const int lane = TIDX() & 63, gw = BIDX() * NWAVES + (TIDX() >> 6), nw = GDIM() * NWAVES;
     const float* modv = (const float*)(p.ws + WS_MOD);
     const float* g = IN(p, 6) + (size_t)(layer * 2 + which) * 1024;
     bf16_t* h = hbuf(p);
-    for (int qd = gw; qd < NB * SEQ / 4; qd += nw) {
-        const int b = qd / (SEQ / 4), t0 = (qd - b * (SEQ / 4)) * 4;
-        const float* src = IN(p, 0) + (size_t)(b * SEQ + t0) * DM;
-        const bf16_t* rl = (const bf16_t*)(p.ws + WS_RL) + (size_t)(b * SEQ + t0) * DM;
-        const float* md = modv + (size_t)(b * 4 + layer) * 6144 + which * 3072;
-        f32x4 v[4][4]; float ss[4];
-        if (first) {
-#pragma unroll
-            for (int r = 0; r < 4; ++r)
+    if (first) {
+        for (int od = gw; od < NB * SEQ / 8; od += nw) {
+            const int b = od / (SEQ / 8), t0 = (od - b * (SEQ / 8)) * 8;
+            const float* src = IN(p, 0) + (size_t)(b * SEQ + t0) * DM;
+            const float* md = modv + (size_t)(b * 4 + layer) * 6144 + which * 3072;
+            f32x4 v[8][4]; float ss[8];
+#pragma unroll
+            for (int r = 0; r < 8; ++r)
 #pragma unroll
                 for (int j = 0; j < 4; ++j) v[r][j] = *(const f32x4*)(src + (size_t)r * DM + j * 256 + lane * 4);
-        } else {
-            u32x2 w[4][4];
-#pragma unroll
-            for (int r = 0; r < 4; ++r)
+            f32x4 mul[4], sh[4];
+#pragma unroll
+            for (int j = 0; j < 4; ++j) { const int col = j * 256 + lane * 4; mul[j] = *(const f32x4*)(g + col) * (1.f + *(const f32x4*)(md + 1024 + col)); sh[j] = *(const f32x4*)(md + col); }
+#pragma unroll
+            for (int r = 0; r < 8; ++r) { float a = 0.f;
+#pragma unroll
+                for (int j = 0; j < 4; ++j) a += v[r][j][0] * v[r][j][0] + v[r][j][1] * v[r][j][1] + v[r][j][2] * v[r][j][2] + v[r][j][3] * v[r][j][3];
+                ss[r] = a; }
+#pragma unroll
+            for (int o = 32; o; o >>= 1) {
+#pragma unroll
+                for (int r = 0; r < 8; ++r) ss[r] += __shfl_xor(ss[r], o);
+            }
+            const size_t hrow = (size_t)(b * RPB + CTXL + t0);
+#pragma unroll
+            for (int r = 0; r < 8; ++r) {
+                const float inv = rsqrtf(ss[r] * (1.f / 1024.f) + EPS);
+#pragma unroll
+                for (int j = 0; j < 4; ++j) {
+                    const int col = j * 256 + lane * 4;
+                    const f32x4 o = v[r][j] * inv * mul[j] + sh[j];
+                    u32x2 w = {pk2(o[0], o[1]), pk2(o[2], o[3])};
+                    *(u32x2*)(h + (hrow + r) * DM + col) = w;
+                }
+            }
+        }
+    } else {
+        for (int od = gw; od < NB * SEQ / 8; od += nw) {
+            const int b = od / (SEQ / 8), t0 = (od - b * (SEQ / 8)) * 8;
+            const bf16_t* rl = (const bf16_t*)(p.ws + WS_RL) + (size_t)(b * SEQ + t0) * DM;
+            const float* md = modv + (size_t)(b * 4 + layer) * 6144 + which * 3072;
+            u32x2 w[8][4]; float ss[8];
+#pragma unroll
+            for (int r = 0; r < 8; ++r)
 #pragma unroll
                 for (int j = 0; j < 4; ++j) w[r][j] = *(const u32x2*)(rl + (size_t)r * DM + j * 256 + lane * 4);
-#pragma unroll
-            for (int r = 0; r < 4; ++r)
-#pragma unroll
-                for (int j = 0; j < 4; ++j) v[r][j] = (f32x4){bflo(w[r][j][0]), bfhi(w[r][j][0]), bflo(w[r][j][1]), bfhi(w[r][j][1])};
-        }
-        f32x4 mul[4], sh[4];
-#pragma unroll
-        for (int j = 0; j < 4; ++j) { const int col = j * 256 + lane * 4; mul[j] = *(const f32x4*)(g + col) * (1.f + *(const f32x4*)(md + 1024 + col)); sh[j] = *(const f32x4*)(md + col); }
-#pragma unroll
-        for (int r = 0; r < 4; ++r) { float a = 0.f;
-#pragma unroll
-            for (int j = 0; j < 4; ++j) a += v[r][j][0] * v[r][j][0] + v[r][j][1] * v[r][j][1] + v[r][j][2] * v[r][j][2] + v[r][j][3] * v[r][j][3];
-            ss[r] = a; }
-#pragma unroll
-        for (int o = 32; o; o >>= 1) {
-#pragma unroll
-            for (int r = 0; r < 4; ++r) ss[r] += __shfl_xor(ss[r], o);
-        }
-        const size_t hrow = (size_t)(b * RPB + CTXL + t0);
-#pragma unroll
-        for (int r = 0; r < 4; ++r) {
-            const float inv = rsqrtf(ss[r] * (1.f / 1024.f) + EPS);
-#pragma unroll
-            for (int j = 0; j < 4; ++j) {
-                const int col = j * 256 + lane * 4;
-                const f32x4 o = v[r][j] * inv * mul[j] + sh[j];
-                u32x2 w = {pk2(o[0], o[1]), pk2(o[2], o[3])};
-                *(u32x2*)(h + (hrow + r) * DM + col) = w;
+            f32x4 mul[4], sh[4];
+#pragma unroll
+            for (int j = 0; j < 4; ++j) { const int col = j * 256 + lane * 4; mul[j] = *(const f32x4*)(g + col) * (1.f + *(const f32x4*)(md + 1024 + col)); sh[j] = *(const f32x4*)(md + col); }
+#pragma unroll
+            for (int r = 0; r < 8; ++r) { float a = 0.f;
+#pragma unroll
+                for (int j = 0; j < 4; ++j) { const float x0 = bflo(w[r][j][0]), x1 = bfhi(w[r][j][0]), x2 = bflo(w[r][j][1]), x3 = bfhi(w[r][j][1]); a += x0 * x0 + x1 * x1 + x2 * x2 + x3 * x3; }
+                ss[r] = a; }
+#pragma unroll
+            for (int o = 32; o; o >>= 1) {
+#pragma unroll
+                for (int r = 0; r < 8; ++r) ss[r] += __shfl_xor(ss[r], o);
+            }
+            const size_t hrow = (size_t)(b * RPB + CTXL + t0);
+#pragma unroll
+            for (int r = 0; r < 8; ++r) {
+                const float inv = rsqrtf(ss[r] * (1.f / 1024.f) + EPS);
+#pragma unroll
+                for (int j = 0; j < 4; ++j) {
+                    const int col = j * 256 + lane * 4;
+                    const f32x4 v = {bflo(w[r][j][0]), bfhi(w[r][j][0]), bflo(w[r][j][1]), bfhi(w[r][j][1])};
+                    const f32x4 o = v * inv * mul[j] + sh[j];
+                    u32x2 wo = {pk2(o[0], o[1]), pk2(o[2], o[3])};
+                    *(u32x2*)(h + (hrow + r) * DM + col) = wo;
+                }
             }
         }
     }
     if (latonly) return;
     const float* md = modv + (size_t)(4 * 4 + layer) * 6144 + which * 3072;
-    for (int cr = gw; cr < NB * CTXL; cr += nw) {
-        const int b = cr / CTXL, rb = cr - b * CTXL;
+    float* red = (float*)lds;
+    const int wave = TIDX() >> 6, col = (wave & 3) * 256 + lane * 4;
+    for (int pr = BIDX(); pr * 2 < NB * CTXL; pr += GDIM()) {
+        const int cr = pr * 2 + (wave >> 2), b = cr / CTXL, rb = cr - b * CTXL;
         float* lp = (float*)(p.ws + WS_CTXLAT) + (size_t)cr * DM;
         const float* src = first ? IN(p, 2) + (size_t)cr * DM : lp;
-        f32x4 v[4]; float ss = 0.f;
-#pragma unroll
-        for (int j = 0; j < 4; ++j) v[j] = *(const f32x4*)(src + j * 256 + lane * 4);
+        f32x4 v = *(const f32x4*)(src + col);
         if (nslab) {
-#pragma unroll
-            for (int j = 0; j < 4; ++j) {
-                const int col = j * 256 + lane * 4; f32x4 a = {0.f, 0.f, 0.f, 0.f};
-                if (glu) {
-                    const float* sp = slab + (size_t)cr * 2048 + (col >> 7) * 256 + (col & 127); f32x4 gz = {0.f, 0.f, 0.f, 0.f};
-                    for (int ks = 0; ks < nslab; ++ks) { a += *(const f32x4*)(sp + (size_t)ks * 1024 * 2048); gz += *(const f32x4*)(sp + (size_t)ks * 1024 * 2048 + 128); }
-#pragma unroll
-                    for (int e = 0; e < 4; ++e) a[e] *= sigmoidf_(gz[e]);
-                } else {
-                    const float* sp = slab + (size_t)cr * 1024 + col;
-                    for (int ks = 0; ks < nslab; ++ks) a += *(const f32x4*)(sp + (size_t)ks * 1024 * 1024);
-                }
-                v[j] += *(const f32x4*)(sgate + col) * a;
-                *(f32x4*)(lp + col) = v[j];
-            }
-        }
-#pragma unroll
-        for (int j = 0; j < 4; ++j) ss += v[j][0] * v[j][0] + v[j][1] * v[j][1] + v[j][2] * v[j][2] + v[j][3] * v[j][3];
-        ss = wave_sum(ss);
-        const float inv = rsqrtf(ss * (1.f / 1024.f) + EPS);
-#pragma unroll
-        for (int j = 0; j < 4; ++j) {
-            const int col = j * 256 + lane * 4;
-            if (first) *(f32x4*)(lp + col) = v[j];
-            const f32x4 gg = *(const f32x4*)(g + col), sh = *(const f32x4*)(md + col), sc = *(const f32x4*)(md + 1024 + col);
-            const f32x4 o = v[j] * inv * gg * (1.f + sc) + sh;
-            u32x2 w = {pk2(o[0], o[1]), pk2(o[2], o[3])};
-            *(u32x2*)(h + (size_t)(b * RPB + rb) * DM + col) = w;
-        }
+            f32x4 a = {0.f, 0.f, 0.f, 0.f};
+            if (glu) {
+                const float* sp = slab + (size_t)cr * 2048 + (col >> 7) * 256 + (col & 127); f32x4 gz = {0.f, 0.f, 0.f, 0.f};
+                f32x4 sv_[4], sg_[4];
+#pragma unroll
+                for (int ks = 0; ks < 4; ++ks) { sv_[ks] = *(const f32x4*)(sp + (size_t)ks * 1024 * 2048); sg_[ks] = *(const f32x4*)(sp + (size_t)ks * 1024 * 2048 + 128); }
+#pragma unroll
+                for (int ks = 0; ks < 4; ++ks) { a += sv_[ks]; gz += sg_[ks]; }
+#pragma unroll
+                for (int e = 0; e < 4; ++e) a[e] *= sigmoidf_(gz[e]);
+            } else {
+                const float* sp = slab + (size_t)cr * 1024 + col;
+                f32x4 sl[16];
+#pragma unroll
+                for (int ks = 0; ks < 16; ++ks) { const float zf = ZF(); sl[ks] = (f32x4){zf, zf, zf, zf}; if (ks < nslab) sl[ks] = *(const f32x4*)(sp + (size_t)ks * 1024 * 1024); }
+#pragma unroll
+                for (int ks = 0; ks < 16; ++ks) a += sl[ks];
+            }
+            v += *(const f32x4*)(sgate + col) * a;
+            *(f32x4*)(lp + col) = v;
+        }
+        float ss = wave_sum(v[0] * v[0] + v[1] * v[1] + v[2] * v[2] + v[3] * v[3]);
+        __syncthreads();
+        if (lane == 0) red[wave] = ss;
+        __syncthreads();
+        const float* rq = red + (wave & 4);
+        const float inv = rsqrtf(((rq[0] + rq[1]) + (rq[2] + rq[3])) * (1.f / 1024.f) + EPS);
+        if (first) *(f32x4*)(lp + col) = v;
+        const f32x4 gg = *(const f32x4*)(g + col), sh = *(const f32x4*)(md + col), sc = *(const f32x4*)(md + 1024 + col);
+        const f32x4 o = v * inv * gg * (1.f + sc) + sh;
+        u32x2 w = {pk2(o[0], o[1]), pk2(o[2], o[3])};
+        *(u32x2*)(h + (size_t)(b * RPB + rb) * DM + col) = w;
     }
 }
 
@@ -306,16 +337,18 @@
 struct Unit { int pm, pn, k0, nt, split, ks; };
 enum { EPI_F32 = 0, EPI_BF16 = 1, EPI_RES = 2, EPI_RELU2 = 3, EPI_GLU = 4, EPI_GATES = 5, EPI_GELUMUL = 6, EPI_QN = 8, EPI_KVN = 9, EPI_DQKV = 10 };
 struct GemmD {
-    const bf16_t* A; const bf16_t* Bt; int lda, ldb, K, nN; int latonly; int koff_shift, koff_mul;
+    const bf16_t* A; const bf16_t* Bt; int lda, ldb, K, nN; int latonly; int koff_shift, koff_mul, kb_mul;
     int kind; int rev; int splitk; float* slab;
     void* out; int ldc;
     const float* gate; int gate_off;
     int layer;
     const float* res_x;
     int final;
+    int perm;
     const float* aux0; const float* aux1; const void* aux2; void* out2;
 };
 DI int lds_byte(int r, int c) { const int st = (r >> 4) * 2 + (c >> 5), rr = r & 15, cc = c & 31, ob = rr * 64 + cc * 2; return st * 1024 + (ob ^ (((ob >> 9) & 1) << 5)); }
+DI int perm32(int rho) { const int n = rho >> 4, i = rho & 15; return 8 * (i >> 2) + 4 * n + (i & 3); }
 DI void stage_rc(int b, int& R, int& C) { const int st = b / 1024, sb = b % 1024, swz = sb ^ (((sb >> 9) & 1) << 5); R = (st >> 1) * 16 + swz / 64; C = (st & 1) * 32 + (swz % 64) / 2; }
 
 DI bool unit_next(const GemmD& g, int i, Unit& u) {
@@ -336,31 +369,65 @@
     u.pm = pm; return true;
 }
 
+constexpr int XCH_OFF = 131072;
 template <int KIND>
-DI void epi_loop(const Params& p, const GemmD& g, const f32x4 (&acc)[2][2][4][2], const Unit& u, int wr, int wc, int fr, int fq) {
+DI void epi_loop(const Params& p, const GemmD& g, LAS unsigned char* lds, const f32x4 (&acc)[2][2][4][2], const Unit& u, int wr, int wc, int fr, int fq) {
     const int b = u.pm / 17, tpm = u.pm - 17 * b, mi = tpm == 0 ? 4 : b;
     const float* gatep = nullptr;
     if (KIND == EPI_RES || KIND == EPI_GLU) gatep = g.gate + (size_t)(mi * 4 + g.layer) * 6144 + g.gate_off;
-    f32x4 gbias[2][2], gsp[2];
+    LAS f32x4* cst = (LAS f32x4*)(lds + XCH_OFF + (wr * 4 + wc) * 1024);
     if (KIND == EPI_GATES) {
         const int dir = u.pn & 1;
 #pragma unroll
         for (int n = 0; n < 2; ++n) {
             const int ch = (u.pn >> 1) * 128 + wc * 32 + n * 16 + fq * 4;
-            gbias[n][0] = *(const f32x4*)(g.aux0 + (dir * 2 + 0) * LRUW + ch); gbias[n][1] = *(const f32x4*)(g.aux0 + (dir * 2 + 1) * LRUW + ch);
-            const f32x4 lam = *(const f32x4*)(g.aux1 + dir * LRUW + ch);
-#pragma unroll
-            for (int e = 0; e < 4; ++e) gsp[n][e] = -8.f * log1pf(__expf(-lam[e]));
-        }
-    }
-#pragma unroll
-    for (int ai = 0; ai < 2; ++ai)
+            const f32x4 b0 = *(const f32x4*)(g.aux0 + (dir * 2 + 0) * LRUW + ch), b1 = *(const f32x4*)(g.aux0 + (dir * 2 + 1) * LRUW + ch);
+            const f32x4 lam = *(const f32x4*)(g.aux1 + dir * LRUW + ch); f32x4 sp;
+#pragma unroll
+            for (int e = 0; e < 4; ++e) sp[e] = -8.f * log1pf(__expf(-lam[e]));
+            if (fr == 0) { cst[(n * 3 + 0) * 4 + fq] = b0 * -1.4426950408889634f; cst[(n * 3 + 1) * 4 + fq] = b1 * -1.4426950408889634f; cst[(n * 3 + 2) * 4 + fq] = sp; }
+        }
+        LDS_FENCE();
+    }
+    const bool use_x = KIND == EPI_RES && g.res_x != nullptr;
+    if (KIND == EPI_RES || KIND == EPI_GLU) {
+#pragma unroll
+        for (int n = 0; n < 2; ++n)
+#pragma unroll
+            for (int bj = 0; bj < (KIND == EPI_RES ? 2 : 1); ++bj) {
+                const f32x4 gv = *(const f32x4*)(gatep + (KIND == EPI_RES ? u.pn * 256 + bj * 128 : u.pn * 128) + wc * 32 + n * 16 + fq * 4);
+                if (fr == 0) cst[(n * 2 + bj) * 4 + fq] = gv;
+            }
+        LDS_FENCE();
+    }
+#pragma unroll
+    for (int ai = 0; ai < 2; ++ai) {
+        u32x2 pre[4][2][2];
+        if ((KIND == EPI_RES && !use_x) || KIND == EPI_GLU || KIND == EPI_GATES) {
+#pragma unroll
+            for (int m = 0; m < 4; ++m) {
+                const int rb = tpm * 256 + ai * 128 + wr * 64 + m * 16 + fr;
+                const bf16_t* src = KIND == EPI_GATES ? (const bf16_t*)g.aux2 + (size_t)(b * RPB + rb) * LRUW + (u.pn >> 1) * 128
+                                                      : (const bf16_t*)(p.ws + WS_RL) + (size_t)(b * SEQ + rb - CTXL) * DM + (KIND == EPI_RES ? u.pn * 256 : u.pn * 128);
+#pragma unroll
+                for (int n = 0; n < 2; ++n)
+#pragma unroll
+                    for (int bj = 0; bj < (KIND == EPI_RES ? 2 : 1); ++bj) pre[m][n][bj] = *(const u32x2*)(src + bj * 128 + wc * 32 + n * 16 + fq * 4);
+            }
+        }
 #pragma unroll
         for (int m = 0; m < 4; ++m) {
             const int rb = tpm * 256 + ai * 128 + wr * 64 + m * 16 + fr;
             const int row = b * RPB + rb;
             bf16_t* lb = nullptr; const size_t lrow = (size_t)(b * SEQ + rb - CTXL) * DM;
             if (KIND == EPI_RES || KIND == EPI_GLU) lb = (bf16_t*)(p.ws + WS_RL) + lrow;
+            f32x4 px[2][2];
+            if (KIND == EPI_RES) { if (use_x) {
+#pragma unroll
+                for (int n = 0; n < 2; ++n)
+#pragma unroll
+                    for (int bj = 0; bj < 2; ++bj) px[n][bj] = *(const f32x4*)(g.res_x + lrow + u.pn * 256 + bj * 128 + wc * 32 + n * 16 + fq * 4);
+            } }
 #pragma unroll
             for (int n = 0; n < 2; ++n) {
                 const int cw = wc * 32 + n * 16 + fq * 4;
@@ -381,17 +448,17 @@
                 } else if (KIND == EPI_RES) {
 #pragma unroll
                     for (int bj = 0; bj < 2; ++bj) { const int col = u.pn * 256 + bj * 128 + cw;
-                        const f32x4 gt = *(const f32x4*)(gatep + col);
+                        const f32x4 gt = cst[(n * 2 + bj) * 4 + fq];
                         f32x4 v;
-                        if (g.res_x) v = *(const f32x4*)(g.res_x + lrow + col);
-                        else { const u32x2 w = *(const u32x2*)(lb + col); v = (f32x4){bflo(w[0]), bfhi(w[0]), bflo(w[1]), bfhi(w[1])}; }
+                        if (use_x) v = px[n][bj];
+                        else { const u32x2 w = pre[m][n][bj]; v = (f32x4){bflo(w[0]), bfhi(w[0]), bflo(w[1]), bfhi(w[1])}; }
                         v += gt * acc[ai][bj][m][n];
                         if (g.final) *(f32x4*)(p.out + lrow + col) = v;
                         else { const u32x2 o = {pk2(v[0], v[1]), pk2(v[2], v[3])}; *(u32x2*)(lb + col) = o; } }
                 } else if (KIND == EPI_GLU) {
                     const int col = u.pn * 128 + cw;
                     const f32x4 zv = acc[ai][0][m][n], zg = acc[ai][1][m][n];
-                    const f32x4 gt = *(const f32x4*)(gatep + col); const u32x2 w = *(const u32x2*)(lb + col);
+                    const f32x4 gt = cst[(n * 2) * 4 + fq]; const u32x2 w = pre[m][n][0];
                     f32x4 v = {bflo(w[0]), bfhi(w[0]), bflo(w[1]), bfhi(w[1])};
 #pragma unroll
                     for (int e = 0; e < 4; ++e) v[e] += gt[e] * zv[e] * sigmoidf_(zg[e]);
@@ -399,17 +466,25 @@
                 } else if (KIND == EPI_GATES) {
                     const int dir = u.pn & 1;
                     const int ch = (u.pn >> 1) * 128 + cw;
-                    const u32x2 xw = *(const u32x2*)((const bf16_t*)g.aux2 + (size_t)row * LRUW + ch);
-                    const float xr[4] = {bflo(xw[0]), bfhi(xw[0]), bflo(xw[1]), bfhi(xw[1])};
-                    float la[4], bb[4];
-#pragma unroll
-                    for (int e = 0; e < 4; ++e) {
-                        const float r = __builtin_amdgcn_rcpf(1.f + __expf(-(acc[ai][0][m][n][e] + gbias[n][0][e]))), ig = __builtin_amdgcn_rcpf(1.f + __expf(-(acc[ai][1][m][n][e] + gbias[n][1][e])));
-                        const float l = gsp[n][e] * r;
-                        const float x = 2.f * l;
-                        const float om = -x * (1.f + x * (0.5f + x * (0.16666667f + x * (0.041666668f + x * 0.008333334f))));
-                        la[e] = l; bb[e] = __builtin_amdgcn_sqrtf(fmaxf(om, 0.f)) * (ig * xr[e]);
-                    }
+                    const u32x2 xw = pre[m][n][0];
+                    const f32x4 xr = {bflo(xw[0]), bfhi(xw[0]), bflo(xw[1]), bfhi(xw[1])};
+                    const f32x4 gb0 = cst[(n * 3 + 0) * 4 + fq], gb1 = cst[(n * 3 + 1) * 4 + fq], gs = cst[(n * 3 + 2) * 4 + fq];
+                    const f32x4 t0 = acc[ai][0][m][n] * -1.4426950408889634f + gb0, t1 = acc[ai][1][m][n] * -1.4426950408889634f + gb1;
+                    f32x4 d0, d1;
+#pragma unroll
+                    for (int e = 0; e < 4; ++e) { d0[e] = __builtin_amdgcn_exp2f(t0[e]); d1[e] = __builtin_amdgcn_exp2f(t1[e]); }
+                    d0 = d0 + 1.f; d1 = d1 + 1.f;
+                    f32x4 r, ig;
+#pragma unroll
+                    for (int e = 0; e < 4; ++e) { r[e] = __builtin_amdgcn_rcpf(d0[e]); ig[e] = __builtin_amdgcn_rcpf(d1[e]); }
+                    const f32x4 la = gs * r;
+                    const f32x4 x = la + la;
+                    f32x4 q = x * -0.008333334f + -0.041666668f; q = x * q + -0.16666667f; q = x * q + -0.5f; q = x * q + -1.f;
+                    const f32x4 om = x * q;
+                    f32x4 sq;
+#pragma unroll
+                    for (int e = 0; e < 4; ++e) sq[e] = __builtin_amdgcn_sqrtf(om[e]);
+                    const f32x4 bb = sq * (ig * xr);
                     u32x2 wl = {pk2(la[0], la[1]), pk2(la[2], la[3])}, wb = {pk2(bb[0], bb[1]), pk2(bb[2], bb[3])};
                     *(u32x2*)((bf16_t*)((unsigned char*)g.out + dir * LRU_DIRSTRIDE) + (size_t)row * LRUW + ch) = wl;
                     *(u32x2*)((bf16_t*)((unsigned char*)g.out2 + dir * LRU_DIRSTRIDE) + (size_t)row * LRUW + ch) = wb;
@@ -423,9 +498,143 @@
                 }
             }
         }
-}
-
-constexpr int XCH_OFF = 131072;
+    }
+}
+
+DI u32x4 lane_tr(u32x4 w, int srcaddr) {
+    u32x4 r;
+#pragma unroll
+    for (int k = 0; k < 4; ++k) r[k] = (unsigned)__builtin_amdgcn_ds_bpermute(srcaddr, (int)w[k]);
+    return r;
+}
+template <int KIND>
+DI void epi_loop_p(const Params& p, const GemmD& g, LAS unsigned char* lds, const f32x4 (&acc)[2][2][4][2], const Unit& u, int wr, int wc, int fr, int fq) {
+    const int b = u.pm / 17, tpm = u.pm - 17 * b, mi = tpm == 0 ? 4 : b;
+    const int c8 = wc * 32 + fq * 8;
+    const int ln = fq * 16 + fr, sfr = ln >> 2, sfq = ln & 3, c8s = wc * 32 + sfq * 8;
+    const int to_mem = (sfq * 16 + sfr) * 4, to_acc = (fr * 4 + fq) * 4;
+    LAS f32x4* cst = (LAS f32x4*)(lds + XCH_OFF + (wr * 4 + wc) * 1024);
+    if (KIND == EPI_GATES) {
+        const int dir = u.pn & 1;
+#pragma unroll
+        for (int n = 0; n < 2; ++n) {
+            const int ch = (u.pn >> 1) * 128 + c8 + 4 * n;
+            const f32x4 b0 = *(const f32x4*)(g.aux0 + (dir * 2 + 0) * LRUW + ch), b1 = *(const f32x4*)(g.aux0 + (dir * 2 + 1) * LRUW + ch);
+            const f32x4 lam = *(const f32x4*)(g.aux1 + dir * LRUW + ch); f32x4 sp;
+#pragma unroll
+            for (int e = 0; e < 4; ++e) sp[e] = -8.f * log1pf(__expf(-lam[e]));
+            if (fr == 0) { cst[(n * 3 + 0) * 4 + fq] = b0 * -1.4426950408889634f; cst[(n * 3 + 1) * 4 + fq] = b1 * -1.4426950408889634f; cst[(n * 3 + 2) * 4 + fq] = sp; }
+        }
+        LDS_FENCE();
+    }
+    if (KIND == EPI_RES || KIND == EPI_GLU) {
+        const float* gatep = g.gate + (size_t)(mi * 4 + g.layer) * 6144 + g.gate_off;
+#pragma unroll
+        for (int n = 0; n < 2; ++n)
+#pragma unroll
+            for (int bj = 0; bj < (KIND == EPI_RES ? 2 : 1); ++bj) {
+                const f32x4 gv = *(const f32x4*)(gatep + (KIND == EPI_RES ? u.pn * 256 + bj * 128 : u.pn * 128) + c8 + 4 * n);
+                if (fr == 0) cst[(n * 2 + bj) * 4 + fq] = gv;
+            }
+        LDS_FENCE();
+    }
+    const bool use_x = KIND == EPI_RES && g.res_x != nullptr;
+#pragma unroll
+    for (int ai = 0; ai < 2; ++ai) {
+        u32x4 pre[4][2];
+        if ((KIND == EPI_RES && !use_x) || KIND == EPI_GLU || KIND == EPI_GATES) {
+#pragma unroll
+            for (int m = 0; m < 4; ++m) {
+                const int rb = tpm * 256 + ai * 128 + wr * 64 + m * 16 + sfr;
+                const bf16_t* src = KIND == EPI_GATES ? (const bf16_t*)g.aux2 + (size_t)(b * RPB + rb) * LRUW + (u.pn >> 1) * 128
+                                                      : (const bf16_t*)(p.ws + WS_RL) + (size_t)(b * SEQ + rb - CTXL) * DM + (KIND == EPI_RES ? u.pn * 256 : u.pn * 128);
+#pragma unroll
+                for (int bj = 0; bj < (KIND == EPI_RES ? 2 : 1); ++bj) pre[m][bj] = *(const u32x4*)(src + bj * 128 + c8s);
+            }
+        }
+#pragma unroll
+        for (int m = 0; m < 4; ++m) {
+            const int rb = tpm * 256 + ai * 128 + wr * 64 + m * 16 + sfr;
+            const int row = b * RPB + rb;
+            const size_t lrow = (size_t)(b * SEQ + rb - CTXL) * DM;
+            const size_t lrow_a = (size_t)(b * SEQ + tpm * 256 + ai * 128 + wr * 64 + m * 16 + fr - CTXL) * DM;
+            if (KIND == EPI_BF16 || KIND == EPI_RELU2 || KIND == EPI_GELUMUL) {
+#pragma unroll
+                for (int bj = 0; bj < 2; ++bj) {
+                    f32x4 v0 = acc[ai][bj][m][0], v1 = acc[ai][bj][m][1];
+                    if (KIND == EPI_RELU2) {
+#pragma unroll
+                        for (int e = 0; e < 4; ++e) { const float r0 = fmaxf(v0[e], 0.f), r1 = fmaxf(v1[e], 0.f); v0[e] = r0 * r0; v1[e] = r1 * r1; }
+                    }
+                    if (KIND == EPI_GELUMUL) {
+#pragma unroll
+                        for (int e = 0; e < 4; ++e) { v0[e] = gelu_tanh(v0[e]); v1[e] = gelu_tanh(v1[e]); }
+                    }
+                    const u32x4 w = {pk2(v0[0], v0[1]), pk2(v0[2], v0[3]), pk2(v1[0], v1[1]), pk2(v1[2], v1[3])};
+                    *(u32x4*)((bf16_t*)g.out + (size_t)row * g.ldc + u.pn * 256 + bj * 128 + c8s) = lane_tr(w, to_mem);
+                }
+            } else if (KIND == EPI_RES) {
+                bf16_t* lb = (bf16_t*)(p.ws + WS_RL) + lrow;
+                f32x4 px[2][2];
+                if (use_x) {
+#pragma unroll
+                    for (int n = 0; n < 2; ++n)
+#pragma unroll
+                        for (int bj = 0; bj < 2; ++bj) px[n][bj] = *(const f32x4*)(g.res_x + lrow_a + u.pn * 256 + bj * 128 + c8 + 4 * n);
+                }
+#pragma unroll
+                for (int bj = 0; bj < 2; ++bj) {
+                    const int col = u.pn * 256 + bj * 128 + c8;
+                    f32x4 v0, v1;
+                    if (use_x) { v0 = px[0][bj]; v1 = px[1][bj]; }
+                    else { const u32x4 w = lane_tr(pre[m][bj], to_acc); v0 = (f32x4){bflo(w[0]), bfhi(w[0]), bflo(w[1]), bfhi(w[1])}; v1 = (f32x4){bflo(w[2]), bfhi(w[2]), bflo(w[3]), bfhi(w[3])}; }
+                    v0 += cst[(0 * 2 + bj) * 4 + fq] * acc[ai][bj][m][0]; v1 += cst[(1 * 2 + bj) * 4 + fq] * acc[ai][bj][m][1];
+                    if (g.final) { *(f32x4*)(p.out + lrow_a + col) = v0; *(f32x4*)(p.out + lrow_a + col + 4) = v1; }
+                    else { const u32x4 o = {pk2(v0[0], v0[1]), pk2(v0[2], v0[3]), pk2(v1[0], v1[1]), pk2(v1[2], v1[3])}; *(u32x4*)(lb + u.pn * 256 + bj * 128 + c8s) = lane_tr(o, to_mem); }
+                }
+            } else if (KIND == EPI_GLU) {
+                bf16_t* lb = (bf16_t*)(p.ws + WS_RL) + lrow;
+                const int col = u.pn * 128 + c8;
+                const u32x4 w = lane_tr(pre[m][0], to_acc);
+                f32x4 v0 = {bflo(w[0]), bfhi(w[0]), bflo(w[1]), bfhi(w[1])}, v1 = {bflo(w[2]), bfhi(w[2]), bflo(w[3]), bfhi(w[3])};
+                const f32x4 g0 = cst[(0 * 2) * 4 + fq], g1 = cst[(1 * 2) * 4 + fq];
+#pragma unroll
+                for (int e = 0; e < 4; ++e) { v0[e] += g0[e] * acc[ai][0][m][0][e] * sigmoidf_(acc[ai][1][m][0][e]); v1[e] += g1[e] * acc[ai][0][m][1][e] * sigmoidf_(acc[ai][1][m][1][e]); }
+                const u32x4 o = {pk2(v0[0], v0[1]), pk2(v0[2], v0[3]), pk2(v1[0], v1[1]), pk2(v1[2], v1[3])}; *(u32x4*)(lb + u.pn * 128 + c8s) = lane_tr(o, to_mem);
+            } else if (KIND == EPI_GATES) {
+                const int dir = u.pn & 1;
+                const int ch = (u.pn >> 1) * 128 + c8s;
+                const u32x4 xw = lane_tr(pre[m][0], to_acc);
+                u32x4 wl, wb;
+#pragma unroll
+                for (int n = 0; n < 2; ++n) {
+                    const f32x4 xr = {bflo(xw[2 * n]), bfhi(xw[2 * n]), bflo(xw[2 * n + 1]), bfhi(xw[2 * n + 1])};
+                    const f32x4 gb0 = cst[(n * 3 + 0) * 4 + fq], gb1 = cst[(n * 3 + 1) * 4 + fq], gs = cst[(n * 3 + 2) * 4 + fq];
+                    const f32x4 t0 = acc[ai][0][m][n] * -1.4426950408889634f + gb0, t1 = acc[ai][1][m][n] * -1.4426950408889634f + gb1;
+                    f32x4 d0, d1;
+#pragma unroll
+                    for (int e = 0; e < 4; ++e) { d0[e] = __builtin_amdgcn_exp2f(t0[e]); d1[e] = __builtin_amdgcn_exp2f(t1[e]); }
+                    d0 = d0 + 1.f; d1 = d1 + 1.f;
+                    f32x4 r, ig;
+#pragma unroll
+                    for (int e = 0; e < 4; ++e) { r[e] = __builtin_amdgcn_rcpf(d0[e]); ig[e] = __builtin_amdgcn_rcpf(d1[e]); }
+                    const f32x4 la = gs * r;
+                    const f32x4 x = la + la;
+                    f32x4 q = x * -0.008333334f + -0.041666668f; q = x * q + -0.16666667f; q = x * q + -0.5f; q = x * q + -1.f;
+                    const f32x4 om = x * q;
+                    f32x4 sq;
+#pragma unroll
+                    for (int e = 0; e < 4; ++e) sq[e] = __builtin_amdgcn_sqrtf(om[e]);
+                    const f32x4 bb = sq * (ig * xr);
+                    wl[2 * n] = pk2(la[0], la[1]); wl[2 * n + 1] = pk2(la[2], la[3]); wb[2 * n] = pk2(bb[0], bb[1]); wb[2 * n + 1] = pk2(bb[2], bb[3]);
+                }
+                *(u32x4*)((bf16_t*)((unsigned char*)g.out + dir * LRU_DIRSTRIDE) + (size_t)row * LRUW + ch) = lane_tr(wl, to_mem);
+                *(u32x4*)((bf16_t*)((unsigned char*)g.out2 + dir * LRU_DIRSTRIDE) + (size_t)row * LRUW + ch) = lane_tr(wb, to_mem);
+            }
+        }
+    }
+}
+
 DI void epi_rowstats(const f32x4 (&acc)[2][2][4][2], float (&ps)[2][4][2]) {
 #pragma unroll
     for (int ai = 0; ai < 2; ++ai)
@@ -436,7 +645,8 @@
                 float s = 0.f;
 #pragma unroll
                 for (int n = 0; n < 2; ++n) { const f32x4 v = acc[ai][bj][m][n]; s += v[0] * v[0] + v[1] * v[1] + v[2] * v[2] + v[3] * v[3]; }
-                s += __shfl_xor(s, 16); s += __shfl_xor(s, 32);
+                { auto r16 = __builtin_amdgcn_permlane16_swap(__float_as_uint(s), __float_as_uint(s), false, false); s = __uint_as_float(r16[0]) + __uint_as_float(r16[1]); }
+                { auto r32 = __builtin_amdgcn_permlane32_swap(__float_as_uint(s), __float_as_uint(s), false, false); s = __uint_as_float(r32[0]) + __uint_as_float(r32[1]); }
                 ps[ai][m][bj] = s;
             }
 }
@@ -462,26 +672,34 @@
     const int b = u.pm / 17, tpm = u.pm - 17 * b;
     float ps[2][4][2]; epi_rowstats(acc, ps);
     bf16_t* Q = (bf16_t*)g.out; const float* gqk = g.aux0;
+    const int ln_ = fq * 16 + fr, sfr = ln_ >> 2, sfq = ln_ & 3, to_mem = (sfq * 16 + sfr) * 4;
     const float* DQSS = (const float*)(p.ws + WS_T + T_DQKV);
+    float epsqv[2][4];
+#pragma unroll
+    for (int ai = 0; ai < 2; ++ai)
+#pragma unroll
+        for (int m = 0; m < 4; ++m) {
+            const int row = b * RPB + tpm * 256 + ai * 128 + wr * 64 + m * 16 + fr;
+            const f32x4 d0 = *(const f32x4*)(DQSS + (size_t)row * 16), d1 = *(const f32x4*)(DQSS + (size_t)row * 16 + 4), d2 = *(const f32x4*)(DQSS + (size_t)row * 16 + 8);
+            const float ms = (((d0[0] + d0[1]) + (d0[2] + d0[3])) + ((d1[0] + d1[1]) + (d1[2] + d1[3])) + ((d2[0] + d2[1]) + (d2[2] + d2[3]))) * (1.f / 384.f); epsqv[ai][m] = EPS * (ms + EPS);
+        }
     if (u.pn < 4) {
         float tot[2][4][2]; epi_exchange(lds, ps, tot, wr, wc, fr, fq);
         f32x4 gn[2];
 #pragma unroll
-        for (int n = 0; n < 2; ++n) gn[n] = *(const f32x4*)(gqk + wc * 32 + n * 16 + fq * 4);
+        for (int n = 0; n < 2; ++n) gn[n] = *(const f32x4*)(gqk + wc * 32 + fq * 8 + n * 4);
 #pragma unroll
         for (int ai = 0; ai < 2; ++ai)
 #pragma unroll
             for (int m = 0; m < 4; ++m) {
                 const int row = b * RPB + tpm * 256 + ai * 128 + wr * 64 + m * 16 + fr;
-                float epsq;
-                { const f32x4 d0 = *(const f32x4*)(DQSS + (size_t)row * 16), d1 = *(const f32x4*)(DQSS + (size_t)row * 16 + 4), d2 = *(const f32x4*)(DQSS + (size_t)row * 16 + 8);
-                  const float ms = (((d0[0] + d0[1]) + (d0[2] + d0[3])) + ((d1[0] + d1[1]) + (d1[2] + d1[3])) + ((d2[0] + d2[1]) + (d2[2] + d2[3]))) * (1.f / 384.f); epsq = EPS * (ms + EPS); }
+                const float epsq = epsqv[ai][m];
 #pragma unroll
                 for (int bj = 0; bj < 2; ++bj) {
                     const float inv = rsqrtf(tot[ai][m][bj] * (1.f / 128.f) + epsq) * QSCALE;
-#pragma unroll
-                    for (int n = 0; n < 2; ++n) { const f32x4 v = acc[ai][bj][m][n] * inv * gn[n]; u32x2 w = {pk2(v[0], v[1]), pk2(v[2], v[3])};
-                        *(u32x2*)(Q + (size_t)row * 1536 + (2 * u.pn + bj) * 192 + wc * 32 + n * 16 + fq * 4) = w; }
+                    const f32x4 v0 = acc[ai][bj][m][0] * inv * gn[0], v1 = acc[ai][bj][m][1] * inv * gn[1];
+                    const u32x4 w = {pk2(v0[0], v0[1]), pk2(v0[2], v0[3]), pk2(v1[0], v1[1]), pk2(v1[2], v1[3])};
+                    *(u32x4*)(Q + (size_t)(row - fr + sfr) * 1536 + (2 * u.pn + bj) * 192 + wc * 32 + sfq * 8) = lane_tr(w, to_mem);
                 }
             }
     } else {
@@ -496,9 +714,7 @@
 #pragma unroll
             for (int m = 0; m < 4; ++m) {
                 const int rb = tpm * 256 + ai * 128 + wr * 64 + m * 16 + fr, row = b * RPB + rb, t = rb - CTXL;
-                float epsq;
-                { const f32x4 d0 = *(const f32x4*)(DQSS + (size_t)row * 16), d1 = *(const f32x4*)(DQSS + (size_t)row * 16 + 4), d2 = *(const f32x4*)(DQSS + (size_t)row * 16 + 8);
-                  const float ms = (((d0[0] + d0[1]) + (d0[2] + d0[3])) + ((d1[0] + d1[1]) + (d1[2] + d1[3])) + ((d2[0] + d2[1]) + (d2[2] + d2[3]))) * (1.f / 384.f); epsq = EPS * (ms + EPS); }
+                const float epsq = epsqv[ai][m];
                 const float inv = rsqrtf((ps[ai][m][0] + ps[ai][m][1]) * (1.f / 64.f) + epsq);
 #pragma unroll
                 for (int bj = 0; bj < 2; ++bj) {
@@ -509,9 +725,8 @@
                         const f32x4 y0 = x0 * cs - x1 * sn, y1 = x1 * cs + x0 * sn; x0 = y0; x1 = y1;
                     }
                     x0 = x0 * QSCALE; x1 = x1 * QSCALE;
-                    u32x2 w0 = {pk2(x0[0], x0[1]), pk2(x0[2], x0[3])}, w1 = {pk2(x1[0], x1[1]), pk2(x1[2], x1[3])};
-                    bf16_t* qd = Q + (size_t)row * 1536 + hh * 192 + 128 + bj * 32 + fq * 4;
-                    *(u32x2*)qd = w0; *(u32x2*)(qd + 16) = w1;
+                    const u32x4 w01 = {pk2(x0[0], x0[1]), pk2(x0[2], x0[3]), pk2(x1[0], x1[1]), pk2(x1[2], x1[3])};
+                    *(u32x4*)(Q + (size_t)(row - fr + sfr) * 1536 + hh * 192 + 128 + bj * 32 + sfq * 8) = lane_tr(w01, to_mem);
                 }
             }
     }
@@ -522,6 +737,7 @@
     float ps[2][4][2]; epi_rowstats(acc, ps);
     bf16_t* CQ = (bf16_t*)(p.ws + WS_T + T_CQ); bf16_t* CKV = (bf16_t*)(p.ws + WS_T + T_CKV); bf16_t* KR = (bf16_t*)(p.ws + WS_T + T_KR);
     float* DQSS = (float*)(p.ws + WS_T + T_DQKV);
+    const int ln_ = fq * 16 + fr, sfr = ln_ >> 2, sfq = ln_ & 3, to_mem = (sfq * 16 + sfr) * 4;
     float tot[2][4][2];
     if (u.pn != 0) epi_exchange(lds, ps, tot, wr, wc, fr, fq);
     f32x4 gk[2]; const float* tb = (const float*)(p.ws + WS_ROPE);
@@ -536,9 +752,8 @@
 #pragma unroll
                 for (int bj = 0; bj < 2; ++bj) {
                     if (bj < nh) {
-#pragma unroll
-                        for (int n = 0; n < 2; ++n) { const f32x4 v = acc[ai][bj][m][n]; u32x2 w = {pk2(v[0], v[1]), pk2(v[2], v[3])};
-                            *(u32x2*)(CQ + (size_t)row * 384 + u.pn * 256 + bj * 128 + wc * 32 + n * 16 + fq * 4) = w; }
+                        { const f32x4 v0 = acc[ai][bj][m][0], v1 = acc[ai][bj][m][1]; const u32x4 w = {pk2(v0[0], v0[1]), pk2(v0[2], v0[3]), pk2(v1[0], v1[1]), pk2(v1[2], v1[3])};
+                            *(u32x4*)(CQ + (size_t)(row - fr + sfr) * 384 + u.pn * 256 + bj * 128 + wc * 32 + sfq * 8) = lane_tr(w, to_mem); }
                         if (fq == 0) DQSS[(size_t)row * 16 + u.pn * 8 + bj * 4 + wc] = ps[ai][m][bj];
                     }
                 }
@@ -551,18 +766,17 @@
                     const f32x4 cs = *(const f32x4*)(tb + pos * 32 + fq * 4), sn = *(const f32x4*)(tb + pos * 32 + 16 + fq * 4);
                     const f32x4 y0 = x0 * cs - x1 * sn, y1 = x1 * cs + x0 * sn; x0 = y0; x1 = y1;
                 }
-                u32x2 w0 = {pk2(x0[0], x0[1]), pk2(x0[2], x0[3])}, w1 = {pk2(x1[0], x1[1]), pk2(x1[2], x1[3])};
-                bf16_t* kd = KR + (size_t)row * 64 + wc * 32 + fq * 4;
-                *(u32x2*)kd = w0; *(u32x2*)(kd + 16) = w1;
+                const u32x4 w01 = {pk2(x0[0], x0[1]), pk2(x0[2], x0[3]), pk2(x1[0], x1[1]), pk2(x1[2], x1[3])};
+                *(u32x4*)(KR + (size_t)(row - fr + sfr) * 64 + wc * 32 + sfq * 8) = lane_tr(w01, to_mem);
             }
             if (u.pn == 2) {
                 const float inv = rsqrtf((tot[ai][m][0] + tot[ai][m][1]) * (1.f / 256.f) + EPS);
 #pragma unroll
                 for (int bj = 0; bj < 2; ++bj)
-#pragma unroll
-                    for (int n = 0; n < 2; ++n) { const int col = bj * 128 + wc * 32 + n * 16 + fq * 4;
-                        const f32x4 v = acc[ai][bj][m][n] * inv * *(const f32x4*)(g.aux0 + col); u32x2 w = {pk2(v[0], v[1]), pk2(v[2], v[3])};
-                        *(u32x2*)(CKV + (size_t)row * 256 + col) = w; }
+                    { const int col = bj * 128 + wc * 32 + fq * 8;
+                        const f32x4 v0 = acc[ai][bj][m][0] * inv * *(const f32x4*)(g.aux0 + col), v1 = acc[ai][bj][m][1] * inv * *(const f32x4*)(g.aux0 + col + 4);
+                        const u32x4 w = {pk2(v0[0], v0[1]), pk2(v0[2], v0[3]), pk2(v1[0], v1[1]), pk2(v1[2], v1[3])};
+                        *(u32x4*)(CKV + (size_t)(row - fr + sfr) * 256 + bj * 128 + wc * 32 + sfq * 8) = lane_tr(w, to_mem); }
             }
         }
 }
@@ -570,22 +784,20 @@
     const int b = u.pm / 17, tpm = u.pm - 17 * b;
     float ps[2][4][2], tot[2][4][2]; epi_rowstats(acc, ps); epi_exchange(lds, ps, tot, wr, wc, fr, fq);
     bf16_t* KV = (bf16_t*)g.out; const float* gk = g.aux0;
+    const int ln_ = fq * 16 + fr, sfr = ln_ >> 2, sfq = ln_ & 3, to_mem = (sfq * 16 + sfr) * 4;
     f32x4 gn[2];
 #pragma unroll
-    for (int n = 0; n < 2; ++n) gn[n] = *(const f32x4*)(gk + wc * 32 + n * 16 + fq * 4);
+    for (int n = 0; n < 2; ++n) gn[n] = *(const f32x4*)(gk + wc * 32 + fq * 8 + n * 4);
 #pragma unroll
     for (int ai = 0; ai < 2; ++ai)
 #pragma unroll
         for (int m = 0; m < 4; ++m) {
             const int row = b * RPB + tpm * 256 + ai * 128 + wr * 64 + m * 16 + fr;
             const float inv = rsqrtf(tot[ai][m][0] * (1.f / 128.f) + EPS);
-            bf16_t* kd = KV + (size_t)row * 2048 + u.pn * 256 + wc * 32 + fq * 4;
-#pragma unroll
-            for (int n = 0; n < 2; ++n) {
-                const f32x4 k = acc[ai][0][m][n] * inv * gn[n], v = acc[ai][1][m][n];
-                u32x2 wk = {pk2(k[0], k[1]), pk2(k[2], k[3])}, wv = {pk2(v[0], v[1]), pk2(v[2], v[3])};
-                *(u32x2*)(kd + n * 16) = wk; *(u32x2*)(kd + 128 + n * 16) = wv;
-            }
+            bf16_t* kd = KV + (size_t)(row - fr + sfr) * 2048 + u.pn * 256 + wc * 32 + sfq * 8;
+            const f32x4 k0 = acc[ai][0][m][0] * inv * gn[0], k1 = acc[ai][0][m][1] * inv * gn[1], v0 = acc[ai][1][m][0], v1 = acc[ai][1][m][1];
+            const u32x4 wk = {pk2(k0[0], k0[1]), pk2(k0[2], k0[3]), pk2(k1[0], k1[1]), pk2(k1[2], k1[3])}, wv = {pk2(v0[0], v0[1]), pk2(v0[2], v0[3]), pk2(v1[0], v1[1]), pk2(v1[2], v1[3])};
+            *(u32x4*)kd = lane_tr(wk, to_mem); *(u32x4*)(kd + 128) = lane_tr(wv, to_mem);
         }
 }
 DI void epilogue(const Params& p, const GemmD& g, LAS unsigned char* lds, const f32x4 (&acc)[2][2][4][2], const Unit& u, int wr, int wc, int fr, int fq) {
@@ -596,25 +808,25 @@
         for (int ai = 0; ai < 2; ++ai)
 #pragma unroll
             for (int m = 0; m < 4; ++m) {
-                float* sp = g.slab + ((size_t)u.ks * 1024 + (b * CTXL + ai * 128 + wr * 64 + m * 16 + fr)) * (size_t)(g.nN * 256) + u.pn * 256 + wc * 32 + fq * 4;
+                float* sp = g.slab + ((size_t)u.ks * 1024 + (b * CTXL + ai * 128 + wr * 64 + m * 16 + fr)) * (size_t)(g.nN * 256) + u.pn * 256 + wc * 32 + (g.perm ? fq * 8 : fq * 4);
 #pragma unroll
                 for (int bj = 0; bj < 2; ++bj)
 #pragma unroll
-                    for (int n = 0; n < 2; ++n) *(f32x4*)(sp + bj * 128 + n * 16) = acc[ai][bj][m][n];
+                    for (int n = 0; n < 2; ++n) *(f32x4*)(sp + bj * 128 + (g.perm ? n * 4 : n * 16)) = acc[ai][bj][m][n];
             }
         return;
     }
     switch (g.kind) {
-        case EPI_F32: epi_loop<EPI_F32>(p, g, acc, u, wr, wc, fr, fq); break;
-        case EPI_BF16: epi_loop<EPI_BF16>(p, g, acc, u, wr, wc, fr, fq); break;
-        case EPI_RES: epi_loop<EPI_RES>(p, g, acc, u, wr, wc, fr, fq); break;
-        case EPI_RELU2: epi_loop<EPI_RELU2>(p, g, acc, u, wr, wc, fr, fq); break;
-        case EPI_GLU: epi_loop<EPI_GLU>(p, g, acc, u, wr, wc, fr, fq); break;
-        case EPI_GATES: epi_loop<EPI_GATES>(p, g, acc, u, wr, wc, fr, fq); break;
+        case EPI_F32: epi_loop<EPI_F32>(p, g, lds, acc, u, wr, wc, fr, fq); break;
+        case EPI_BF16: epi_loop_p<EPI_BF16>(p, g, lds, acc, u, wr, wc, fr, fq); break;
+        case EPI_RES: epi_loop_p<EPI_RES>(p, g, lds, acc, u, wr, wc, fr, fq); break;
+        case EPI_RELU2: epi_loop_p<EPI_RELU2>(p, g, lds, acc, u, wr, wc, fr, fq); break;
+        case EPI_GLU: epi_loop_p<EPI_GLU>(p, g, lds, acc, u, wr, wc, fr, fq); break;
+        case EPI_GATES: epi_loop_p<EPI_GATES>(p, g, lds, acc, u, wr, wc, fr, fq); break;
         case EPI_QN: epi_qn(p, g, lds, acc, u, wr, wc, fr, fq); break;
         case EPI_KVN: epi_kvn(p, g, lds, acc, u, wr, wc, fr, fq); break;
         case EPI_DQKV: epi_dqkv(p, g, lds, acc, u, wr, wc, fr, fq); break;
-        default: epi_loop<EPI_GELUMUL>(p, g, acc, u, wr, wc, fr, fq); break;
+        default: epi_loop_p<EPI_GELUMUL>(p, g, lds, acc, u, wr, wc, fr, fq); break;
     }
 }
 
@@ -663,7 +875,7 @@
     const int tid = TIDX(), wid = __builtin_amdgcn_readfirstlane(tid >> 6), lane = tid & 63, wr = wid >> 2, wc = wid & 3, fr = lane & 15, fq = lane >> 4;
     unsigned voffA[2], voffB[2];
 #pragma unroll
-    for (int i = 0; i < 2; ++i) { int R, C; stage_rc(tid * 16 + i * 8192, R, C); voffA[i] = (unsigned)(R * g.lda + C) * 2u; voffB[i] = (unsigned)(R * g.ldb + C) * 2u; }
+    for (int i = 0; i < 2; ++i) { int R, C; stage_rc(tid * 16 + i * 8192, R, C); voffA[i] = (unsigned)(R * g.lda + C) * 2u; const int Rb = g.perm ? (R & ~31) + perm32(R & 31) : R; voffB[i] = (unsigned)(Rb * g.ldb + C) * 2u; }
     const size_t kstep = (size_t)(BK * 2);
     const size_t hstepA = (size_t)HALF * g.lda * 2, hstepB = (size_t)HALF * g.ldb * 2;
     const unsigned ldsw = (unsigned)wid * 1024u;
@@ -680,6 +892,7 @@
 #define PG8_WAIT_L(n) asm volatile("s_waitcnt lgkmcnt(" #n ")" ::: "memory")
 #define PG8_BAR __builtin_amdgcn_s_barrier()
 #define PG8_SCHED __builtin_amdgcn_sched_barrier(0)
+    const bool pf_on = (g.kind == EPI_RES && g.res_x == nullptr) || g.kind == EPI_GLU; const int pf_w = g.kind == EPI_RES ? 256 : 128;
     Unit cur, nxt; int ui = 0;
     if (!unit_next(g, 0, cur)) return;
     f32x4 acc[2][2][4][2];
@@ -693,7 +906,7 @@
                 for (int n = 0; n < 2; ++n) { const float z = ZF(); acc[a][b][m][n] = (f32x4){z, z, z, z}; }
     bf16x8 At[4][2], B0[2][2], B1[2][2];
     const char* cA = (const char*)g.A + (size_t)cur.pm * 2 * hstepA + (size_t)((cur.pn >> g.koff_shift) * g.koff_mul + cur.k0) * 2;
-    const char* cB = (const char*)g.Bt + (size_t)cur.pn * 2 * hstepB + (size_t)cur.k0 * 2;
+    const char* cB = (const char*)g.Bt + (size_t)cur.pn * 2 * hstepB + (size_t)(cur.k0 + ((cur.pn >> 1) & 1) * g.kb_mul) * 2;
     PG8_STAGE(PG8_SB(0, 0), cB, voffB); PG8_STAGE(PG8_SB(0, 1), cB + hstepB, voffB); PG8_STAGE(PG8_SA(0, 0), cA, voffA); PG8_STAGE(PG8_SA(0, 1), cA + hstepA, voffA);
     if (wr == 1) PG8_BAR;
     PG8_WAIT_V(2); PG8_BAR;
@@ -702,13 +915,20 @@
     for (;;) {
         const bool has_next = unit_next(g, ui + 1, nxt);
         const char* nA = has_next ? (const char*)g.A + (size_t)nxt.pm * 2 * hstepA + (size_t)((nxt.pn >> g.koff_shift) * g.koff_mul + nxt.k0) * 2 : cA;
-        const char* nB = has_next ? (const char*)g.Bt + (size_t)nxt.pn * 2 * hstepB + (size_t)nxt.k0 * 2 : cB;
+        const char* nB = has_next ? (const char*)g.Bt + (size_t)nxt.pn * 2 * hstepB + (size_t)(nxt.k0 + ((nxt.pn >> 1) & 1) * g.kb_mul) * 2 : cB;
         const int nt = cur.nt;
         for (int t = 0; t < nt; t += 2) {
             const bool last = (t == nt - 2);
             const char* a1 = cA + (size_t)(t + 1) * kstep;
             const char* a2 = last ? nA : cA + (size_t)(t + 2) * kstep; const char* b2 = last ? nB : cB + (size_t)(t + 2) * kstep;
             const char* a3 = a2 + kstep; const char* b3 = b2 + kstep;
+            if (last && pf_on && !has_next && !cur.split) {
+                const int b_ = cur.pm / 17, tp_ = cur.pm - 17 * b_;
+                const char* rbase = (const char*)((const bf16_t*)(p.ws + WS_RL) + (size_t)(b_ * SEQ + tp_ * 256 - CTXL) * DM + cur.pn * pf_w);
+                const unsigned pvo = (unsigned)(TIDX() >> 1) * (unsigned)(DM * 2) + (unsigned)(TIDX() & 1) * (unsigned)pf_w;
+                __builtin_amdgcn_global_load_lds((const unsigned*)(rbase + pvo), (LAS unsigned*)(lds + 139264 + wid * 256), 4, 0, 0);
+                if (pf_w == 256) __builtin_amdgcn_global_load_lds((const unsigned*)(rbase + pvo + 128), (LAS unsigned*)(lds + 139264 + 2048 + wid * 256), 4, 0, 0);
+            }
             PG8_LDB(B0, 0, 0); PG8_LDB(B1, 0, 1); PG8_SCHED; PG8_LDA(At, 0, 0); PG8_STAGE(PG8_SA(1, 1), a1 + hstepA, voffA);
             PG8_WAIT_V(8); PG8_WAIT_L(0); PG8_BAR; PG8_MMA(0, 0, At, B0); PG8_MMA(0, 1, At, B1); PG8_BAR; PG8_SCHED;
             PG8_LDA(At, 0, 1); PG8_STAGE(PG8_SB(0, 0), b2, voffB); PG8_STAGE(PG8_SB(0, 1), b2 + hstepB, voffB); PG8_STAGE(PG8_SA(0, 0), a2, voffA);
@@ -1429,17 +1649,28 @@
     const int lane = TIDX() & 63, gw = BIDX() * NWAVES + (TIDX() >> 6), nw = GDIM() * NWAVES;
     const bf16_t* xp = (const bf16_t*)(p.ws + WS_T + T_XPRE); bf16_t* xr = (bf16_t*)(p.ws + WS_T + T_XR);
     const float* cw = IN(p, 25) + j * 4 * LRUW; const float* cb = IN(p, 26) + j * LRUW;
-    for (int row = gw; row < MROWS; row += nw) {
-        const int b = row / RPB, rb = row - b * RPB; const bool isctx = rb < CTXL;
-        const int t = isctx ? rb : rb - CTXL, L = isctx ? CTXL : SEQ;
-        for (int cc = lane * 4; cc < LRUW; cc += 256) {
-            f32x4 acc = *(const f32x4*)(cb + cc);
-#pragma unroll
-            for (int k = 0; k < 4; ++k) { const int tt = t + k - 1; if (tt < 0 || tt >= L) continue;
-                const u32x2 w = *(const u32x2*)(xp + (size_t)(row + k - 1) * LRUW + cc); const f32x4 wk = *(const f32x4*)(cw + k * LRUW + cc);
-                acc[0] += wk[0] * bflo(w[0]); acc[1] += wk[1] * bfhi(w[0]); acc[2] += wk[2] * bflo(w[1]); acc[3] += wk[3] * bfhi(w[1]); }
-            u32x2 o = {pk2(acc[0], acc[1]), pk2(acc[2], acc[3])};
-            *(u32x2*)(xr + (size_t)row * LRUW + cc) = o;
+    for (int task = gw; task < NB * 68 * 5; task += nw) {
+        const int strip = task % 5, chk = task / 5, c = chk % 68, b = chk / 68;
+        const int cc = strip * 256 + lane * 4;
+        const bool first = (c == 0 || c == 4), last = (c == 3 || c == 67);
+        const bf16_t* src = xp + (size_t)(b * RPB + c * 64) * LRUW + cc; bf16_t* dst = xr + (size_t)(b * RPB + c * 64) * LRUW + cc;
+        const f32x4 w0 = *(const f32x4*)(cw + cc), w1 = *(const f32x4*)(cw + LRUW + cc), w2 = *(const f32x4*)(cw + 2 * LRUW + cc), w3 = *(const f32x4*)(cw + 3 * LRUW + cc), bias = *(const f32x4*)(cb + cc);
+        const u32x2 zz = {0u, 0u};
+        const u32x2 pm1 = first ? zz : *(const u32x2*)(src - LRUW), p0 = *(const u32x2*)src, p1 = *(const u32x2*)(src + LRUW);
+        f32x4 xa = {bflo(pm1[0]), bfhi(pm1[0]), bflo(pm1[1]), bfhi(pm1[1])}, xb = {bflo(p0[0]), bfhi(p0[0]), bflo(p0[1]), bfhi(p0[1])}, xc = {bflo(p1[0]), bfhi(p1[0]), bflo(p1[1]), bfhi(p1[1])};
+#pragma unroll 1
+        for (int t0 = 0; t0 < 64; t0 += 16) {
+            u32x2 nx[16];
+#pragma unroll
+            for (int u = 0; u < 16; ++u) { const int tt = t0 + u + 2; nx[u] = (tt < 64 || !last) ? *(const u32x2*)(src + (size_t)tt * LRUW) : zz; }
+#pragma unroll
+            for (int u = 0; u < 16; ++u) {
+                const f32x4 xd = {bflo(nx[u][0]), bfhi(nx[u][0]), bflo(nx[u][1]), bfhi(nx[u][1])};
+                const f32x4 acc = bias + w0 * xa + w1 * xb + w2 * xc + w3 * xd;
+                const u32x2 o = {pk2(acc[0], acc[1]), pk2(acc[2], acc[3])};
+                *(u32x2*)(dst + (size_t)(t0 + u) * LRUW) = o;
+                xa = xb; xb = xc; xc = xd;
+            }
         }
     }
 }
@@ -1615,7 +1846,7 @@
     unsigned char* ws = p.ws; unsigned char* T = ws + WS_T; unsigned char* wm = ws + WS_WMIX;
     const bf16_t* H = hbuf(p); const float* modv = (const float*)(ws + WS_MOD);
     const int lo = layer < 3 ? 0 : 1, j = layer / 3;
-    GemmD g; g.koff_shift = 30; g.koff_mul = 0; g.out = nullptr; g.ldc = 0; g.gate = modv; g.gate_off = 2 * 1024; g.layer = layer; g.aux0 = nullptr; g.aux1 = nullptr; g.aux2 = nullptr; g.out2 = nullptr; g.latonly = lo; g.rev = 0; g.splitk = 0; g.slab = nullptr; g.res_x = nullptr; g.final = 0;
+    GemmD g; g.koff_shift = 30; g.koff_mul = 0; g.kb_mul = 0; g.out = nullptr; g.ldc = 0; g.gate = modv; g.gate_off = 2 * 1024; g.layer = layer; g.aux0 = nullptr; g.aux1 = nullptr; g.aux2 = nullptr; g.out2 = nullptr; g.latonly = lo; g.rev = 0; g.splitk = 0; g.slab = nullptr; g.res_x = nullptr; g.final = 0; g.perm = 1;
     switch (gid) {
         case G_DQKV: g.A = H; g.lda = 1024; g.Bt = (const bf16_t*)(wm + WM_D); g.ldb = 1024; g.K = 1024; g.nN = 3; g.latonly = 0; g.kind = EPI_DQKV; g.aux0 = IN(p, 11) + j * 256; g.aux1 = IN(p, 13) + j * 384 + 192 + 128; break;
         case G_UQ: g.A = (const bf16_t*)(T + T_CQ); g.lda = 384; g.Bt = (const bf16_t*)(wm + WM_UQ); g.ldb = 384; g.K = 384; g.nN = 6; g.kind = EPI_QN; g.out = T + T_QPRE; g.ldc = 1536; g.aux0 = IN(p, 13) + j * 384; break;
@@ -1623,7 +1854,7 @@
         case G_WO: if (layer == 0) g.res_x = IN(p, 0); g.A = H; g.lda = 1024; g.Bt = (const bf16_t*)(wm + WM_O); g.ldb = 1024; g.K = 1024; g.nN = 4; g.kind = EPI_RES; g.splitk = 4; g.slab = (float*)(T + T_SLAB_A); break;
         case G_GLU: g.A = (const bf16_t*)(T + T_Z); g.lda = 1024; g.Bt = (const bf16_t*)(wm + WM_GLU); g.ldb = 1024; g.K = 1024; g.nN = 8; g.kind = EPI_GLU; g.splitk = 4; g.slab = (float*)(T + T_SLAB_A); break;
         case G_WX: g.A = H; g.lda = 1024; g.Bt = (const bf16_t*)(wm + WM_X); g.ldb = 1024; g.K = 1024; g.nN = 5; g.latonly = 0; g.kind = EPI_BF16; g.out = T + T_XPRE; g.ldc = LRUW; break;
-        case G_GATES: g.A = (const bf16_t*)(T + T_XR); g.lda = LRUW; g.Bt = (const bf16_t*)(wm + WM_GATE); g.ldb = 256; g.K = 256; g.nN = 20; g.latonly = 0; g.kind = EPI_GATES; g.koff_shift = 2; g.koff_mul = 256;
+        case G_GATES: g.A = (const bf16_t*)(T + T_XR); g.lda = LRUW; g.Bt = (const bf16_t*)(wm + WM_GATE); g.ldb = 256; g.K = 128; g.nN = 20; g.latonly = 0; g.kind = EPI_GATES; g.koff_shift = 1; g.koff_mul = 128; g.kb_mul = 128;
             g.out = T + T_LA; g.out2 = T + T_BB; g.aux0 = IN(p, 28) + j * 4 * LRUW; g.aux1 = IN(p, 29) + j * 2 * LRUW; g.aux2 = T + T_XR; break;
         case G_WG: g.A = H; g.lda = 1024; g.Bt = (const bf16_t*)(wm + WM_G); g.ldb = 1024; g.K = 1024; g.nN = 5; g.latonly = 0; g.rev = 1; g.kind = EPI_GELUMUL; g.out = T + T_GX; g.ldc = LRUW; break;
         case G_WOUT: g.A = (const bf16_t*)(T + T_GH); g.lda = LRUW; g.Bt = (const bf16_t*)(wm + WM_OUT); g.ldb = LRUW; g.K = LRUW; g.nN = 4; g.kind = EPI_RES; g.splitk = 5; g.slab = (float*)(T + T_SLAB_A_LRU); break;
@@ -1654,11 +1885,11 @@
         for (int rr = 0; rr < nrep; ++rr) {
         switch (st.type) {
 #ifndef NO_INIT
-            case ST_INIT: mod_phase(p, lds); rope_table(p); s5v2::prep(p); prep_mixer(p, 0, lds); prep_mlp(p, 0, lds); break;
+            case ST_INIT: rope_table(p); s5v2::prep(p); { const int fb = GDIM() == 256 ? 64 : 0; if (BIDX() >= fb) { prep_mixer(p, 0, lds, fb); prep_mlp(p, 0, lds, fb); } } break;
 #endif
 #ifndef NO_NORM
-            case ST_NORM0: norm_phase(p, layer, 0, layer == 0, false, (layer > 0 && rr == 0) ? 16 : 0, (const float*)(p.ws + WS_T + T_SLAB_M), (const float*)(p.ws + WS_MOD) + (size_t)(4 * 4 + layer - 1) * 6144 + 5 * 1024, false); break;
-            case ST_NORM1: norm_phase(p, layer, 1, false, !need_ctx, (need_ctx && rr == 0) ? (layer % 3 == 2 ? 5 : 4) : 0, (const float*)(p.ws + WS_T + (layer % 3 == 2 ? T_SLAB_A_LRU : T_SLAB_A)), (const float*)(p.ws + WS_MOD) + (size_t)(4 * 4 + layer) * 6144 + 2 * 1024, layer % 3 == 1); break;
+            case ST_NORM0: norm_phase(p, layer, 0, layer == 0, false, (layer > 0 && rr == 0) ? 16 : 0, (const float*)(p.ws + WS_T + T_SLAB_M), (const float*)(p.ws + WS_MOD) + (size_t)(4 * 4 + layer - 1) * 6144 + 5 * 1024, false, lds); break;
+            case ST_NORM1: norm_phase(p, layer, 1, false, !need_ctx, (need_ctx && rr == 0) ? (layer % 3 == 2 ? 5 : 4) : 0, (const float*)(p.ws + WS_T + (layer % 3 == 2 ? T_SLAB_A_LRU : T_SLAB_A)), (const float*)(p.ws + WS_MOD) + (size_t)(4 * 4 + layer) * 6144 + 2 * 1024, layer % 3 == 1, lds); break;
 #endif
 #ifndef NO_GEMM
             case ST_GEMM: for (int gi = 0; gi < st.ng; ++gi) { const GemmD g = make_gemm(p, st.gid + gi, layer, rr != 0); gemm_phase(p, ldsl, g, st.gid + gi, layer, rr != 0); }
@@ -1683,6 +1914,16 @@
 #endif
             default: break;
         }
+        if (rr == 0) {
+            int ml0 = 0, ml1 = 0, rank = BIDX(), nr = GDIM(); const int bx = BIDX();
+            if (GDIM() != 256) { if (st.type == ST_INIT) ml1 = 4; }
+            else if (st.type == ST_INIT) { nr = 64; ml1 = bx < 64 ? 1 : 0; }
+            else if (layer == 0 && st.type == ST_GEMM && st.gid == G_DQKV) { ml0 = 1; rank = bx - 204; nr = 64; ml1 = rank >= 0 ? 2 : 0; }
+            else if (layer == 0 && st.type == ST_GEMM && st.gid == G_UQ) { ml0 = 1; rank = 52 + bx - 152; nr = 64; ml1 = (bx >= 152 && bx < 164) ? 2 : 0; }
+            else if (layer == 0 && st.type == ST_ATTN) { ml0 = 2; rank = bx - (bx >> 3) - 1; nr = 224; ml1 = (bx & 7) ? 3 : 0; }
+            else if (layer == 2 && st.type == ST_GEMM && st.gid == G_GATES) { ml0 = 3; rank = bx - 80; nr = 64; ml1 = (rank >= 0 && rank < 64) ? 4 : 0; }
+            for (int ml = ml0; ml < ml1; ++ml) mod_phase(p, lds, ml, rank, nr);
+        }
         if (step + 1 < NSTEPS) xcd_barrier(xbar);
         }
     }
```

Result: faster. 3.027 ms (-11.3%).
